# Kernel optimization log

Measured on AMD Instinct MI355X. Metric: run time of the kernel, lower is better.

## Reference

```python
"""Hybrid diffusion / flow-matching backbone: one inference step serving two request groups
with the same weights. DEPTH layers; even layers mix tokens with a chunked gMLP spatial gate and
a bidirectional Mamba-2 SSD in parallel head groups; odd layers use multi-head latent attention
and a Conformer convolution module in parallel. Every layer is wrapped in a macaron pair of
half-step SwiGLU FFNs. All sub-layers use adaLN modulation (shift, scale, gate).

Group (i) context pass: x_prompt (BATCH, SEQ, D_MODEL) context tokens, modulated by c_ctx (D_MODEL,),
reading only context tokens.
Group (ii) denoising step: x_sample (DEC_BATCH, DEC_SEQ, D_MODEL) latent tokens on a flattened
grid of width GRID_W, modulated by c (DEC_BATCH, D_MODEL). They read their own latent tokens plus
PAST_LEN cached context tokens.

Cache / state inputs (leading dim DEC_BATCH):
  state_ssd       (DEC_BATCH, N_EVEN, 2, SSM_HEADS, SSM_HEAD_DIM, SSM_STATE)  final context SSD states [fwd, bwd]
  cache_mla_ckv   (DEC_BATCH, N_ODD, PAST_LEN, MLA_KV_RANK)  normalised compressed context KV latents
  cache_mla_krope (DEC_BATCH, N_ODD, PAST_LEN, MLA_ROPE)     context decoupled rotary keys (no position)

Returns (y_prompt, y_sample, new_state_ssd, new_cache_mla_ckv, new_cache_mla_krope):
  y_prompt            (BATCH, SEQ, D_MODEL)
  y_sample            (DEC_BATCH, DEC_SEQ, D_MODEL)
  new_state_ssd       (BATCH, N_EVEN, 2, SSM_HEADS, SSM_HEAD_DIM, SSM_STATE)
  new_cache_mla_ckv   (BATCH, N_ODD, SEQ, MLA_KV_RANK)
  new_cache_mla_krope (BATCH, N_ODD, SEQ, MLA_ROPE)
"""
import jax, jax.numpy as jnp
from jax import lax
import numpy as np

D_MODEL = 1024
BATCH = 32
SEQ = 256
DEPTH = 4
DEC_BATCH = 2
DEC_SEQ = 1024
PAST_LEN = 256

GRID_W = 64
N_EVEN = (DEPTH + 1) // 2
N_ODD = DEPTH // 2
N_MOD = 9
D_FF = 2816
EPS = 1e-6
A_WIDTH = 512
A_GROUPS = 4
A_GROUP_DIM = A_WIDTH // A_GROUPS
A_CHUNK = 128
SSM_HEADS = 8
SSM_HEAD_DIM = 64
SSM_INNER = SSM_HEADS * SSM_HEAD_DIM
SSM_GROUPS = 2
SSM_STATE = 128
SSM_CONV = 3
SSM_CHUNK = 128
SSM_XBC = SSM_INNER + 2 * SSM_GROUPS * SSM_STATE
EVEN_IN = 2 * A_WIDTH + SSM_INNER + SSM_XBC + 2 * SSM_HEADS
EVEN_MIX = A_WIDTH + SSM_INNER
MLA_HEADS = 8
MLA_NOPE = 64
MLA_ROPE = 32
MLA_V = 64
MLA_Q_RANK = 384
MLA_KV_RANK = 256
ROPE_THETA = 10000.0
Q_BLOCK = 128
CONV_WIDTH = 512
CONV_K = 31
ODD_IN = MLA_Q_RANK + MLA_KV_RANK + MLA_ROPE + 2 * CONV_WIDTH
ODD_MIX = MLA_HEADS * MLA_V + CONV_WIDTH


def rmsnorm(x, g):
    xf = x.astype(jnp.float32)
    y = xf * lax.rsqrt(jnp.mean(xf * xf, axis=-1, keepdims=True) + EPS)
    return (y * g.astype(jnp.float32)).astype(x.dtype)


def layernorm(x, g, b):
    xf = x.astype(jnp.float32)
    xc = xf - jnp.mean(xf, axis=-1, keepdims=True)
    var = jnp.mean(xc * xc, axis=-1, keepdims=True)
    return (xc * lax.rsqrt(var + EPS) * g.astype(jnp.float32) + b.astype(jnp.float32)).astype(x.dtype)


def modulate(x, shift, scale):
    return x * (1 + scale) + shift


def swiglu(x, w_gu, w_d):
    g, u = jnp.split(x @ w_gu, 2, axis=-1)
    return (jax.nn.silu(g) * u) @ w_d


def ffn_sublayer(x, g, shift, scale, gate, w_gu, w_d):
    return x + 0.5 * gate * swiglu(modulate(rmsnorm(x, g), shift, scale), w_gu, w_d)


def depthwise_conv(x, w, b):
    k = w.shape[0]
    y = lax.conv_general_dilated(x, w[:, None, :].astype(x.dtype), window_strides=(1,),
                                 padding=[(k // 2, k // 2)], dimension_numbers=('NWC', 'WIO', 'NWC'),
                                 feature_group_count=x.shape[-1])
    return y + b


def chunk_gmlp(uv, w_s, b_s, g_v):
    bsz, length, _ = uv.shape
    u, v = jnp.split(jax.nn.gelu(uv), 2, axis=-1)
    v = rmsnorm(v, g_v).reshape(bsz, length // A_CHUNK, A_CHUNK, A_GROUPS, A_GROUP_DIM)
    s = jnp.einsum('gij,bcjgd->bcigd', w_s, v) + b_s.T[None, None, :, :, None]
    return u * s.reshape(bsz, length, A_WIDTH)


def ssd_scan(x, dt, a, bm, cm, h0):
    bsz, length, n_h, p = x.shape
    nc = length // SSM_CHUNK
    rep = n_h // SSM_GROUPS
    bh = jnp.repeat(bm, rep, axis=2).reshape(bsz, nc, SSM_CHUNK, n_h, SSM_STATE)
    ch = jnp.repeat(cm, rep, axis=2).reshape(bsz, nc, SSM_CHUNK, n_h, SSM_STATE)
    xdt = (x * dt[..., None]).reshape(bsz, nc, SSM_CHUNK, n_h, p)
    cum = jnp.cumsum((dt.astype(jnp.float32) * a.astype(jnp.float32)).reshape(bsz, nc, SSM_CHUNK, n_h), axis=2)
    seg = cum[:, :, :, None, :] - cum[:, :, None, :, :]
    lower = jnp.tril(jnp.ones((SSM_CHUNK, SSM_CHUNK), dtype=bool))[None, None, :, :, None]
    lmat = jnp.exp(jnp.where(lower, seg, -jnp.inf)).astype(x.dtype)
    scores = jnp.einsum('bcihn,bcjhn->bcijh', ch, bh) * lmat
    y_diag = jnp.einsum('bcijh,bcjhp->bcihp', scores, xdt)
    decay_end = jnp.exp(cum[:, :, -1:, :] - cum).astype(x.dtype)
    chunk_states = jnp.einsum('bcjhn,bcjh,bcjhp->bchpn', bh, decay_end, xdt)
    chunk_decay = jnp.exp(cum[:, :, -1, :]).astype(x.dtype)

    def step(h, inp):
        dec, st = inp
        return h * dec[:, :, None, None] + st, h

    h_last, h_in = lax.scan(step, h0, (jnp.moveaxis(chunk_decay, 1, 0), jnp.moveaxis(chunk_states, 1, 0)))
    h_in = jnp.moveaxis(h_in, 0, 1)
    y_off = jnp.einsum('bcihn,bchpn->bcihp', ch, h_in) * jnp.exp(cum).astype(x.dtype)[..., None]
    return (y_diag + y_off).reshape(bsz, length, n_h, p), h_last


def ssd_gmlp_mixer(h, w_in, w_out, w_s, b_s, g_v, w_conv, b_conv, dt_bias, a_log, d_skip, g_out, h0_f, h0_b):
    bsz, length, _ = h.shape
    proj = h @ w_in
    o1 = 2 * A_WIDTH
    o2 = o1 + SSM_INNER
    o3 = o2 + SSM_XBC
    y_a = chunk_gmlp(proj[..., :o1], w_s, b_s, g_v)
    z = proj[..., o1:o2]
    xbc = jax.nn.silu(depthwise_conv(proj[..., o2:o3], w_conv, b_conv))
    dt_raw = proj[..., o3:]
    xs = xbc[..., :SSM_INNER].reshape(bsz, length, SSM_HEADS, SSM_HEAD_DIM)
    bm = xbc[..., SSM_INNER:SSM_INNER + SSM_GROUPS * SSM_STATE].reshape(bsz, length, SSM_GROUPS, SSM_STATE)
    cm = xbc[..., SSM_INNER + SSM_GROUPS * SSM_STATE:].reshape(bsz, length, SSM_GROUPS, SSM_STATE)
    dt_f = jax.nn.softplus(dt_raw[..., :SSM_HEADS] + dt_bias[0])
    dt_b = jax.nn.softplus(dt_raw[..., SSM_HEADS:] + dt_bias[1])
    y_f, h_f = ssd_scan(xs, dt_f, -jnp.exp(a_log[0]), bm, cm, h0_f)
    y_b, h_b = ssd_scan(jnp.flip(xs, 1), jnp.flip(dt_b, 1), -jnp.exp(a_log[1]),
                        jnp.flip(bm, 1), jnp.flip(cm, 1), h0_b)
    y = y_f + jnp.flip(y_b, 1) + xs * (d_skip[0] + d_skip[1])[:, None]
    y = rmsnorm(y.reshape(bsz, length, SSM_INNER) * jax.nn.silu(z), g_out)
    return jnp.concatenate([y_a, y], axis=-1) @ w_out, h_f, h_b


def rope_2d(length):
    n_rows = length // GRID_W
    row = jnp.repeat(jnp.arange(n_rows, dtype=jnp.float32), GRID_W)
    col = jnp.tile(jnp.arange(GRID_W, dtype=jnp.float32), n_rows)
    n_freq = MLA_ROPE // 4
    freqs = ROPE_THETA ** (-jnp.arange(n_freq, dtype=jnp.float32) / n_freq)
    ang = jnp.stack([row[:, None] * freqs, col[:, None] * freqs], axis=1)
    return jnp.cos(ang), jnp.sin(ang)


def apply_rope(x, cos, sin):
    xs = x.reshape(x.shape[:-1] + (2, 2, MLA_ROPE // 4))
    x1, x2 = xs[..., 0, :], xs[..., 1, :]
    cos = cos.astype(x.dtype)
    sin = sin.astype(x.dtype)
    out = jnp.stack([x1 * cos - x2 * sin, x1 * sin + x2 * cos], axis=-2)
    return out.reshape(x.shape)


def mla_attend(q_nope, q_rope, k_nope, k_rope, v):
    bsz, lq = q_nope.shape[:2]
    nb = lq // Q_BLOCK
    scale = (MLA_NOPE + MLA_ROPE) ** -0.5
    qn_b = jnp.moveaxis(q_nope.reshape(bsz, nb, Q_BLOCK, MLA_HEADS, MLA_NOPE), 1, 0)
    qr_b = jnp.moveaxis(q_rope.reshape(bsz, nb, Q_BLOCK, MLA_HEADS, MLA_ROPE), 1, 0)

    def block(args):
        qn, qr = args
        s = jnp.einsum('bqhd,bkhd->bhqk', qn, k_nope) + jnp.einsum('bqhd,bkd->bhqk', qr, k_rope)
        p = jax.nn.softmax(s.astype(jnp.float32) * scale, axis=-1).astype(v.dtype)
        return jnp.einsum('bhqk,bkhd->bqhd', p, v)

    o = lax.map(block, (qn_b, qr_b))
    return jnp.moveaxis(o, 0, 1).reshape(bsz, lq, MLA_HEADS * MLA_V)


def up_kv(ckv, w_ukv):
    kv = (ckv @ w_ukv).reshape(ckv.shape[:-1] + (MLA_HEADS, MLA_NOPE + MLA_V))
    return kv[..., :MLA_NOPE], kv[..., MLA_NOPE:]


def mla_conv_mixer(h, w_in, w_out, g_cq, w_uq, g_ckv, w_ukv, w_dw, b_dw, g_ln, b_ln, ctx):
    bsz, length, _ = h.shape
    proj = h @ w_in
    o1 = MLA_Q_RANK
    o2 = o1 + MLA_KV_RANK
    o3 = o2 + MLA_ROPE
    q = (rmsnorm(proj[..., :o1], g_cq) @ w_uq).reshape(bsz, length, MLA_HEADS, MLA_NOPE + MLA_ROPE)
    q_nope, q_rope = q[..., :MLA_NOPE], q[..., MLA_NOPE:]
    ckv = rmsnorm(proj[..., o1:o2], g_ckv)
    k_rope = proj[..., o2:o3]
    k_nope, v = up_kv(ckv, w_ukv)
    if ctx is None:
        attn = mla_attend(q_nope, q_rope, k_nope, k_rope, v)
    else:
        cache_ckv, cache_kr, cos, sin = ctx
        kc_nope, vc = up_kv(cache_ckv, w_ukv)
        attn = mla_attend(q_nope, apply_rope(q_rope, cos[:, None], sin[:, None]),
                          jnp.concatenate([kc_nope, k_nope], axis=1),
                          jnp.concatenate([cache_kr, apply_rope(k_rope, cos, sin)], axis=1),
                          jnp.concatenate([vc, v], axis=1))
    a_half, g_half = jnp.split(proj[..., o3:], 2, axis=-1)
    d = depthwise_conv(a_half * jax.nn.sigmoid(g_half), w_dw, b_dw)
    d = jax.nn.silu(layernorm(d, g_ln, b_ln))
    return jnp.concatenate([attn, d], axis=-1) @ w_out, ckv, k_rope


def setup_inputs(seed: int = 0) -> dict:
    key = jax.random.key(seed)
    ks = jax.random.split(key, 34)
    f32 = jnp.float32

    def nrm(k, shape, scale):
        return jax.random.normal(k, shape, f32) * scale

    dt0 = jnp.exp(jax.random.uniform(ks[19], (N_EVEN, 2, SSM_HEADS), f32,
                                     np.log(1e-3), np.log(1e-1)))
    return {
        'x_prompt': nrm(ks[0], (BATCH, SEQ, D_MODEL), 1.0),
        'x_sample': nrm(ks[1], (DEC_BATCH, DEC_SEQ, D_MODEL), 1.0),
        'state_ssd': nrm(ks[2], (DEC_BATCH, N_EVEN, 2, SSM_HEADS, SSM_HEAD_DIM, SSM_STATE), 0.5),
        'cache_mla_ckv': nrm(ks[3], (DEC_BATCH, N_ODD, PAST_LEN, MLA_KV_RANK), 1.0),
        'cache_mla_krope': nrm(ks[4], (DEC_BATCH, N_ODD, PAST_LEN, MLA_ROPE), 1.0),
        'c': nrm(ks[5], (DEC_BATCH, D_MODEL), 1.0),
        'c_ctx': nrm(ks[6], (D_MODEL,), 1.0),
        'w_mod': nrm(ks[7], (DEPTH, D_MODEL, N_MOD * D_MODEL), 0.5 * D_MODEL ** -0.5),
        'b_mod': nrm(ks[8], (DEPTH, N_MOD * D_MODEL), 0.02),
        'g_norm': 1.0 + nrm(ks[9], (DEPTH, 3, D_MODEL), 0.1),
        'w_ff_gu': nrm(ks[10], (DEPTH, 2, D_MODEL, 2 * D_FF), D_MODEL ** -0.5),
        'w_ff_down': nrm(ks[11], (DEPTH, 2, D_FF, D_MODEL), D_FF ** -0.5),
        'w_in_even': nrm(ks[12], (N_EVEN, D_MODEL, EVEN_IN), D_MODEL ** -0.5),
        'w_out_even': nrm(ks[13], (N_EVEN, EVEN_MIX, D_MODEL), EVEN_MIX ** -0.5),
        'w_spatial': nrm(ks[14], (N_EVEN, A_GROUPS, A_CHUNK, A_CHUNK), A_CHUNK ** -0.5),
        'b_spatial': 1.0 + nrm(ks[15], (N_EVEN, A_GROUPS, A_CHUNK), 0.1),
        'g_gmlp_v': 1.0 + nrm(ks[16], (N_EVEN, A_WIDTH), 0.1),
        'w_conv_ssm': nrm(ks[17], (N_EVEN, SSM_CONV, SSM_XBC), SSM_CONV ** -0.5),
        'b_conv_ssm': nrm(ks[18], (N_EVEN, SSM_XBC), 0.02),
        'dt_bias': dt0 + jnp.log(-jnp.expm1(-dt0)),
        'a_log': jnp.log(jax.random.uniform(ks[20], (N_EVEN, 2, SSM_HEADS), f32, 1.0, 16.0)),
        'd_skip': 1.0 + nrm(ks[21], (N_EVEN, 2, SSM_HEADS), 0.1),
        'g_ssm_out': 1.0 + nrm(ks[22], (N_EVEN, SSM_INNER), 0.1),
        'w_in_odd': nrm(ks[23], (N_ODD, D_MODEL, ODD_IN), D_MODEL ** -0.5),
        'w_out_odd': nrm(ks[24], (N_ODD, ODD_MIX, D_MODEL), ODD_MIX ** -0.5),
        'g_cq': 1.0 + nrm(ks[25], (N_ODD, MLA_Q_RANK), 0.1),
        'w_uq': nrm(ks[26], (N_ODD, MLA_Q_RANK, MLA_HEADS * (MLA_NOPE + MLA_ROPE)), MLA_Q_RANK ** -0.5),
        'g_ckv': 1.0 + nrm(ks[27], (N_ODD, MLA_KV_RANK), 0.1),
        'w_ukv': nrm(ks[28], (N_ODD, MLA_KV_RANK, MLA_HEADS * (MLA_NOPE + MLA_V)), MLA_KV_RANK ** -0.5),
        'w_dwconv': nrm(ks[29], (N_ODD, CONV_K, CONV_WIDTH), CONV_K ** -0.5),
        'b_dwconv': nrm(ks[30], (N_ODD, CONV_WIDTH), 0.02),
        'g_conv_ln': 1.0 + nrm(ks[31], (N_ODD, CONV_WIDTH), 0.1),
        'b_conv_ln': nrm(ks[32], (N_ODD, CONV_WIDTH), 0.02),
        'g_final': 1.0 + nrm(ks[33], (D_MODEL,), 0.1),
    }


def reference(x_prompt, x_sample, state_ssd, cache_mla_ckv, cache_mla_krope, c, c_ctx,
              w_mod, b_mod, g_norm, w_ff_gu, w_ff_down,
              w_in_even, w_out_even, w_spatial, b_spatial, g_gmlp_v, w_conv_ssm, b_conv_ssm,
              dt_bias, a_log, d_skip, g_ssm_out,
              w_in_odd, w_out_odd, g_cq, w_uq, g_ckv, w_ukv, w_dwconv, b_dwconv, g_conv_ln, b_conv_ln,
              g_final):
    bp = x_prompt.shape[0]
    xc, xs = x_prompt, x_sample
    rope_cos, rope_sin = rope_2d(x_sample.shape[1])
    silu_ctx = jax.nn.silu(c_ctx)
    silu_c = jax.nn.silu(c)
    new_ssd, new_ckv, new_kr = [], [], []
    for l in range(DEPTH):
        mc = jnp.split(silu_ctx @ w_mod[l] + b_mod[l], N_MOD, axis=-1)
        ms = jnp.split((silu_c @ w_mod[l] + b_mod[l])[:, None, :], N_MOD, axis=-1)
        xc = ffn_sublayer(xc, g_norm[l, 0], mc[0], mc[1], mc[2], w_ff_gu[l, 0], w_ff_down[l, 0])
        xs = ffn_sublayer(xs, g_norm[l, 0], ms[0], ms[1], ms[2], w_ff_gu[l, 0], w_ff_down[l, 0])
        hc = modulate(rmsnorm(xc, g_norm[l, 1]), mc[3], mc[4])
        hs = modulate(rmsnorm(xs, g_norm[l, 1]), ms[3], ms[4])
        i = l // 2
        if l % 2 == 0:
            ep = (w_in_even[i], w_out_even[i], w_spatial[i], b_spatial[i], g_gmlp_v[i],
                  w_conv_ssm[i], b_conv_ssm[i], dt_bias[i], a_log[i], d_skip[i], g_ssm_out[i])
            h0 = jnp.zeros((bp, SSM_HEADS, SSM_HEAD_DIM, SSM_STATE), hc.dtype)
            oc, hf, hb = ssd_gmlp_mixer(hc, *ep, h0, h0)
            os_, _, _ = ssd_gmlp_mixer(hs, *ep, state_ssd[:, i, 0].astype(hs.dtype),
                                       state_ssd[:, i, 1].astype(hs.dtype))
            new_ssd.append(jnp.stack([hf, hb], axis=1))
        else:
            op = (w_in_odd[i], w_out_odd[i], g_cq[i], w_uq[i], g_ckv[i], w_ukv[i],
                  w_dwconv[i], b_dwconv[i], g_conv_ln[i], b_conv_ln[i])
            oc, ckv, kr = mla_conv_mixer(hc, *op, None)
            os_, _, _ = mla_conv_mixer(hs, *op, (cache_mla_ckv[:, i].astype(hs.dtype),
                                                 cache_mla_krope[:, i].astype(hs.dtype),
                                                 rope_cos, rope_sin))
            new_ckv.append(ckv)
            new_kr.append(kr)
        xc = xc + mc[5] * oc
        xs = xs + ms[5] * os_
        xc = ffn_sublayer(xc, g_norm[l, 2], mc[6], mc[7], mc[8], w_ff_gu[l, 1], w_ff_down[l, 1])
        xs = ffn_sublayer(xs, g_norm[l, 2], ms[6], ms[7], ms[8], w_ff_gu[l, 1], w_ff_down[l, 1])
    y_prompt = rmsnorm(xc, g_final)
    y_sample = rmsnorm(xs, g_final)
    new_state_ssd = jnp.stack(new_ssd, axis=1)
    new_cache_mla_ckv = jnp.stack(new_ckv, axis=1)
    new_cache_mla_krope = jnp.stack(new_kr, axis=1)
    return (y_prompt, y_sample, new_state_ssd, new_cache_mla_ckv, new_cache_mla_krope)
```

## Files before the change

### kernel.hip

```cpp
#include <hip/hip_runtime.h>
#include <cstdio>
#include <cstdint>
#ifndef GEMM_SP2
#define GEMM_SP2 1
#endif
#ifndef PG8_AUXA
#define PG8_AUXA 0
#endif
#ifndef PG8_AUXB
#define PG8_AUXB 0
#endif
namespace pg8 {
#define PG8_LAS __attribute__((address_space(3)))
typedef unsigned short bf16_t;
typedef short bf16x8 __attribute__((ext_vector_type(8)));
typedef float f32x4 __attribute__((ext_vector_type(4)));
typedef unsigned u32x4 __attribute__((ext_vector_type(4)));
typedef unsigned u32x2 __attribute__((ext_vector_type(2)));
constexpr int BM = 256, BK = 64, HALF = 128, HTB = HALF * BK * 2  , STAGE_BYTES = 8 * HTB, NXCD = 8, WGM = 8;

__host__ __device__ __forceinline__ int lds_byte(int r, int c) { const int st = (r >> 4) * 2 + (c >> 5), rr = r & 15, cc = c & 31, ob = rr * 64 + cc * 2; return st * 1024 + (ob ^ (((ob >> 9) & 1) << 5)); }
__host__ __device__ __forceinline__ void stage_rc(int b, int& R, int& C) { const int st = b / 1024, sb = b % 1024, swz = sb ^ (((sb >> 9) & 1) << 5); R = (st >> 1) * 16 + swz / 64; C = (st & 1) * 32 + (swz % 64) / 2; }
__host__ __device__ __forceinline__ int perm32(int rho) { const int n = rho >> 4, i = rho & 15; return 8 * (i >> 2) + 4 * n + (i & 3); }

struct Unit { int pm, pn; };
struct Gemm { const bf16_t* A; const bf16_t* Bt; int M, N, K, lda, ldb; };

struct StaticOrder {
    int nM, nN, nwg, G, c;
    __host__ __device__ void init(int M, int N, int G_, int c_, int bmr = BM) { nM = M / bmr; nN = N / BM; nwg = nM * nN; G = G_; c = c_; }
    __host__ __device__ bool next(int i, Unit& u) const {
        const long L = (long)i * G + c; if (L >= nwg) return false;
        int wgid = (int)L; { const int q = nwg / NXCD, r = nwg % NXCD, xcd = wgid % NXCD, off = wgid / NXCD; wgid = (xcd < r ? xcd * (q + 1) : r * (q + 1) + (xcd - r) * q) + off; }
        const int nig = WGM * nN, gid = wgid / nig, fm = gid * WGM, gsz = (nM - fm) < WGM ? (nM - fm) : WGM;
        u.pm = fm + ((wgid % nig) % gsz); u.pn = (wgid % nig) / gsz; return true;
    }
    __device__ __forceinline__ void a_ready(const Unit&) const {}
    __device__ __forceinline__ void done(const Unit&) const {}
};

__device__ __forceinline__ unsigned cvt_pk_bf16(float lo, float hi) { unsigned r; asm volatile("v_cvt_pk_bf16_f32 %0, %1, %2" : "=v"(r) : "v"(lo), "v"(hi)); return r; }

template <class Epi, class Sched, bool ALIGN_EPI, int MH1 = 4>
__device__ __forceinline__ void gemm_phase(PG8_LAS unsigned char* lds, const int tid, const Gemm g, const Sched& S, const Epi& E) {
    const int wid = __builtin_amdgcn_readfirstlane(tid >> 6), lane = tid & 63, wr = wid >> 2, wc = wid & 3, fr = lane & 15, fq = lane >> 4;
    static_assert(MH1 == 4 || MH1 == 1, "row tile");
    constexpr bool R160 = (MH1 == 1); constexpr int BMR = R160 ? 160 : 256;
    const int K = g.K, nt = K / BK;
    unsigned voffA[2], voffB[2], voffA1[2];
#pragma unroll
    for (int i = 0; i < 2; ++i) { int R, C; stage_rc(tid * 16 + i * 8192, R, C); const int Rb = Epi::PERM ? ((R & ~31) + perm32(R & 31)) : R;
        voffA[i] = (unsigned)(R * g.lda + C) * 2u; voffB[i] = (unsigned)(Rb * g.ldb + C) * 2u;
        int R1, C1; stage_rc(wid * 256 + (lane & 15) * 16 + i * 2048, R1, C1); voffA1[i] = (unsigned)(R1 * g.lda + C1) * 2u; }
    const size_t kstep = (size_t)(BK * 2);
    const size_t hstepA = (size_t)HALF * g.lda * 2, hstepB = (size_t)HALF * g.ldb * 2;
    const size_t tstepA = (size_t)BMR * g.lda * 2, tstepB = 2 * hstepB;
    const unsigned ldsw = (unsigned)wid * 1024u, ldsw1 = (unsigned)wid * 256u;
    const int aoff = lds_byte(wr * 64 + fr, fq * 8), boff = lds_byte(wc * 32 + fr, fq * 8), aoff1 = lds_byte(wr * 16 + fr, fq * 8);
#define PG8_SA(b, h) (((b) * 2 + (h)) * HTB)
#define PG8_SB(b, h) ((4 + (b) * 2 + (h)) * HTB)
#define PG8_STAGE(bufoff, gbase, voff) do { _Pragma("unroll") for (int _i = 0; _i < 2; ++_i) \
        __builtin_amdgcn_global_load_lds((const unsigned*)((const char*)(gbase) + (voff)[_i]), (PG8_LAS unsigned*)(lds + (bufoff) + ldsw + _i * 8192), 16, 0, (&(voff)[0] == &voffB[0]) ? PG8_AUXB : PG8_AUXA); } while (0)
#define PG8_LDA_(dst, b, h) do { _Pragma("unroll") for (int m = 0; m < 4; ++m) _Pragma("unroll") for (int k = 0; k < 2; ++k) dst[m][k] = *(const PG8_LAS bf16x8*)(lds + PG8_SA(b, h) + aoff + m * 2048 + k * 1024); } while (0)
#define PG8_LDA(dst, b, h) do { if constexpr (R160 && (h) == 1) { _Pragma("unroll") for (int k = 0; k < 2; ++k) dst[0][k] = *(const PG8_LAS bf16x8*)(lds + PG8_SA(b, 1) + aoff1 + k * 1024); } else PG8_LDA_(dst, b, h); } while (0)
#define PG8_STAGE_A1(bufoff, gbase) do { if constexpr (R160) { if (lane < 16) { _Pragma("unroll") for (int _i = 0; _i < 2; ++_i) \
        __builtin_amdgcn_global_load_lds((const unsigned*)((const char*)(gbase) + voffA1[_i]), (PG8_LAS unsigned*)(lds + (bufoff) + ldsw1 + _i * 2048), 16, 0, 0); } } else PG8_STAGE(bufoff, gbase, voffA); } while (0)
#define PG8_LDB(dst, b, h) do { _Pragma("unroll") for (int n = 0; n < 2; ++n) _Pragma("unroll") for (int k = 0; k < 2; ++k) dst[n][k] = *(const PG8_LAS bf16x8*)(lds + PG8_SB(b, h) + boff + n * 2048 + k * 1024); } while (0)
#define PG8_MMA(ai, bj, At, Bt) do { __builtin_amdgcn_s_setprio(1); _Pragma("unroll") for (int m = 0; m < ((R160 && (ai) == 1) ? 1 : 4); ++m) _Pragma("unroll") for (int n = 0; n < 2; ++n) _Pragma("unroll") for (int k = 0; k < 2; ++k) \
        acc[ai][bj][m][n] = __builtin_amdgcn_mfma_f32_16x16x32_bf16(Bt[n][k], At[m][k], acc[ai][bj][m][n], 0, 0, 0); __builtin_amdgcn_s_setprio(0); } while (0)
#define PG8_WAIT_V(n) asm volatile("s_waitcnt vmcnt(" #n ")" ::: "memory")
#define PG8_WAIT_L(n) asm volatile("s_waitcnt lgkmcnt(" #n ")" ::: "memory")
#define PG8_BAR __builtin_amdgcn_s_barrier()
#define PG8_SCHED __builtin_amdgcn_sched_barrier(0)
    Unit cur, nxt; int ui = 0;
    if (!S.next(0, cur)) return;
    f32x4 acc[2][2][4][2];
#pragma unroll
    for (int a = 0; a < 2; ++a)
#pragma unroll
        for (int b = 0; b < 2; ++b)
#pragma unroll
            for (int m = 0; m < 4; ++m)
#pragma unroll
                for (int n = 0; n < 2; ++n) acc[a][b][m][n] = (f32x4){0.f, 0.f, 0.f, 0.f};
    bf16x8 At[4][2], B0[2][2], B1[2][2];
    const char* cA = (const char*)g.A + (size_t)cur.pm * tstepA; const char* cB = (const char*)g.Bt + (size_t)cur.pn * tstepB;
    S.a_ready(cur);
    E.prefetch_sync(cur, tid, lds, 0); E.prefetch_dma(cur, wid, lane, lds, 0);
    typename Epi::Pre pre;
    if constexpr (R160) { E.pre_dma(cur, wid, lane, lds); E.pre_x(pre, cur, wr, wc, fr, fq); }
#if GEMM_SP2
    PG8_STAGE(PG8_SB(0, 0), cB, voffB); PG8_STAGE(PG8_SB(0, 1), cB + hstepB, voffB); PG8_STAGE(PG8_SA(0, 0), cA, voffA); PG8_STAGE_A1(PG8_SA(0, 1), cA + hstepA);
    if (wr == 1) PG8_BAR;
    PG8_WAIT_V(2); PG8_BAR;
    PG8_STAGE(PG8_SB(1, 0), cB + kstep, voffB); PG8_STAGE(PG8_SA(1, 0), cA + kstep, voffA); PG8_STAGE(PG8_SB(1, 1), cB + hstepB + kstep, voffB);
    PG8_WAIT_V(6); PG8_BAR;
#else
    static_assert(!R160, "the 160-row unit exists for the SP2 schedule only");
    PG8_STAGE(PG8_SB(0, 0), cB, voffB); PG8_STAGE(PG8_SA(0, 0), cA, voffA); PG8_STAGE(PG8_SB(0, 1), cB + hstepB, voffB); PG8_STAGE(PG8_SA(0, 1), cA + hstepA, voffA);
    if (wr == 1) PG8_BAR;
    PG8_WAIT_V(4); PG8_BAR;
    PG8_STAGE(PG8_SB(1, 0), cB + kstep, voffB); PG8_STAGE(PG8_SA(1, 0), cA + kstep, voffA); PG8_STAGE(PG8_SB(1, 1), cB + hstepB + kstep, voffB);
    PG8_WAIT_V(6); PG8_BAR;
#endif
    for (;;) {
        const bool has_next = S.next(ui + 1, nxt);
        const char* nA = has_next ? (const char*)g.A + (size_t)nxt.pm * tstepA : cA; const char* nB = has_next ? (const char*)g.Bt + (size_t)nxt.pn * tstepB : cB;
        for (int t = 0; t < nt; t += 2) {
            const bool last = (t == nt - 2);
            const char* a1 = cA + (size_t)(t + 1) * kstep;
            const char* a2 = last ? nA : cA + (size_t)(t + 2) * kstep; const char* b2 = last ? nB : cB + (size_t)(t + 2) * kstep;
            const char* a3 = a2 + kstep; const char* b3 = b2 + kstep;
            if (last && has_next) { S.a_ready(nxt); E.prefetch_dma(nxt, wid, lane, lds, (ui + 1) & 1); }
#if GEMM_SP2
            PG8_LDB(B0, 0, 0); PG8_LDB(B1, 0, 1); PG8_SCHED; PG8_LDA(At, 0, 0); PG8_STAGE_A1(PG8_SA(1, 1), a1 + hstepA);
            PG8_WAIT_V(8); PG8_WAIT_L(0); PG8_BAR; PG8_MMA(0, 0, At, B0); PG8_MMA(0, 1, At, B1); PG8_BAR; PG8_SCHED;
            PG8_LDA(At, 0, 1); PG8_STAGE(PG8_SB(0, 0), b2, voffB); PG8_STAGE(PG8_SB(0, 1), b2 + hstepB, voffB); PG8_STAGE(PG8_SA(0, 0), a2, voffA);
            PG8_WAIT_V(8); PG8_WAIT_L(0); PG8_BAR; PG8_MMA(1, 0, At, B0); PG8_MMA(1, 1, At, B1); PG8_BAR; PG8_SCHED;
            PG8_LDB(B0, 1, 0); PG8_LDB(B1, 1, 1); PG8_SCHED; PG8_LDA(At, 1, 0); PG8_STAGE_A1(PG8_SA(0, 1), a2 + hstepA);
            PG8_WAIT_V(8); PG8_WAIT_L(0); PG8_BAR; PG8_MMA(0, 0, At, B0); PG8_MMA(0, 1, At, B1); PG8_BAR; PG8_SCHED;
            PG8_LDA(At, 1, 1); PG8_STAGE(PG8_SB(1, 0), b3, voffB); PG8_STAGE(PG8_SB(1, 1), b3 + hstepB, voffB); PG8_STAGE(PG8_SA(1, 0), a3, voffA);
            PG8_WAIT_V(8); PG8_WAIT_L(0); PG8_BAR; PG8_MMA(1, 0, At, B0); PG8_MMA(1, 1, At, B1); PG8_BAR; PG8_SCHED;
#else
            PG8_LDB(B0, 0, 0); PG8_SCHED; PG8_LDA(At, 0, 0); PG8_STAGE(PG8_SA(1, 1), a1 + hstepA, voffA);
            PG8_WAIT_L(8); PG8_BAR; PG8_WAIT_L(0); PG8_MMA(0, 0, At, B0); PG8_BAR; PG8_SCHED;
            PG8_LDB(B1, 0, 1); PG8_STAGE(PG8_SB(0, 0), b2, voffB);
            PG8_BAR; PG8_WAIT_L(0); PG8_MMA(0, 1, At, B1); PG8_BAR;
            PG8_LDA(At, 0, 1); PG8_STAGE(PG8_SA(0, 0), a2, voffA);
            PG8_BAR; PG8_WAIT_L(0); PG8_MMA(1, 0, At, B0); PG8_BAR; PG8_SCHED;
            PG8_STAGE(PG8_SB(0, 1), b2 + hstepB, voffB);
            PG8_WAIT_V(6); PG8_BAR; PG8_MMA(1, 1, At, B1); PG8_BAR;
            PG8_LDB(B0, 1, 0); PG8_SCHED; PG8_LDA(At, 1, 0); PG8_STAGE(PG8_SA(0, 1), a2 + hstepA, voffA);
            PG8_WAIT_L(8); PG8_BAR; PG8_WAIT_L(0); PG8_MMA(0, 0, At, B0); PG8_BAR; PG8_SCHED;
            PG8_LDB(B1, 1, 1); PG8_STAGE(PG8_SB(1, 0), b3, voffB);
            PG8_BAR; PG8_WAIT_L(0); PG8_MMA(0, 1, At, B1); PG8_BAR;
            PG8_LDA(At, 1, 1); PG8_STAGE(PG8_SA(1, 0), a3, voffA);
            PG8_BAR; PG8_WAIT_L(0); PG8_MMA(1, 0, At, B0); PG8_BAR; PG8_SCHED;
            PG8_STAGE(PG8_SB(1, 1), b3 + hstepB, voffB);
            PG8_WAIT_V(6); PG8_BAR; PG8_MMA(1, 1, At, B1); PG8_BAR;
#endif
        }
        if constexpr (ALIGN_EPI) { if (wr == 0) PG8_BAR; }
        if constexpr (R160) E(acc, cur, wr, wc, fr, fq, lds, pre); else E(acc, cur, wr, wc, fr, fq, lds, ui & 1);
#if defined(PROBE_EPI)
        if constexpr ((Epi::KIND & PROBE_EPI) != 0) { for (int er_ = 1; er_ < PROBE_EPI_REP; ++er_) { if constexpr (R160) E(acc, cur, wr, wc, fr, fq, lds, pre); else E(acc, cur, wr, wc, fr, fq, lds, ui & 1); } }
#endif
        if (!has_next) break;
#pragma unroll
        for (int a = 0; a < 2; ++a)
#pragma unroll
            for (int b = 0; b < 2; ++b)
#pragma unroll
                for (int m = 0; m < 4; ++m)
#pragma unroll
                    for (int n = 0; n < 2; ++n) acc[a][b][m][n] = (f32x4){0.f, 0.f, 0.f, 0.f};
        cur = nxt; cA = nA; cB = nB; ++ui;
        E.prefetch_sync(cur, tid, lds, ui & 1);
        if constexpr (R160) { PG8_BAR; E.pre_dma(cur, wid, lane, lds); E.pre_x(pre, cur, wr, wc, fr, fq); PG8_WAIT_V(0); }
        if constexpr (ALIGN_EPI) { if (wr == 1) PG8_BAR; }
    }
    PG8_WAIT_V(0);
    if constexpr (!ALIGN_EPI) { if (wr == 0) PG8_BAR; }
    PG8_BAR;
#undef PG8_SA
#undef PG8_SB
#undef PG8_STAGE
#undef PG8_LDA
#undef PG8_LDA_
#undef PG8_STAGE_A1
#undef PG8_LDB
#undef PG8_MMA
#undef PG8_WAIT_V
#undef PG8_WAIT_L
#undef PG8_BAR
#undef PG8_SCHED
}
}
constexpr int NWAVES = 8, NTHR = 512;
constexpr int D = 1024, TCTX = 8192, TSMP = 2048, T = 10240, TP = T + 512;
constexpr int DFF = 2816, NMODV = 9 * 1024;
constexpr int EVEN_NP = 2816, ODD_NP = 1792;
constexpr float EPS = 1e-6f;
constexpr int NCHUNK = 80;

constexpr size_t MiB = 1u << 20;
constexpr size_t WS_CTL = 0, CTL_ZERO_BYTES = 64 * 1024;
constexpr size_t WS_MOD = 1 * MiB;
constexpr size_t WS_ROPE = WS_MOD + 512 * 1024;
constexpr size_t WS_DEC = WS_ROPE + 160 * 1024;
constexpr size_t WS_SSQ = WS_MOD + 768 * 1024;
constexpr size_t WS_BIAS = 2 * MiB;
constexpr size_t BIAS_LD = 5632, BIAS_MS = 16 * BIAS_LD;
constexpr size_t WS_BIASF = 15 * MiB;
constexpr size_t WS_WGU = 16 * MiB;
constexpr size_t SZ_WGU = (size_t)5632 * 1024 * 2;
constexpr size_t WS_WD = WS_WGU + 8 * SZ_WGU;
constexpr size_t SZ_WD = (size_t)1024 * 2816 * 2;
constexpr size_t WS_WIE = WS_WD + 8 * SZ_WD;
constexpr size_t SZ_WIE = (size_t)EVEN_NP * 1024 * 2;
constexpr size_t WS_WOE = WS_WIE + 2 * SZ_WIE;
constexpr size_t SZ_WO = (size_t)1024 * 1024 * 2;
constexpr size_t WS_WIO = WS_WOE + 2 * SZ_WO;
constexpr size_t SZ_WIO = (size_t)ODD_NP * 1024 * 2;
constexpr size_t WS_WOO = WS_WIO + 2 * SZ_WIO;
constexpr size_t WS_WUQ = WS_WOO + 2 * SZ_WO;
constexpr size_t SZ_WUQ = (size_t)768 * 384 * 2;
constexpr size_t WS_WKV = WS_WUQ + 2 * SZ_WUQ;
constexpr size_t SZ_WKV = (size_t)1024 * 256 * 2;
constexpr size_t WS_WEND = WS_WKV + 2 * SZ_WKV;
constexpr size_t WS_X = (WS_WEND + MiB - 1) / MiB * MiB;
constexpr size_t WS_XA = WS_X + (size_t)T * D * 4;
constexpr size_t WS_PROJ = WS_XA + (size_t)T * D * 2;
constexpr size_t WS_YMIX = WS_PROJ + (size_t)T * EVEN_NP * 2;
constexpr size_t WS_H = WS_YMIX + (size_t)T * D * 2;
constexpr size_t WS_ST = WS_H;
constexpr size_t WS_QA = WS_H;
constexpr size_t WS_CKVA = WS_QA + (size_t)T * 384 * 2;
constexpr size_t WS_KR = WS_CKVA + (size_t)TP * 256 * 2;
constexpr size_t WS_Q = WS_KR + (size_t)TP * 32 * 2;
constexpr size_t WS_KN = WS_Q + (size_t)T * 768 * 2;
constexpr size_t WS_VT = WS_KN + (size_t)TP * 512 * 2;
constexpr size_t WS_HEND = WS_H + (size_t)T * DFF * 2;
static_assert(WS_VT + (size_t)512 * TP * 2 <= WS_HEND, "odd-layer scratch fits the H overlay");
static_assert(WS_ST + (size_t)NCHUNK * 8 * 2 * 8192 * 4 <= WS_HEND, "chunk states fit the H overlay");
constexpr size_t WS_XCT = WS_HEND;
constexpr size_t WS_CC = WS_XCT + (size_t)NCHUNK * 8 * 8192 * 2;
constexpr size_t WS_CBM = WS_CC + (size_t)T * 256 * 2;
constexpr size_t WS_HIN = WS_CBM + (size_t)NCHUNK * 2 * 16384 * 2;
constexpr size_t WS_END = WS_HIN + (size_t)NCHUNK * 8 * 2 * 8192 * 2;

constexpr size_t OUT_Y = 0, OUT_SSD = (size_t)T * D, OUT_CKV = OUT_SSD + (size_t)32 * 2 * 2 * 8 * 64 * 128, OUT_KR = OUT_CKV + (size_t)32 * 2 * 256 * 256, OUT_END = OUT_KR + (size_t)32 * 2 * 256 * 32;

constexpr int RING_BYTES = 131072;
constexpr int LDSCTL_OFF = 144 * 1024 - 512, MISC_OFF = LDSCTL_OFF + 320;
constexpr int LDS_BYTES = 147456;

#define GAS __attribute__((address_space(1)))
#define LAS __attribute__((address_space(3)))
typedef unsigned short bf16;
typedef unsigned v4u __attribute__((ext_vector_type(4)));
typedef unsigned v2u __attribute__((ext_vector_type(2)));
typedef float f32x4 __attribute__((ext_vector_type(4)));
typedef short bf16x8 __attribute__((ext_vector_type(8)));
typedef GAS unsigned gu32;
#define RLX_AGENT __ATOMIC_RELAXED, __HIP_MEMORY_SCOPE_AGENT
__device__ __forceinline__ unsigned f2bf(float f) { unsigned u = __builtin_bit_cast(unsigned, f); return (u + 0x7fffu + ((u >> 16) & 1u)) >> 16; }
typedef float f32x2_t __attribute__((ext_vector_type(2)));
typedef __bf16 bf16x2_t __attribute__((ext_vector_type(2)));
__device__ __forceinline__ unsigned pk2(float lo, float hi) { const f32x2_t v = {lo, hi}; const bf16x2_t b = __builtin_convertvector(v, bf16x2_t); return __builtin_bit_cast(unsigned, b); }
__device__ __forceinline__ unsigned f2bf1(float f) { return pk2(f, 0.f) & 0xffffu; }
__device__ __forceinline__ float bflo(unsigned w) { return __builtin_bit_cast(float, w << 16); }
__device__ __forceinline__ float bfhi(unsigned w) { return __builtin_bit_cast(float, w & 0xffff0000u); }
__device__ __forceinline__ float bf1(bf16 h) { return __builtin_bit_cast(float, ((unsigned)h) << 16); }
__device__ __forceinline__ void unpack8(const v4u v, float* o) { o[0] = bflo(v.x); o[1] = bfhi(v.x); o[2] = bflo(v.y); o[3] = bfhi(v.y); o[4] = bflo(v.z); o[5] = bfhi(v.z); o[6] = bflo(v.w); o[7] = bfhi(v.w); }
__device__ __forceinline__ v4u pack8(const float* o) { v4u v; v.x = pk2(o[0], o[1]); v.y = pk2(o[2], o[3]); v.z = pk2(o[4], o[5]); v.w = pk2(o[6], o[7]); return v; }
template <int K> __device__ __forceinline__ float xlane(float v) { static_assert(K >= 1 && K < 32, "xor mask inside a 32-lane half");
    return __builtin_bit_cast(float, __builtin_amdgcn_ds_swizzle(__builtin_bit_cast(int, v), (K << 10) | 0x1F)); }
__device__ __forceinline__ float sum_x32(float v) { const unsigned u = __builtin_bit_cast(unsigned, v); const auto r = __builtin_amdgcn_permlane32_swap(u, u, false, false);
    return __builtin_bit_cast(float, (unsigned)r[0]) + __builtin_bit_cast(float, (unsigned)r[1]); }
__device__ __forceinline__ float max_x32(float v) { const unsigned u = __builtin_bit_cast(unsigned, v); const auto r = __builtin_amdgcn_permlane32_swap(u, u, false, false);
    return fmaxf(__builtin_bit_cast(float, (unsigned)r[0]), __builtin_bit_cast(float, (unsigned)r[1])); }
__device__ __forceinline__ float wave_sum(float v) {
    v += xlane<1>(v); v += xlane<2>(v); v += xlane<4>(v); v += xlane<8>(v); v += xlane<16>(v);
    return sum_x32(v);
}
__device__ __forceinline__ float frcp(float x) { return __builtin_amdgcn_rcpf(x); }
__device__ __forceinline__ float frsq(float x) { return __builtin_amdgcn_rsqf(x); }
__device__ __forceinline__ float sigmoidf_(float x) { return frcp(1.0f + __expf(-x)); }
__device__ __forceinline__ float siluf_(float x) { return x * frcp(1.0f + __expf(-x)); }
__device__ __forceinline__ float gelu_tanh(float x) { const float y = 0.7978845608028654f * (x + 0.044715f * x * x * x); const float t = 1.0f - 2.0f * frcp(1.0f + __expf(2.0f * y)); return 0.5f * x * (1.0f + t); }
__device__ __forceinline__ float softplusf_(float x) { const float e = __expf(x); return x > 20.f ? x : (e < 1e-3f ? e * (1.0f - 0.5f * e) : __logf(1.0f + e)); }
__device__ __forceinline__ int modrow_of_tile(int pm) { return pm < 32 ? 0 : 1 + ((pm - 32) >> 2); }
__device__ __forceinline__ int modrow_of_tok(int t) { return t < TCTX ? 0 : 1 + ((t - TCTX) >> 10); }

#define XB_TMO      128
#define XB_XCNT(j)  (256  + 64 * (j))
#define XB_XSUB(j)  (1280 + 64 * (j))
#define XB_XGEN(j)  (2304 + 64 * (j))
#define XB_TOP      3328
#define XB_TOPGEN   3392
#define XCD_BAR_WORDS 3456
#define XB_SPIN_CAP (1u << 22)
__device__ __forceinline__ unsigned xb_ld(unsigned* p)              { return __hip_atomic_load(p, __ATOMIC_RELAXED, __HIP_MEMORY_SCOPE_AGENT); }
__device__ __forceinline__ unsigned xb_add(unsigned* p, unsigned v) { return __hip_atomic_fetch_add(p, v, __ATOMIC_RELAXED, __HIP_MEMORY_SCOPE_AGENT); }
__device__ __forceinline__ unsigned xb_xcc_id() { return (unsigned)__builtin_amdgcn_s_getreg((3 << 11) | 20) & 0xFu; }
#define XB_SPIN(cond, bar) do { unsigned _sp = 0; while (cond) { __builtin_amdgcn_s_sleep(1); \
    if ((++_sp & 255u) == 0u) { if (xb_ld(&(bar)[XB_TMO])) break; if (_sp > XB_SPIN_CAP) { atomicAdd(&(bar)[XB_TMO], 1u); break; } } } } while (0)
struct XcdBarrier { unsigned* bar; unsigned x; volatile LAS unsigned* st; };
__device__ __forceinline__ XcdBarrier xcd_barrier_post(unsigned* bar, volatile LAS unsigned* st) {
    XcdBarrier b; b.bar = bar; b.x = xb_xcc_id(); b.st = st;
    if (threadIdx.x == 0) (void)xb_add(&bar[XB_XCNT(b.x)], 1u);
    return b;
}
__device__ __forceinline__ void xcd_barrier_complete(unsigned* bar, unsigned x, unsigned& nloc, unsigned& nx) {
    const unsigned G = gridDim.x * gridDim.y * gridDim.z;
    unsigned sum, cnt, mine, sp = 0u;
    for (;;) {
        sum = 0u; cnt = 0u; mine = 0u;
#pragma unroll
        for (unsigned j = 0; j < 16; ++j) { const unsigned c = xb_ld(&bar[XB_XCNT(j)]); sum += c; cnt += (c > 0u) ? 1u : 0u; mine = (j == x) ? c : mine; }
        if (sum == G) break;
        __builtin_amdgcn_s_sleep(1);
        if ((++sp & 255u) == 0u) { if (xb_ld(&bar[XB_TMO])) break; if (sp > XB_SPIN_CAP) { atomicAdd(&bar[XB_TMO], 1u); break; } }
    }
    nloc = mine > 0u ? mine : 1u; nx = cnt > 0u ? cnt : 1u;
}
__device__ __forceinline__ void xcd_barrier(const XcdBarrier& b) {
    asm volatile("s_waitcnt vmcnt(0)" ::: "memory");
    __syncthreads();
    if (threadIdx.x == 0) {
        unsigned* bar = b.bar;
        __builtin_amdgcn_s_waitcnt(0);
        unsigned nloc = b.st[0], nx = b.st[1];
        if (nloc == 0u) { xcd_barrier_complete(bar, b.x, nloc, nx); b.st[0] = nloc; b.st[1] = nx; }
        const unsigned k = b.st[2] + 1u; b.st[2] = k;
        const unsigned old = xb_add(&bar[XB_XSUB(b.x)], 1u);
        if (old + 1u == k * nloc) {
            __builtin_amdgcn_fence(__ATOMIC_RELEASE, "agent");
            asm volatile("s_waitcnt vmcnt(0)" ::: "memory");
            const unsigned og = xb_add(&bar[XB_TOP], 1u);
            if (og + 1u == k * nx) xb_add(&bar[XB_TOPGEN], 1u);
        }
        XB_SPIN(xb_ld(&bar[XB_TOPGEN]) < k, bar);
        __builtin_amdgcn_fence(__ATOMIC_ACQUIRE, "agent");
        asm volatile("s_waitcnt vmcnt(0)" ::: "memory");
    }
    __syncthreads();
}

struct Args { const float* in[34]; float* out; unsigned char* ws; int ph_lo, ph_hi, li, pad; };
typedef const __attribute__((address_space(4))) Args* CArgsP;
enum { I_XP = 0, I_XS, I_SSD, I_CCKV, I_CKR, I_C, I_CCTX, I_WMOD, I_BMOD, I_GNORM, I_WGU, I_WDN, I_WIE, I_WOE, I_WSP, I_BSP, I_GV, I_WCS, I_BCS, I_DTB, I_ALOG, I_DSK, I_GSO,
       I_WIO, I_WOO, I_GCQ, I_WUQ, I_GCKV, I_WUKV, I_WDW, I_BDW, I_GLN, I_BLN, I_GFIN };
using pg8::Unit;
constexpr int EP_PART = RING_BYTES, EP_S = RING_BYTES + 4096, EP_B = RING_BYTES + 4096 + 8192;
__device__ __forceinline__ void epi_prefetch_dma(GAS unsigned char* ws, int bias_off, const Unit& u, int wid, int lane, PG8_LAS unsigned char* ldsl, int par) {
    if (wid < 4) __builtin_amdgcn_global_load_lds((const GAS unsigned*)(ws + WS_SSQ + ((size_t)(u.pm * 256 + 64 * wid + lane) * 4) * 4), (PG8_LAS unsigned*)(ldsl + EP_S + par * 4096 + wid * 1024), 16, 0, 0);
    else if (wid == 4) __builtin_amdgcn_global_load_lds((const GAS unsigned*)(ws + WS_BIASF + ((size_t)bias_off / 16 + (size_t)modrow_of_tile(u.pm) * BIAS_LD + u.pn * 256 + 4 * lane) * 4), (PG8_LAS unsigned*)(ldsl + EP_B + par * 1024), 16, 0, 0);
}
__device__ __forceinline__ void epi_prefetch_sync16(GAS unsigned char* ws, int bias_off, const Unit& u, int tid, PG8_LAS unsigned char* ldsl, int par) {
    if (tid < 256) *(PG8_LAS pg8::f32x4*)(ldsl + EP_S + par * 4096 + tid * 16) = *(const GAS pg8::f32x4*)(ws + WS_SSQ + ((size_t)(u.pm * 256 + tid) * 4) * 4);
    else { const GAS float* bp = (const GAS float*)(ws + WS_BIAS) + (size_t)bias_off + (size_t)modrow_of_tile(u.pm) * BIAS_MS + u.pn * 256 + (tid - 256); float b = 0.f;
#pragma unroll
        for (int kb = 0; kb < 16; ++kb) b += bp[(size_t)kb * BIAS_LD];
        ((PG8_LAS float*)(ldsl + EP_B))[par * 256 + (tid - 256)] = b; }
}
__device__ __forceinline__ float epi_row_rstd(const PG8_LAS unsigned char* ldsl, int par, int rl) { const pg8::f32x4 s = *(const PG8_LAS pg8::f32x4*)(ldsl + EP_S + par * 4096 + rl * 16); return frsq(((s[0] + s[1]) + (s[2] + s[3])) * (1.f / D) + EPS); }
struct EpiSwiglu {
    static constexpr bool PERM = true; static constexpr int KIND = 1; struct Pre {};
    GAS unsigned char* ws; int bias_off, nparts;
    __device__ __forceinline__ void prefetch_dma(const Unit& u, int wid, int lane, PG8_LAS unsigned char* ldsl, int par) const { if (nparts == 1) epi_prefetch_dma(ws, bias_off, u, wid, lane, ldsl, par); }
    __device__ __forceinline__ void prefetch_sync(const Unit& u, int tid, PG8_LAS unsigned char* ldsl, int par) const { if (nparts != 1) epi_prefetch_sync16(ws, bias_off, u, tid, ldsl, par); }
    __device__ __forceinline__ void operator()(const pg8::f32x4 (&acc)[2][2][4][2], const Unit& u, int wr, int wc, int fr, int fq, PG8_LAS unsigned char* ldsl, int par) const {
        bf16* H = (bf16*)(GAS bf16*)(ws + WS_H);
        const PG8_LAS float* bb = (const PG8_LAS float*)(ldsl + EP_B) + par * 256 + wc * 32 + 8 * fq;
        const int row0 = u.pm * 256 + wr * 64 + fr, col0 = u.pn * 128 + wc * 32 + 8 * fq;
        const pg8::f32x4 bg0 = *(const PG8_LAS pg8::f32x4*)bb, bg1 = *(const PG8_LAS pg8::f32x4*)(bb + 4), bu0 = *(const PG8_LAS pg8::f32x4*)(bb + 128), bu1 = *(const PG8_LAS pg8::f32x4*)(bb + 132);
#pragma unroll
        for (int ai = 0; ai < 2; ++ai)
#pragma unroll
            for (int m = 0; m < 4; ++m) {
                const int rl = ai * 128 + wr * 64 + m * 16 + fr;
                const float rs = epi_row_rstd(ldsl, par, rl);
                bf16* rowp = H + (size_t)(u.pm * 256 + rl) * DFF + col0;
                const pg8::f32x4 g0 = acc[ai][0][m][0] * rs + bg0, g1 = acc[ai][0][m][1] * rs + bg1, u0 = acc[ai][1][m][0] * rs + bu0, u1 = acc[ai][1][m][1] * rs + bu1;
                float gg[8], uu[8], e[8], o[8];
#pragma unroll
                for (int j = 0; j < 4; ++j) { gg[j] = g0[j]; gg[4 + j] = g1[j]; uu[j] = u0[j]; uu[4 + j] = u1[j]; }
#pragma unroll
                for (int j = 0; j < 8; ++j) e[j] = __builtin_amdgcn_exp2f(gg[j] * -1.4426950408889634f);
#pragma unroll
                for (int j = 0; j < 8; ++j) e[j] = __builtin_amdgcn_rcpf(1.0f + e[j]);
#pragma unroll
                for (int j = 0; j < 8; ++j) o[j] = (gg[j] * uu[j]) * e[j];
                pg8::u32x4 w; w.x = pg8::cvt_pk_bf16(o[0], o[1]); w.y = pg8::cvt_pk_bf16(o[2], o[3]); w.z = pg8::cvt_pk_bf16(o[4], o[5]); w.w = pg8::cvt_pk_bf16(o[6], o[7]);
                *(pg8::u32x4*)rowp = w;
            }
        (void)row0;
    }
};
struct EpiResid {
    static constexpr bool PERM = true; static constexpr int KIND = 4;
    GAS unsigned char* ws; const float* gn; int gate_off, scn_off; float coef;
    __device__ __forceinline__ void prefetch_dma(const Unit&, int, int, PG8_LAS unsigned char*, int) const {}
    __device__ __forceinline__ void prefetch_sync(const Unit&, int, PG8_LAS unsigned char*, int) const {}
    __device__ __forceinline__ void operator()(const pg8::f32x4 (&acc)[2][2][4][2], const Unit& u, int wr, int wc, int fr, int fq, PG8_LAS unsigned char* ldsl, int) const {
        bf16* X = (bf16*)(GAS bf16*)(ws + WS_X); const float* gate = (const float*)(const GAS float*)(ws + WS_MOD) + gate_off; const float* scn = (const float*)(const GAS float*)(ws + WS_MOD) + scn_off;
        bf16* XA = (bf16*)(GAS bf16*)(ws + WS_XA); float* SSQ = (float*)(GAS float*)(ws + WS_SSQ); PG8_LAS float* part = (PG8_LAS float*)(ldsl + EP_PART);
        const int row0 = u.pm * 256 + wr * 64 + fr, col0 = u.pn * 256 + wc * 32 + 8 * fq;
        const int mr = modrow_of_tile(u.pm);
        float ss[2][4];
#pragma unroll
        for (int ai = 0; ai < 2; ++ai)
#pragma unroll
            for (int m = 0; m < 4; ++m) ss[ai][m] = 0.f;
#pragma unroll
        for (int bj = 0; bj < 2; ++bj) {
            const int co = col0 + bj * 128;
            const float* gp = gate + (size_t)mr * NMODV + co; const float* sp = scn + (size_t)mr * NMODV + co;
            const pg8::f32x4 gv0 = *(const pg8::f32x4*)gp * coef, gv1 = *(const pg8::f32x4*)(gp + 4) * coef;
            const pg8::f32x4 gc0 = *(const pg8::f32x4*)(gn + co) * (*(const pg8::f32x4*)sp + 1.0f), gc1 = *(const pg8::f32x4*)(gn + co + 4) * (*(const pg8::f32x4*)(sp + 4) + 1.0f);
#pragma unroll
            for (int ai = 0; ai < 2; ++ai) {
                pg8::u32x4 xo[4];
#pragma unroll
                for (int m = 0; m < 4; ++m) xo[m] = *(const pg8::u32x4*)(X + (size_t)(row0 + ai * 128 + m * 16) * D + co);
#pragma unroll
                for (int m = 0; m < 4; ++m) {
                    const size_t off = (size_t)(row0 + ai * 128 + m * 16) * D + co;
                    const pg8::u32x4 xw = xo[m];
                    const pg8::f32x4 x0 = {bflo(xw.x), bfhi(xw.x), bflo(xw.y), bfhi(xw.y)}, x1 = {bflo(xw.z), bfhi(xw.z), bflo(xw.w), bfhi(xw.w)};
                    const pg8::f32x4 n0 = x0 + gv0 * acc[ai][bj][m][0], n1 = x1 + gv1 * acc[ai][bj][m][1];
                    ss[ai][m] += ((n0[0] * n0[0] + n0[1] * n0[1]) + (n0[2] * n0[2] + n0[3] * n0[3])) + ((n1[0] * n1[0] + n1[1] * n1[1]) + (n1[2] * n1[2] + n1[3] * n1[3]));
                    pg8::u32x4 w; w.x = pg8::cvt_pk_bf16(n0[0], n0[1]); w.y = pg8::cvt_pk_bf16(n0[2], n0[3]); w.z = pg8::cvt_pk_bf16(n1[0], n1[1]); w.w = pg8::cvt_pk_bf16(n1[2], n1[3]);
                    *(pg8::u32x4*)(X + off) = w;
                    const pg8::f32x4 a0 = n0 * gc0, a1 = n1 * gc1;
                    pg8::u32x4 v; v.x = pg8::cvt_pk_bf16(a0[0], a0[1]); v.y = pg8::cvt_pk_bf16(a0[2], a0[3]); v.z = pg8::cvt_pk_bf16(a1[0], a1[1]); v.w = pg8::cvt_pk_bf16(a1[2], a1[3]);
                    *(pg8::u32x4*)(XA + off) = v;
                }
            }
        }
#pragma unroll
        for (int ai = 0; ai < 2; ++ai)
#pragma unroll
            for (int m = 0; m < 4; ++m) { float s = ss[ai][m]; s += xlane<16>(s); s = sum_x32(s);
                if (fq == 0) part[wc * 256 + ai * 128 + wr * 64 + m * 16 + fr] = s; }
        asm volatile("s_waitcnt lgkmcnt(0)" ::: "memory"); __builtin_amdgcn_s_barrier(); asm volatile("" ::: "memory");
        const int t = (wr * 4 + wc) * 64 + fq * 16 + fr;
        if (t < 256) SSQ[(size_t)(u.pm * 256 + t) * 4 + u.pn] = (part[t] + part[256 + t]) + (part[512 + t] + part[768 + t]);
    }
};
struct EpiResid160 {
    static constexpr bool PERM = true; static constexpr int KIND = 4;
    GAS unsigned char* ws; const float* gn; int gate_off, scn_off; float coef;
    struct Pre { pg8::u32x4 xo[2][5]; };
    __device__ __forceinline__ void prefetch_dma(const Unit&, int, int, PG8_LAS unsigned char*, int) const {}
    __device__ __forceinline__ void prefetch_sync(const Unit&, int, PG8_LAS unsigned char*, int) const {}
    __device__ __forceinline__ void pre_dma(const Unit& u, int wid, int lane, PG8_LAS unsigned char* ldsl) const {
        const int rowbase = u.pm * 160, mrA = modrow_of_tok(rowbase), mrB = modrow_of_tok(rowbase + 159), col = u.pn * 256 + 4 * lane;
        if (wid < 5) {
            const int mr = wid >= 3 ? mrB : mrA;
            const GAS float* modp = (const GAS float*)(ws + WS_MOD) + (size_t)mr * NMODV + col;
            const GAS float* src = (wid == 2) ? (const GAS float*)gn + col : ((wid == 0 || wid == 3) ? modp + gate_off : modp + scn_off);
            __builtin_amdgcn_global_load_lds((const GAS unsigned*)src, (PG8_LAS unsigned*)(ldsl + EP_S + wid * 1024), 16, 0, 0);
        }
    }
    __device__ __forceinline__ void pre_x(Pre& pre, const Unit& u, int wr, int wc, int fr, int fq) const {
        const bf16* X = (const bf16*)(const GAS bf16*)(ws + WS_X);
        const int rowbase = u.pm * 160, col0 = u.pn * 256 + wc * 32 + 8 * fq;
#pragma unroll
        for (int bj = 0; bj < 2; ++bj)
#pragma unroll
            for (int i = 0; i < 5; ++i) { const int rl = i < 4 ? wr * 64 + i * 16 + fr : 128 + wr * 16 + fr; pre.xo[bj][i] = *(const pg8::u32x4*)(X + (size_t)(rowbase + rl) * D + col0 + bj * 128); }
    }
    __device__ __forceinline__ void operator()(const pg8::f32x4 (&acc)[2][2][4][2], const Unit& u, int wr, int wc, int fr, int fq, PG8_LAS unsigned char* ldsl, const Pre& pre) const {
        bf16* X = (bf16*)(GAS bf16*)(ws + WS_X);
        bf16* XA = (bf16*)(GAS bf16*)(ws + WS_XA); float* SSQ = (float*)(GAS float*)(ws + WS_SSQ); PG8_LAS float* part = (PG8_LAS float*)(ldsl + EP_PART);
        const PG8_LAS float* V = (const PG8_LAS float*)(ldsl + EP_S);
        const int rowbase = u.pm * 160, col0 = u.pn * 256 + wc * 32 + 8 * fq;
        const int mrA = modrow_of_tok(rowbase), mrB = modrow_of_tok(rowbase + 159);
        const int bnd = (mrA == mrB) ? (1 << 30) : (mrB == 1 ? TCTX : TCTX + 1024);
        float ss[5];
#pragma unroll
        for (int i = 0; i < 5; ++i) ss[i] = 0.f;
#pragma unroll
        for (int bj = 0; bj < 2; ++bj) {
            const int co = col0 + bj * 128, cl = wc * 32 + 8 * fq + bj * 128;
            const pg8::f32x4 gn0 = *(const PG8_LAS pg8::f32x4*)(V + 512 + cl), gn1 = *(const PG8_LAS pg8::f32x4*)(V + 512 + cl + 4);
            const pg8::f32x4 gvA0 = *(const PG8_LAS pg8::f32x4*)(V + cl) * coef, gvA1 = *(const PG8_LAS pg8::f32x4*)(V + cl + 4) * coef, gvB0 = *(const PG8_LAS pg8::f32x4*)(V + 768 + cl) * coef, gvB1 = *(const PG8_LAS pg8::f32x4*)(V + 768 + cl + 4) * coef;
            const pg8::f32x4 gcA0 = gn0 * (*(const PG8_LAS pg8::f32x4*)(V + 256 + cl) + 1.0f), gcA1 = gn1 * (*(const PG8_LAS pg8::f32x4*)(V + 256 + cl + 4) + 1.0f);
            const pg8::f32x4 gcB0 = gn0 * (*(const PG8_LAS pg8::f32x4*)(V + 1024 + cl) + 1.0f), gcB1 = gn1 * (*(const PG8_LAS pg8::f32x4*)(V + 1024 + cl + 4) + 1.0f);
#pragma unroll
            for (int i = 0; i < 5; ++i) {
                const int rb = i < 4 ? wr * 64 + i * 16 : 128 + wr * 16;
                const bool hb = rowbase + rb >= bnd;
                const pg8::f32x4 gv0 = hb ? gvB0 : gvA0, gv1 = hb ? gvB1 : gvA1, gc0 = hb ? gcB0 : gcA0, gc1 = hb ? gcB1 : gcA1;
                const size_t off = (size_t)(rowbase + rb + fr) * D + co;
                const pg8::u32x4 xw = pre.xo[bj][i];
                const pg8::f32x4 c0 = i < 4 ? acc[0][bj][i & 3][0] : acc[1][bj][0][0], c1 = i < 4 ? acc[0][bj][i & 3][1] : acc[1][bj][0][1];
                const pg8::f32x4 x0 = {bflo(xw.x), bfhi(xw.x), bflo(xw.y), bfhi(xw.y)}, x1 = {bflo(xw.z), bfhi(xw.z), bflo(xw.w), bfhi(xw.w)};
                const pg8::f32x4 n0 = x0 + gv0 * c0, n1 = x1 + gv1 * c1;
                ss[i] += ((n0[0] * n0[0] + n0[1] * n0[1]) + (n0[2] * n0[2] + n0[3] * n0[3])) + ((n1[0] * n1[0] + n1[1] * n1[1]) + (n1[2] * n1[2] + n1[3] * n1[3]));
                pg8::u32x4 w; w.x = pg8::cvt_pk_bf16(n0[0], n0[1]); w.y = pg8::cvt_pk_bf16(n0[2], n0[3]); w.z = pg8::cvt_pk_bf16(n1[0], n1[1]); w.w = pg8::cvt_pk_bf16(n1[2], n1[3]);
                *(pg8::u32x4*)(X + off) = w;
                const pg8::f32x4 a0 = n0 * gc0, a1 = n1 * gc1;
                pg8::u32x4 v; v.x = pg8::cvt_pk_bf16(a0[0], a0[1]); v.y = pg8::cvt_pk_bf16(a0[2], a0[3]); v.z = pg8::cvt_pk_bf16(a1[0], a1[1]); v.w = pg8::cvt_pk_bf16(a1[2], a1[3]);
                *(pg8::u32x4*)(XA + off) = v;
            }
        }
#pragma unroll
        for (int i = 0; i < 5; ++i) { float s = ss[i]; s += xlane<16>(s); s = sum_x32(s);
            if (fq == 0) part[wc * 160 + (i < 4 ? wr * 64 + i * 16 + fr : 128 + wr * 16 + fr)] = s; }
        asm volatile("s_waitcnt lgkmcnt(0)" ::: "memory"); __builtin_amdgcn_s_barrier(); asm volatile("" ::: "memory");
        const int t = (wr * 4 + wc) * 64 + fq * 16 + fr;
        if (t < 160) SSQ[(size_t)(rowbase + t) * 4 + u.pn] = (part[t] + part[160 + t]) + (part[320 + t] + part[480 + t]);
    }
};
struct EpiStore {
    static constexpr bool PERM = true; static constexpr int KIND = 2; struct Pre {};
    GAS unsigned char* ws; unsigned o_off; int ldc; int bias_off;
    __device__ __forceinline__ void prefetch_dma(const Unit& u, int wid, int lane, PG8_LAS unsigned char* ldsl, int par) const { if (bias_off >= 0) epi_prefetch_dma(ws, bias_off, u, wid, lane, ldsl, par); }
    __device__ __forceinline__ void prefetch_sync(const Unit&, int, PG8_LAS unsigned char*, int) const {}
    __device__ __forceinline__ void operator()(const pg8::f32x4 (&acc)[2][2][4][2], const Unit& u, int wr, int wc, int fr, int fq, PG8_LAS unsigned char* ldsl, int par) const {
        bf16* O = (bf16*)(GAS bf16*)(ws + o_off);
        const PG8_LAS float* bb = (const PG8_LAS float*)(ldsl + EP_B) + par * 256 + wc * 32 + 8 * fq;
        const int col0 = u.pn * 256 + wc * 32 + 8 * fq; const bool nrm = bias_off >= 0;
        pg8::f32x4 b[2][2];
#pragma unroll
        for (int bj = 0; bj < 2; ++bj)
#pragma unroll
            for (int n = 0; n < 2; ++n) { const pg8::f32x4 bv = *(const PG8_LAS pg8::f32x4*)(bb + bj * 128 + 4 * n); b[bj][n] = nrm ? bv : (pg8::f32x4){0.f, 0.f, 0.f, 0.f}; }
#pragma unroll
        for (int ai = 0; ai < 2; ++ai)
#pragma unroll
            for (int m = 0; m < 4; ++m) {
                const int rl = ai * 128 + wr * 64 + m * 16 + fr;
                const float rs0 = epi_row_rstd(ldsl, par, rl), rs = nrm ? rs0 : 1.0f;
                bf16* rowp = O + (size_t)(u.pm * 256 + rl) * ldc + col0;
#pragma unroll
                for (int bj = 0; bj < 2; ++bj) {
                    const pg8::f32x4 v0 = acc[ai][bj][m][0] * rs + b[bj][0], v1 = acc[ai][bj][m][1] * rs + b[bj][1];
                    pg8::u32x4 w; w.x = pg8::cvt_pk_bf16(v0[0], v0[1]); w.y = pg8::cvt_pk_bf16(v0[2], v0[3]); w.z = pg8::cvt_pk_bf16(v1[0], v1[1]); w.w = pg8::cvt_pk_bf16(v1[2], v1[3]);
                    *(pg8::u32x4*)(rowp + bj * 128) = w;
                }
            }
    }
};

struct Frame {
    unsigned char* lds;
    mutable int tid, lane; int wave, bid, G;
    __device__ __forceinline__ void relane() const { int ln; asm volatile("v_mbcnt_lo_u32_b32 %0, -1, 0\n\tv_mbcnt_hi_u32_b32 %0, -1, %0" : "=v"(ln)); lane = ln; tid = wave * 64 + ln; }
    CArgsP a;
    GAS unsigned char* ws;
};
#define WSP(type, off) ((type*)(GAS type*)(F.ws + (off)))
#define AIN(i) ((const float*)(const GAS float*)F.a->in[i])
#define AOUT ((float*)(GAS float*)F.a->out)

struct ConvD { const float* W; bf16* WT; const float* shift; float* bias_out; int N, ldt, k0, n0, dst; };
__device__ __forceinline__ void conv_load(const ConvD& d, int lane, f32x4 (&v)[8]) {
    const int n4 = (lane & 7) * 4; const bool ok4 = d.n0 + n4 < d.N;
#pragma unroll
    for (int i = 0; i < 8; ++i) { const int kk = 8 * i + (lane >> 3);
        v[i] = ok4 ? *(const f32x4*)(d.W + (size_t)(d.k0 + kk) * d.N + d.n0 + n4) : (f32x4){0.f, 0.f, 0.f, 0.f}; }
}
__device__ __forceinline__ void conv_proc(const ConvD& d, const f32x4 (&v)[8], float* scr, int lane) {
    const int n4 = (lane & 7) * 4;
#pragma unroll
    for (int i = 0; i < 8; ++i) { const int kk = 8 * i + (lane >> 3);
        scr[kk * 33 + n4] = v[i].x; scr[kk * 33 + n4 + 1] = v[i].y; scr[kk * 33 + n4 + 2] = v[i].z; scr[kk * 33 + n4 + 3] = v[i].w; }
    if (d.bias_out) {
#pragma unroll
        for (int m = 0; m < 3; ++m) scr[64 * 33 + m * 64 + lane] = d.shift[(size_t)m * NMODV + lane];
    }
    asm volatile("s_waitcnt lgkmcnt(0)" ::: "memory");
    const int c = lane & 7;
#pragma unroll
    for (int j = 0; j < 4; ++j) { const int nn = (lane >> 3) + 8 * j; const float* s = scr + (8 * c) * 33 + nn;
        v4u o; o.x = pk2(s[0 * 33], s[1 * 33]); o.y = pk2(s[2 * 33], s[3 * 33]); o.z = pk2(s[4 * 33], s[5 * 33]); o.w = pk2(s[6 * 33], s[7 * 33]);
        *(v4u*)(d.WT + (size_t)(d.dst + nn) * d.ldt + d.k0 + 8 * c) = o; }
    if (d.bias_out) {
        const int kh = lane >> 5, nl = lane & 31; float a0 = 0.f, a1 = 0.f, a2 = 0.f;
#pragma unroll 8
        for (int i = 0; i < 32; ++i) { const int kk = kh * 32 + i; const float wv = scr[kk * 33 + nl];
            a0 += wv * scr[64 * 33 + kk]; a1 += wv * scr[64 * 33 + 64 + kk]; a2 += wv * scr[64 * 33 + 128 + kk]; }
        a0 = sum_x32(a0); a1 = sum_x32(a1); a2 = sum_x32(a2);
        if (lane < 32) { float* bo = d.bias_out + (size_t)(d.k0 >> 6) * BIAS_LD + d.dst + nl; bo[0] = a0; bo[BIAS_MS] = a1; bo[2 * BIAS_MS] = a2; }
    }
    asm volatile("s_waitcnt lgkmcnt(0)" ::: "memory");
}
constexpr int CI_DN = 44 * 32, CI_OE = 16 * 32, CI_UQ = 6 * 24, CI_KV = 4 * 32, CI_GU = 16 * 176, CI_IE = 16 * 88, CI_IO = 16 * 56;
__host__ __device__ constexpr int conv_na(int l) { return 2 * CI_DN + CI_OE + ((l & 1) ? CI_UQ + CI_KV : 0); }
__host__ __device__ constexpr int conv_nb(int l) { return 2 * CI_GU + ((l & 1) ? CI_IO : CI_IE); }
__device__ __forceinline__ ConvD conv_desc_a(const Frame& F, int l, int it) {
    int r = it; const int hi = l >> 1;
    if (r < 2 * CI_DN) { const int w = l * 2 + r / CI_DN, q = r % CI_DN, kb = q / 32, nb = q % 32;
        return ConvD{AIN(I_WDN) + (size_t)w * DFF * 1024, WSP(bf16, WS_WD + w * SZ_WD), nullptr, nullptr, 1024, DFF, kb * 64, nb * 32, nb * 32}; } r -= 2 * CI_DN;
    if (r < CI_OE) { const int kb = r / 32, nb = r % 32;
        if (l & 1) return ConvD{AIN(I_WOO) + (size_t)hi * 1024 * 1024, WSP(bf16, WS_WOO + hi * SZ_WO), nullptr, nullptr, 1024, 1024, kb * 64, nb * 32, nb * 32};
        return ConvD{AIN(I_WOE) + (size_t)hi * 1024 * 1024, WSP(bf16, WS_WOE + hi * SZ_WO), nullptr, nullptr, 1024, 1024, kb * 64, nb * 32, nb * 32}; } r -= CI_OE;
    if (r < CI_UQ) { const int kb = r / 24, nb = r % 24;
        return ConvD{AIN(I_WUQ) + (size_t)hi * 384 * 768, WSP(bf16, WS_WUQ + hi * SZ_WUQ), nullptr, nullptr, 768, 384, kb * 64, nb * 32, nb * 32}; } r -= CI_UQ;
    { const int kb = r / 32, nb = r % 32, n0 = nb * 32, h = n0 >> 7, rr = n0 & 127;
        const int dst = (rr < 64 ? 0 : 512) + h * 64 + (rr & 63);
        return ConvD{AIN(I_WUKV) + (size_t)hi * 256 * 1024, WSP(bf16, WS_WKV + hi * SZ_WKV), nullptr, nullptr, 1024, 256, kb * 64, n0, dst}; }
}
__device__ __forceinline__ ConvD conv_desc_b(const Frame& F, int l, int it) {
    int r = it; const int hi = l >> 1; const float* MOD = WSP(float, WS_MOD) + (size_t)l * 3 * NMODV; float* BIAS = WSP(float, WS_BIAS) + (size_t)(l * 3) * 3 * BIAS_MS;
    if (r < 2 * CI_GU) { const int f = r / CI_GU, w = l * 2 + f, q = r % CI_GU, kb = q / 176, nb = q % 176, n0 = nb * 32;
        const int dst = (n0 < DFF) ? ((n0 >> 7) * 256 + (n0 & 127)) : (((n0 - DFF) >> 7) * 256 + 128 + ((n0 - DFF) & 127));
        return ConvD{AIN(I_WGU) + (size_t)w * 1024 * 5632, WSP(bf16, WS_WGU + w * SZ_WGU), MOD + (f == 0 ? 0 : 6) * 1024 + kb * 64, BIAS + (size_t)(f == 0 ? 0 : 2) * 3 * BIAS_MS, 5632, 1024, kb * 64, n0, dst}; } r -= 2 * CI_GU;
    if (l & 1) { const int kb = r / 56, nb = r % 56;
        return ConvD{AIN(I_WIO) + (size_t)hi * 1024 * 1696, WSP(bf16, WS_WIO + hi * SZ_WIO), MOD + 3 * 1024 + kb * 64, BIAS + (size_t)3 * BIAS_MS, 1696, 1024, kb * 64, nb * 32, nb * 32}; }
    { const int kb = r / 88, nb = r % 88;
        return ConvD{AIN(I_WIE) + (size_t)hi * 1024 * 2576, WSP(bf16, WS_WIE + hi * SZ_WIE), MOD + 3 * 1024 + kb * 64, BIAS + (size_t)3 * BIAS_MS, 2576, 1024, kb * 64, nb * 32, nb * 32}; }
}
template <bool LB> __device__ __forceinline__ void conv_run(const Frame& F, int l, int lo, int hi, int gw, int NGW, float* scr) {
    int it = lo + gw; if (it >= hi) return;
    ConvD d = LB ? conv_desc_b(F, l, it) : conv_desc_a(F, l, it);
    f32x4 v[8]; conv_load(d, F.lane, v);
    for (;;) {
        const int itn = it + NGW; const bool more = itn < hi;
        ConvD dn = d; f32x4 vn[8];
        if (more) { dn = LB ? conv_desc_b(F, l, itn) : conv_desc_a(F, l, itn); conv_load(dn, F.lane, vn); }
        conv_proc(d, v, scr, F.lane);
        if (!more) break;
        d = dn; it = itn;
#pragma unroll
        for (int i = 0; i < 8; ++i) v[i] = vn[i];
    }
}
template <int N4> __device__ __forceinline__ void mod_tile(const Frame& F, int l, int tile) {
    constexpr int KG = 504 / N4, NC = 4 * N4, NTW = KG * N4;
    float* sv = (float*)F.lds;
    float* red = (float*)(F.lds + 12288);
    __syncthreads();
    for (int i = F.tid; i < 3072; i += NTHR) { const int r = i >> 10, k = i & 1023; const float c = (r == 0) ? AIN(I_CCTX)[k] : AIN(I_C)[(r - 1) * 1024 + k]; sv[i] = siluf_(c); }
    __syncthreads();
    const int n0 = tile * NC, n4 = F.tid % N4, kg = F.tid / N4;
    if (F.tid < NTW) {
        f32x4 a0 = {0.f, 0.f, 0.f, 0.f}, a1 = a0, a2 = a0;
        const float* wp = AIN(I_WMOD) + (size_t)l * 1024 * NMODV + n0 + 4 * n4;
#pragma unroll 8
        for (int k = kg; k < 1024; k += KG) { const f32x4 w = *(const f32x4*)(wp + (size_t)k * NMODV); a0 += w * sv[k]; a1 += w * sv[1024 + k]; a2 += w * sv[2048 + k]; }
        *(f32x4*)(red + (kg * 3 + 0) * NC + 4 * n4) = a0; *(f32x4*)(red + (kg * 3 + 1) * NC + 4 * n4) = a1; *(f32x4*)(red + (kg * 3 + 2) * NC + 4 * n4) = a2;
    }
    __syncthreads();
    for (int o = F.tid; o < 3 * NC; o += NTHR) { const int r = o / NC, n = o % NC; float s = AIN(I_BMOD)[l * NMODV + n0 + n];
        for (int g = 0; g < KG; ++g) s += red[(g * 3 + r) * NC + n];
        WSP(float, WS_MOD)[(size_t)(l * 3 + r) * NMODV + n0 + n] = s; }
    __syncthreads();
}
__device__ __forceinline__ void bias_reduce(const Frame& F, int l, int kmask, int bgi, int nbg) {
    const float* BP = WSP(float, WS_BIAS); float* BF = WSP(float, WS_BIASF);
    const int gt = bgi * NTHR + F.tid, NT = nbg * NTHR;
    for (int i = gt; i < 3 * 3 * (int)BIAS_LD; i += NT) { const int kind = i / (3 * (int)BIAS_LD), rem = i % (3 * (int)BIAS_LD), m = rem / (int)BIAS_LD, n = rem % (int)BIAS_LD;
        if (!((kmask >> kind) & 1)) continue;
        const float* p = BP + ((size_t)(l * 3 + kind) * 3 + m) * BIAS_MS + n; float b = 0.f;
#pragma unroll
        for (int kb = 0; kb < 16; ++kb) b += p[(size_t)kb * BIAS_LD];
        BF[((size_t)(l * 3 + kind) * 3 + m) * BIAS_LD + n] = b; }
}
__device__ __forceinline__ void background_work(const Frame& F, int l, int win, int bgi, int nbg) {
    F.relane();
    if (nbg <= 0) return;
    if (win == 0) bias_reduce(F, l, 6, bgi, nbg);
    if (l >= 3) return;
    const int ln = l + 1;
    float* scr = (float*)(F.lds + F.wave * 16384);
    const int gw = bgi * NWAVES + F.wave, NGW = nbg * NWAVES;
    if (win == 0) {
        for (int t = bgi; t < 144; t += nbg) mod_tile<16>(F, ln, t);
        conv_run<false>(F, ln, 0, conv_na(ln), gw, NGW, scr);
    } else {
        conv_run<true>(F, ln, 0, conv_nb(ln), gw, NGW, scr);
    }
}
__device__ __forceinline__ void p0_phase(const Frame& F) {
    F.relane();
    for (int t = F.bid; t < 256; t += F.G) mod_tile<9>(F, 0, t);
    {
        float* scr = (float*)(F.lds + F.wave * 16384);
        const int gw = F.bid * NWAVES + F.wave, NGW = F.G * NWAVES;
        conv_run<false>(F, 0, 0, conv_na(0), gw, NGW, scr);
    }
    {
        const size_t gt = (size_t)F.bid * NTHR + F.tid, NT = (size_t)F.G * NTHR;
        for (size_t i = gt; i < 1024 * 16; i += NT) { const int pos = (int)(i >> 4), ax = (int)(i >> 3) & 1, f = (int)i & 7;
            const float freq = exp2f(-(float)f * (13.287712379549449f / 8.0f));
            const float ang = (float)(ax == 0 ? (pos >> 6) : (pos & 63)) * freq;
            float sn, cs; sincosf(ang, &sn, &cs);
            WSP(float, WS_ROPE)[2 * i] = cs; WSP(float, WS_ROPE)[2 * i + 1] = sn; }
    }
}
__device__ __forceinline__ void p1_copy_phase(const Frame& F) {
    F.relane();
    float* scr = (float*)(F.lds + F.wave * 16384);
    const int gw = F.bid * NWAVES + F.wave, NGW = F.G * NWAVES;
    conv_run<true>(F, 0, 0, conv_nb(0), gw, NGW, scr);
}

__device__ __forceinline__ void norm0_phase(const Frame& F) {
    F.relane();
    const int gw = F.bid * NWAVES + F.wave, NGW = F.G * NWAVES;
    bf16* X = WSP(bf16, WS_X); bf16* XA = WSP(bf16, WS_XA); float* SSQ = WSP(float, WS_SSQ);
    const float* g = AIN(I_GNORM); const float* scale = WSP(float, WS_MOD) + 1024;
    constexpr int RB = 5;
    for (int row0 = gw; row0 < T; row0 += RB * NGW) {
        f32x4 v[RB][4];
#pragma unroll
        for (int q = 0; q < RB; ++q) { const int row = row0 + q * NGW; if (row < T) {
            const f32x4* xr = (const f32x4*)(row < TCTX ? AIN(I_XP) + (size_t)row * D : AIN(I_XS) + (size_t)(row - TCTX) * D) + F.lane;
#pragma unroll
            for (int j = 0; j < 4; ++j) v[q][j] = xr[64 * j]; } }
#pragma unroll
        for (int q = 0; q < RB; ++q) { const int row = row0 + q * NGW; if (row < T) {
            const int r = modrow_of_tok(row);
            float s = 0.f;
#pragma unroll
            for (int j = 0; j < 4; ++j) s += (v[q][j].x * v[q][j].x + v[q][j].y * v[q][j].y) + (v[q][j].z * v[q][j].z + v[q][j].w * v[q][j].w);
            s = wave_sum(s);
            if (F.lane == 0) *(f32x4*)(SSQ + (size_t)row * 4) = (f32x4){s, 0.f, 0.f, 0.f};
            unsigned long long* o8 = (unsigned long long*)(XA + (size_t)row * D) + F.lane;
            unsigned long long* xo = (unsigned long long*)(X + (size_t)row * D) + F.lane;
#pragma unroll
            for (int j = 0; j < 4; ++j) {
                const f32x4 gg = *((const f32x4*)g + F.lane + 64 * j), sc = *((const f32x4*)(scale + (size_t)r * NMODV) + F.lane + 64 * j);
                const f32x4 o = v[q][j] * gg * (sc + 1.0f);
                xo[64 * j] = (unsigned long long)pk2(v[q][j].x, v[q][j].y) | ((unsigned long long)pk2(v[q][j].z, v[q][j].w) << 32);
                o8[64 * j] = (unsigned long long)pk2(o.x, o.y) | ((unsigned long long)pk2(o.z, o.w) << 32);
            } } }
    }
}
__device__ __forceinline__ void final_phase(const Frame& F) {
    F.relane();
    const int gw = F.bid * NWAVES + F.wave, NGW = F.G * NWAVES;
    const bf16* X = WSP(bf16, WS_X); const float* g = AIN(I_GFIN); float* out = AOUT + OUT_Y;
    constexpr int RB = 5;
    for (int row0 = gw; row0 < T; row0 += RB * NGW) {
        v2u w[RB][4];
#pragma unroll
        for (int q = 0; q < RB; ++q) { const int row = row0 + q * NGW; if (row < T) {
            const v2u* xr = (const v2u*)(X + (size_t)row * D) + F.lane;
#pragma unroll
            for (int j = 0; j < 4; ++j) w[q][j] = xr[64 * j]; } }
#pragma unroll
        for (int q = 0; q < RB; ++q) { const int row = row0 + q * NGW; if (row < T) {
            f32x4 v[4]; float s = 0.f;
#pragma unroll
            for (int j = 0; j < 4; ++j) { v[j] = (f32x4){bflo(w[q][j].x), bfhi(w[q][j].x), bflo(w[q][j].y), bfhi(w[q][j].y)}; s += (v[j].x * v[j].x + v[j].y * v[j].y) + (v[j].z * v[j].z + v[j].w * v[j].w); }
            const float rstd = frsq(wave_sum(s) * (1.f / D) + EPS);
            f32x4* o = (f32x4*)(out + (size_t)row * D) + F.lane;
#pragma unroll
            for (int j = 0; j < 4; ++j) o[64 * j] = v[j] * rstd * *((const f32x4*)g + F.lane + 64 * j);
        } }
    }
}
constexpr int LDT = 136;
__device__ __forceinline__ bf16x8 ld_frag16(const unsigned char* p) { return *(const bf16x8*)p; }
__device__ __forceinline__ bf16x8 ld_frag8x2(const unsigned char* p0, const unsigned char* p1) {
    const v2u a = *(const v2u*)p0, b = *(const v2u*)p1; v4u v; v.x = a.x; v.y = a.y; v.z = b.x; v.w = b.y; return __builtin_bit_cast(bf16x8, v); }
#define MFMA16(a, b, c) __builtin_amdgcn_mfma_f32_16x16x32_bf16((a), (b), (c), 0, 0, 0)

__device__ __forceinline__ void chunk_info(int c, int& cfirst, int& clast, bool& is_ctx, int& sb) {
    if (c < 64) { cfirst = c & ~1; clast = cfirst + 1; is_ctx = true; sb = c >> 1; }
    else { cfirst = 64 + ((c - 64) & ~7); clast = cfirst + 7; is_ctx = false; sb = (c - 64) >> 3; }
}
struct ConvW { f32x4 w0a, w0b, w1a, w1b, w2a, w2b, ba, bb; };
__device__ __forceinline__ ConvW conv_w(const float* wc, const float* bc, int ch) {
    ConvW W; W.w0a = *(const f32x4*)(wc + ch); W.w0b = *(const f32x4*)(wc + ch + 4); W.w1a = *(const f32x4*)(wc + 1024 + ch); W.w1b = *(const f32x4*)(wc + 1024 + ch + 4);
    W.w2a = *(const f32x4*)(wc + 2048 + ch); W.w2b = *(const f32x4*)(wc + 2048 + ch + 4); W.ba = *(const f32x4*)(bc + ch); W.bb = *(const f32x4*)(bc + ch + 4); return W;
}
__device__ __forceinline__ void conv8(const bf16* PROJ, int t, bool has_prev, bool has_next, int ch, const ConvW& W, float* out) {
    const bf16* p = PROJ + (size_t)t * EVEN_NP + 1536 + ch;
    const v4u z = {0u, 0u, 0u, 0u};
    const v4u c0 = *(const v4u*)p, cm = has_prev ? *(const v4u*)(p - EVEN_NP) : z, cp = has_next ? *(const v4u*)(p + EVEN_NP) : z;
    float x0[8], xm[8], xp[8]; unpack8(c0, x0); unpack8(cm, xm); unpack8(cp, xp);
#pragma unroll
    for (int i = 0; i < 4; ++i) { out[i] = siluf_(W.ba[i] + W.w0a[i] * xm[i] + W.w1a[i] * x0[i] + W.w2a[i] * xp[i]); out[4 + i] = siluf_(W.bb[i] + W.w0b[i] * xm[4 + i] + W.w1b[i] * x0[4 + i] + W.w2b[i] * xp[4 + i]); }
}
__device__ __forceinline__ void ssd_tables(const Frame& F, int ei, int t0, float* dtl, float* cml) {
    const bf16* PROJ = WSP(bf16, WS_PROJ);
    if (F.tid < 256) { const int j = F.tid >> 1, dir = F.tid & 1;
        const v4u raw = *(const v4u*)(PROJ + (size_t)(t0 + j) * EVEN_NP + 2560 + 8 * dir); float x[8]; unpack8(raw, x);
#pragma unroll
        for (int h = 0; h < 8; ++h) dtl[(dir * 8 + h) * 128 + j] = softplusf_(x[h] + AIN(I_DTB)[ei * 16 + dir * 8 + h]); }
    __syncthreads();
#pragma unroll
    for (int k = 0; k < 2; ++k) {
        const int row = 2 * F.wave + k, rev = row >> 3;
        const float a = -__expf(AIN(I_ALOG)[ei * 16 + row]);
        const int i0 = rev ? 127 - 2 * F.lane : 2 * F.lane, i1 = rev ? 126 - 2 * F.lane : 2 * F.lane + 1;
        const float v0 = dtl[row * 128 + i0] * a, v1 = dtl[row * 128 + i1] * a;
        float x = v0 + v1;
#pragma unroll
        for (int d = 1; d < 64; d <<= 1) { const float t = __builtin_bit_cast(float, __builtin_amdgcn_ds_bpermute((F.lane - d) * 4, __builtin_bit_cast(int, x))); x += (F.lane >= d) ? t : 0.f; }
        const float ex = x - (v0 + v1);
        cml[row * 128 + i0] = ex + v0; cml[row * 128 + i1] = ex + (v0 + v1);
    }
    __syncthreads();
}
constexpr int TILE128 = 34816, TILE64 = 17408;
constexpr int S1_BT = 0, S1_B = TILE128, S1_C = 2 * TILE128, S1_XT = TILE128  , S1_DT = 3 * TILE128, S1_CUM = S1_DT + 8192;
constexpr int S2_XT = 0  , S2_H = 2 * TILE64  , S2_DT = 6 * TILE64, S2_CUM = S2_DT + 8192, S2_SSQ = S2_CUM + 8192;

__device__ __forceinline__ void ssd_state_item(const Frame& F, int ei, int c, int g) {
    F.relane();
    const bf16* PROJ = WSP(bf16, WS_PROJ);
    const float* wc = AIN(I_WCS) + (size_t)ei * 3 * 1024; const float* bc = AIN(I_BCS) + (size_t)ei * 1024;
    int cfirst, clast, sb; bool is_ctx; chunk_info(c, cfirst, clast, is_ctx, sb);
    const int t0 = c * 128, len = is_ctx ? 256 : 1024, pos0 = (c - cfirst) * 128;
    bf16* BT = (bf16*)(F.lds + S1_BT); bf16* Bl = (bf16*)(F.lds + S1_B); bf16* Cl = (bf16*)(F.lds + S1_C); bf16* XT4 = (bf16*)(F.lds + S1_XT);
    float* dtl = (float*)(F.lds + S1_DT); float* cml = (float*)(F.lds + S1_CUM);
    bf16* ST = WSP(bf16, WS_ST); float* DEC = WSP(float, WS_DEC);
    bf16* CC = WSP(bf16, WS_CC); bf16* CBM = WSP(bf16, WS_CBM); bf16* XCT = WSP(bf16, WS_XCT);
    const int r = F.lane & 15, q = F.lane >> 4, w = F.wave;
    __syncthreads();
    ssd_tables(F, ei, t0, dtl, cml);
    { const ConvW W = conv_w(wc, bc, 512 + g * 128 + (F.tid & 15) * 8);
#pragma unroll 4
    for (int e = F.tid; e < 128 * 16; e += NTHR) { const int j = e >> 4, n8 = (e & 15) * 8; float o[8];
        conv8(PROJ, t0 + j, pos0 + j > 0, pos0 + j < len - 1, 512 + g * 128 + n8, W, o);
        const v4u pk = pack8(o);
        *(v4u*)((unsigned char*)Bl + (j * LDT + n8) * 2) = pk;
#pragma unroll
        for (int i = 0; i < 8; ++i) BT[(n8 + i) * LDT + j] = (bf16)f2bf1(o[i]); } }
    { const ConvW W = conv_w(wc, bc, 768 + g * 128 + (F.tid & 15) * 8);
#pragma unroll 4
    for (int e = F.tid; e < 128 * 16; e += NTHR) { const int j = e >> 4, n8 = (e & 15) * 8; float o[8];
        conv8(PROJ, t0 + j, pos0 + j > 0, pos0 + j < len - 1, 768 + g * 128 + n8, W, o);
        const v4u pk = pack8(o);
        *(v4u*)((unsigned char*)Cl + (j * LDT + n8) * 2) = pk;
        *(v4u*)(CC + (size_t)(t0 + j) * 256 + g * 128 + n8) = pk; } }
    __syncthreads();
    {
        bf16x8 cf[4];
#pragma unroll
        for (int ks = 0; ks < 4; ++ks) cf[ks] = ld_frag16((const unsigned char*)Cl + ((16 * w + r) * LDT + 32 * ks + 8 * q) * 2);
        bf16* dst = CBM + ((size_t)(c * 2 + g) * 128 + 16 * w + r) * 128 + 4 * q;
#pragma unroll
        for (int jt = 0; jt < 8; ++jt) { f32x4 a = {0.f, 0.f, 0.f, 0.f};
#pragma unroll
            for (int ks = 0; ks < 4; ++ks) a = MFMA16(ld_frag16((const unsigned char*)Bl + ((16 * jt + r) * LDT + 32 * ks + 8 * q) * 2), cf[ks], a);
            v2u o; o.x = pk2(a[0], a[1]); o.y = pk2(a[2], a[3]); *(v2u*)(dst + 16 * jt) = o; }
    }
    __syncthreads();
    { const ConvW W = conv_w(wc, bc, g * 256 + (F.tid & 31) * 8);
#pragma unroll 4
    for (int e = F.tid; e < 128 * 32; e += NTHR) { const int j = e >> 5, p8 = (e & 31) * 8; float o[8];
        conv8(PROJ, t0 + j, pos0 + j > 0, pos0 + j < len - 1, g * 256 + p8, W, o);
#pragma unroll
        for (int i = 0; i < 8; ++i) XT4[(p8 + i) * LDT + j] = (bf16)f2bf1(o[i]); } }
    __syncthreads();
#pragma unroll 4
    for (int e = F.tid; e < 256 * 16; e += NTHR) { const int row = e >> 4, ch = (e & 15) * 8;
        *(v4u*)(XCT + ((size_t)(c * 8 + 4 * g) * 64 + row) * 128 + ch) = *(const v4u*)((const unsigned char*)XT4 + (row * LDT + ch) * 2); }
#pragma unroll 2
    for (int hd = 0; hd < 8; ++hd) {
        const int hh = hd >> 1, dir = hd & 1, h = 4 * g + hh;
        const float* dth = dtl + (dir * 8 + h) * 128; const float* cmh = cml + (dir * 8 + h) * 128;
        const float cend = dir == 0 ? cmh[127] : cmh[0];
        const bf16* XT = XT4 + hh * 64 * LDT;
        f32x4 acc[4];
#pragma unroll
        for (int pt = 0; pt < 4; ++pt) acc[pt] = (f32x4){0.f, 0.f, 0.f, 0.f};
#pragma unroll
        for (int ks = 0; ks < 4; ++ks) {
            const int j0 = 32 * ks + 8 * q;
            const v4u braw = *(const v4u*)((const unsigned char*)BT + ((16 * w + r) * LDT + j0) * 2); float bv[8]; unpack8(braw, bv);
            const f32x4 d0 = *(const f32x4*)(dth + j0), d1 = *(const f32x4*)(dth + j0 + 4), c0 = *(const f32x4*)(cmh + j0), c1 = *(const f32x4*)(cmh + j0 + 4);
#pragma unroll
            for (int i = 0; i < 4; ++i) { bv[i] *= d0[i] * __expf(cend - c0[i]); bv[4 + i] *= d1[i] * __expf(cend - c1[i]); }
            const bf16x8 af = __builtin_bit_cast(bf16x8, pack8(bv));
#pragma unroll
            for (int pt = 0; pt < 4; ++pt) { const bf16x8 bf = ld_frag16((const unsigned char*)XT + ((16 * pt + r) * LDT + j0) * 2); acc[pt] = MFMA16(af, bf, acc[pt]); }
        }
        bf16* dst = ST + ((size_t)(c * 8 + h) * 2 + dir) * 8192;
#pragma unroll
        for (int pt = 0; pt < 4; ++pt) { v2u o; o.x = pk2(acc[pt][0], acc[pt][1]); o.y = pk2(acc[pt][2], acc[pt][3]); *(v2u*)(dst + (16 * pt + r) * 128 + 16 * w + 4 * q) = o; }
        if (F.tid == 0) DEC[(c * 8 + h) * 2 + dir] = __expf(cend);
    }
}

__device__ __forceinline__ void gmlp_item(const Frame& F, int ei, int c, int g) {
    F.relane();
    const bf16* PROJ = WSP(bf16, WS_PROJ); bf16* YMIX = WSP(bf16, WS_YMIX);
    const int t0 = c * 128;
    float* rs = (float*)F.lds; bf16* Vt = (bf16*)(F.lds + 1024); bf16* Wl = (bf16*)(F.lds + 1024 + 34816);
    const float* gv = AIN(I_GV) + ei * 512;
    __syncthreads();
#pragma unroll 1
    for (int kb = 0; kb < 16; kb += 8) {
        v4u raw[8];
#pragma unroll
        for (int k = 0; k < 8; ++k) raw[k] = *(const v4u*)(PROJ + (size_t)(t0 + F.wave * 16 + kb + k) * EVEN_NP + 512 + 8 * F.lane);
#pragma unroll
        for (int k = 0; k < 8; ++k) { float x[8]; unpack8(raw[k], x); float s = 0.f;
#pragma unroll
            for (int i = 0; i < 8; ++i) { const float y = gelu_tanh(x[i]); s += y * y; }
            s = wave_sum(s); if (F.lane == 0) rs[F.wave * 16 + kb + k] = frsq(s * (1.f / 512.f) + EPS); }
    }
    { const float* ws_ = AIN(I_WSP) + ((size_t)ei * 4 + g) * 16384;
#pragma unroll
      for (int e = F.tid; e < 4096; e += NTHR) { const int i = e >> 5, j4 = (e & 31) * 4; const f32x4 v = *(const f32x4*)(ws_ + i * 128 + j4);
          v2u o; o.x = pk2(v.x, v.y); o.y = pk2(v.z, v.w); *(v2u*)((unsigned char*)Wl + (i * LDT + j4) * 2) = o; } }
    __syncthreads();
    { const int d8 = (F.tid & 15) * 8; v4u raw[4];
#pragma unroll
      for (int k = 0; k < 4; ++k) raw[k] = *(const v4u*)(PROJ + (size_t)(t0 + (F.tid >> 4) + 32 * k) * EVEN_NP + 512 + g * 128 + d8);
#pragma unroll
      for (int k = 0; k < 4; ++k) { const int j = (F.tid >> 4) + 32 * k; float x[8]; unpack8(raw[k], x); const float rj = rs[j];
#pragma unroll
          for (int i = 0; i < 8; ++i) Vt[(d8 + i) * LDT + j] = (bf16)f2bf1(gelu_tanh(x[i]) * rj * gv[g * 128 + d8 + i]); } }
    __syncthreads();
    const int r = F.lane & 15, q = F.lane >> 4, w = F.wave;
    bf16x8 af[4];
#pragma unroll
    for (int ks = 0; ks < 4; ++ks) af[ks] = ld_frag16((const unsigned char*)Vt + ((16 * w + r) * LDT + 32 * ks + 8 * q) * 2);
    const float* bs = AIN(I_BSP) + ((size_t)ei * 4 + g) * 128;
    v2u uraw[8];
#pragma unroll
    for (int it = 0; it < 8; ++it) uraw[it] = *(const v2u*)(PROJ + (size_t)(t0 + 16 * it + r) * EVEN_NP + g * 128 + 16 * w + 4 * q);
#pragma unroll
    for (int it = 0; it < 8; ++it) {
        f32x4 acc = {0.f, 0.f, 0.f, 0.f};
#pragma unroll
        for (int ks = 0; ks < 4; ++ks) acc = MFMA16(af[ks], ld_frag16((const unsigned char*)Wl + ((16 * it + r) * LDT + 32 * ks + 8 * q) * 2), acc);
        const int i = 16 * it + r, col = g * 128 + 16 * w + 4 * q; const float b = bs[i];
        const float u0 = gelu_tanh(bflo(uraw[it].x)), u1 = gelu_tanh(bfhi(uraw[it].x)), u2 = gelu_tanh(bflo(uraw[it].y)), u3 = gelu_tanh(bfhi(uraw[it].y));
        v2u o; o.x = pk2(u0 * (acc[0] + b), u1 * (acc[1] + b)); o.y = pk2(u2 * (acc[2] + b), u3 * (acc[3] + b));
        *(v2u*)(YMIX + (size_t)(t0 + i) * D + col) = o;
    }
}

__device__ __forceinline__ f32x4 ld_bf4(const bf16* p) { const v2u w = *(const v2u*)p; return (f32x4){bflo(w.x), bfhi(w.x), bflo(w.y), bfhi(w.y)}; }
__device__ __forceinline__ void ssd_scan_phase(const Frame& F, int ei) {
    F.relane();
    const bf16* ST = WSP(bf16, WS_ST); const float* DEC = WSP(float, WS_DEC); bf16* HIN = WSP(bf16, WS_HIN);
    const size_t gt = (size_t)F.bid * NTHR + F.tid, NT = (size_t)F.G * NTHR;
    constexpr size_t N_SMP = (size_t)2 * 8 * 2 * 2048, N_CTX = (size_t)32 * 8 * 2 * 2048;
    for (size_t it = gt; it < N_SMP + N_CTX; it += NT) {
        if (it < N_SMP) {
            const int e = (int)(it & 2047) * 4, dir = (int)(it >> 11) & 1, h = (int)(it >> 12) & 7, b = (int)(it >> 15);
            const int c0 = 64 + 8 * b;
            f32x4 st[8]; float dc[8];
#pragma unroll
            for (int k = 0; k < 8; ++k) { const int cc = dir == 0 ? c0 + k : c0 + 7 - k; st[k] = ld_bf4(ST + ((size_t)(cc * 8 + h) * 2 + dir) * 8192 + e); dc[k] = DEC[(cc * 8 + h) * 2 + dir]; }
            f32x4 v = *(const f32x4*)(AIN(I_SSD) + ((size_t)((b * 2 + ei) * 2 + dir) * 8 + h) * 8192 + e);
#pragma unroll
            for (int k = 0; k < 8; ++k) { const int cc = dir == 0 ? c0 + k : c0 + 7 - k;
                v2u o; o.x = pk2(v.x, v.y); o.y = pk2(v.z, v.w); *(v2u*)(HIN + ((size_t)(cc * 8 + h) * 2 + dir) * 8192 + e) = o;
                v = v * dc[k] + st[k]; }
        } else {
            const size_t i2 = it - N_SMP;
            const int e = (int)(i2 & 2047) * 4, dir = (int)(i2 >> 11) & 1, h = (int)(i2 >> 12) & 7, s = (int)(i2 >> 15);
            const int ca = dir == 0 ? 2 * s : 2 * s + 1, cb = dir == 0 ? 2 * s + 1 : 2 * s;
            const f32x4 sa = ld_bf4(ST + ((size_t)(ca * 8 + h) * 2 + dir) * 8192 + e), sb_ = ld_bf4(ST + ((size_t)(cb * 8 + h) * 2 + dir) * 8192 + e);
            const float db = DEC[(cb * 8 + h) * 2 + dir];
            *(f32x4*)(AOUT + OUT_SSD + ((size_t)((s * 2 + ei) * 2 + dir) * 8 + h) * 8192 + e) = sa * db + sb_;
        }
    }
}

__device__ __forceinline__ void ssd_out_item(const Frame& F, int ei, int c, int th) {
    F.relane();
    const bf16* PROJ = WSP(bf16, WS_PROJ); bf16* YMIX = WSP(bf16, WS_YMIX);
    const bf16* CC = WSP(bf16, WS_CC); const bf16* CBM = WSP(bf16, WS_CBM); const bf16* XCT = WSP(bf16, WS_XCT); const bf16* HIN = WSP(bf16, WS_HIN); const bf16* ST = WSP(bf16, WS_ST);
    const int t0 = c * 128;
    float* dtl = (float*)(F.lds + S2_DT); float* cml = (float*)(F.lds + S2_CUM); float* ssqx = (float*)(F.lds + S2_SSQ);
    const int r = F.lane & 15, q = F.lane >> 4, w = F.wave, it = w & 3, g = w >> 2;
    const int irow = 64 * th + 16 * it + r;
    const bool hzero[2] = {c < 64 && (c & 1) == 0, c < 64 && (c & 1) == 1};
    __syncthreads();
    ssd_tables(F, ei, t0, dtl, cml);
    v2u cbp[8]; bf16x8 cf[4];
    {
        const bf16* cbr = CBM + ((size_t)(c * 2 + g) * 128 + irow) * 128 + 4 * q;
#pragma unroll
        for (int jt = 0; jt < 8; ++jt) cbp[jt] = *(const v2u*)(cbr + 16 * jt);
#pragma unroll
        for (int kn = 0; kn < 4; ++kn) cf[kn] = *(const bf16x8*)(CC + (size_t)(t0 + irow) * 256 + g * 128 + 32 * kn + 8 * q);
    }
    float ssq = 0.f;
    v4u pre[12];
    const int goff = (F.tid >> 4) * 128 + (F.tid & 15) * 8, loff = ((F.tid >> 4) * LDT + (F.tid & 15) * 8) * 2;
#define E2_SRC(m_, hh_) ((m_) < 2 ? XCT + (size_t)(c * 8 + 4 * (m_) + (hh_)) * 8192 : \
        (c < 64 ? ST + ((size_t)((((m_) - 2) & 1) == 0 ? c - 1 : c + 1) * 8 + 4 * (((m_) - 2) >> 1) + (hh_)) * 16384 + (((m_) - 2) & 1) * 8192 \
                : HIN + ((size_t)c * 8 + 4 * (((m_) - 2) >> 1) + (hh_)) * 16384 + (((m_) - 2) & 1) * 8192))
#define E2_FETCH(hh_) do { _Pragma("unroll") for (int m = 0; m < 6; ++m) { if (m >= 2 && hzero[(m - 2) & 1]) continue; const bf16* sp = E2_SRC(m, hh_) + goff; \
            pre[2 * m] = *(const v4u*)sp; pre[2 * m + 1] = *(const v4u*)(sp + 32 * 128); } } while (0)
    E2_FETCH(0);
#pragma unroll 1
    for (int hh = 0; hh < 4; ++hh) {
        __syncthreads();
#pragma unroll
        for (int m = 0; m < 6; ++m) { if (m >= 2 && hzero[(m - 2) & 1]) continue;
            unsigned char* dp = F.lds + (m < 2 ? S2_XT + m * TILE64 : S2_H + (m - 2) * TILE64) + loff;
            *(v4u*)dp = pre[2 * m]; *(v4u*)(dp + 32 * LDT * 2) = pre[2 * m + 1]; }
        __syncthreads();
        if (hh < 3) E2_FETCH(hh + 1);
        v2u zr4[4];
#pragma unroll
        for (int pt = 0; pt < 4; ++pt) zr4[pt] = *(const v2u*)(PROJ + (size_t)(t0 + irow) * EVEN_NP + 1024 + (4 * g + hh) * 64 + 16 * pt + 4 * q);
        const int h = 4 * g + hh;
        const bf16* XT = (const bf16*)(F.lds + S2_XT + g * TILE64);
        f32x4 yacc[4];
#pragma unroll
        for (int pt = 0; pt < 4; ++pt) yacc[pt] = (f32x4){0.f, 0.f, 0.f, 0.f};
        const float* dt0 = dtl + h * 128; const float* cm0 = cml + h * 128; const float* dt1 = dtl + (8 + h) * 128; const float* cm1 = cml + (8 + h) * 128;
        const float ci0 = cm0[irow], ci1 = cm1[irow];
#pragma unroll
        for (int ks = 0; ks < 4; ++ks) {
            float sl0[8], sl1[8];
#pragma unroll
            for (int hf = 0; hf < 2; ++hf) {
                const int j0 = 32 * ks + 16 * hf + 4 * q; const v2u cw = cbp[2 * ks + hf];
                const f32x4 c0v = *(const f32x4*)(cm0 + j0), d0v = *(const f32x4*)(dt0 + j0), c1v = *(const f32x4*)(cm1 + j0), d1v = *(const f32x4*)(dt1 + j0);
                const float cbv[4] = {bflo(cw.x), bfhi(cw.x), bflo(cw.y), bfhi(cw.y)};
#pragma unroll
                for (int e = 0; e < 4; ++e) { const int j = j0 + e;
                    const float e0 = __expf(ci0 - c0v[e]) * d0v[e] * cbv[e], e1 = __expf(ci1 - c1v[e]) * d1v[e] * cbv[e];
                    sl0[4 * hf + e] = (j <= irow) ? e0 : 0.f; sl1[4 * hf + e] = (j >= irow) ? e1 : 0.f; }
            }
            const bf16x8 sf0 = __builtin_bit_cast(bf16x8, pack8(sl0)), sf1 = __builtin_bit_cast(bf16x8, pack8(sl1));
#pragma unroll
            for (int pt = 0; pt < 4; ++pt) { const unsigned char* xr = (const unsigned char*)XT + ((16 * pt + r) * LDT + 32 * ks + 4 * q) * 2;
                const bf16x8 xf = ld_frag8x2(xr, xr + 32);
                yacc[pt] = MFMA16(xf, sf0, yacc[pt]); yacc[pt] = MFMA16(xf, sf1, yacc[pt]); }
        }
#pragma unroll
        for (int dir = 0; dir < 2; ++dir) {
            if (hzero[dir]) continue;
            const unsigned char* Hl = F.lds + S2_H + (g * 2 + dir) * TILE64;
            const float ei_ = __expf(dir == 0 ? ci0 : ci1);
#pragma unroll
            for (int pt = 0; pt < 4; ++pt) { f32x4 t = {0.f, 0.f, 0.f, 0.f};
#pragma unroll
                for (int kn = 0; kn < 4; ++kn) t = MFMA16(ld_frag16(Hl + ((16 * pt + r) * LDT + 32 * kn + 8 * q) * 2), cf[kn], t);
                yacc[pt] += t * ei_; }
        }
        const float dsk = AIN(I_DSK)[ei * 16 + h] + AIN(I_DSK)[ei * 16 + 8 + h];
#pragma unroll
        for (int pt = 0; pt < 4; ++pt) {
            const int p0 = 16 * pt + 4 * q;
            const v2u zr = zr4[pt];
            const float z0 = bflo(zr.x), z1 = bfhi(zr.x), z2 = bflo(zr.y), z3 = bfhi(zr.y);
            float y0 = yacc[pt][0] + dsk * bf1(XT[(p0 + 0) * LDT + irow]), y1 = yacc[pt][1] + dsk * bf1(XT[(p0 + 1) * LDT + irow]),
                  y2 = yacc[pt][2] + dsk * bf1(XT[(p0 + 2) * LDT + irow]), y3 = yacc[pt][3] + dsk * bf1(XT[(p0 + 3) * LDT + irow]);
            y0 *= siluf_(z0); y1 *= siluf_(z1); y2 *= siluf_(z2); y3 *= siluf_(z3);
            ssq += (y0 * y0 + y1 * y1) + (y2 * y2 + y3 * y3);
            v2u o; o.x = pk2(y0, y1); o.y = pk2(y2, y3);
            *(v2u*)(YMIX + (size_t)(t0 + irow) * D + 512 + h * 64 + p0) = o;
        }
    }
#undef E2_FETCH
#undef E2_SRC
    ssq += xlane<16>(ssq); ssq = sum_x32(ssq);
    if (q == 0) ssqx[w * 16 + r] = ssq;
    __syncthreads();
    ssq += ssqx[(w ^ 4) * 16 + r];
    const float rstd = frsq(ssq * (1.f / 512.f) + EPS);
    const float* go = AIN(I_GSO) + ei * 512;
#pragma unroll 1
    for (int hh = 0; hh < 4; ++hh)
#pragma unroll
        for (int pt = 0; pt < 4; ++pt) {
            const int col = (4 * g + hh) * 64 + 16 * pt + 4 * q;
            v2u* p = (v2u*)(YMIX + (size_t)(t0 + irow) * D + 512 + col); const v2u v = *p; const f32x4 gg = *(const f32x4*)(go + col);
            v2u o; o.x = pk2(bflo(v.x) * rstd * gg.x, bfhi(v.x) * rstd * gg.y); o.y = pk2(bflo(v.y) * rstd * gg.z, bfhi(v.y) * rstd * gg.w);
            *p = o;
        }
}

__device__ __forceinline__ void even_phase1(const Frame& F, int ei) {
    if (F.G >= 256) {
        if (F.bid < 160) ssd_state_item(F, ei, F.bid >> 1, F.bid & 1);
        else for (int it = F.bid - 160; it < 192; it += F.G - 160) gmlp_item(F, ei, it >> 2, it & 3);
        return;
    }
    for (int it = F.bid; it < 160 + 320; it += F.G) {
        if (it < 160) ssd_state_item(F, ei, it >> 1, it & 1);
        else gmlp_item(F, ei, (it - 160) >> 2, (it - 160) & 3);
    }
}
__device__ __forceinline__ void even_phase2(const Frame& F, int ei) {
    if (F.G >= 256) {
        if (F.bid < 160) ssd_out_item(F, ei, F.bid >> 1, F.bid & 1);
        else for (int it = 192 + F.bid - 160; it < 320; it += F.G - 160) gmlp_item(F, ei, it >> 2, it & 3);
        return;
    }
    for (int it = F.bid; it < 160; it += F.G) ssd_out_item(F, ei, it >> 1, it & 1);
}
constexpr int CV_T = 43, CV_W = CV_T + 30, CV_ITEMS = 32 * 6 + 2 * 24;
__device__ __forceinline__ void conv_item(const Frame& F, int oi, int item) {
    F.relane();
    const bf16* PROJ = WSP(bf16, WS_PROJ); bf16* YMIX = WSP(bf16, WS_YMIX);
    int sbeg, slen, tile; if (item < 192) { sbeg = (item / 6) * 256; slen = 256; tile = item % 6; } else { const int i2 = item - 192; sbeg = TCTX + (i2 / 24) * 1024; slen = 1024; tile = i2 % 24; }
    const int send = sbeg + slen, t0 = sbeg + tile * CV_T, nt = (slen - tile * CV_T) < CV_T ? (slen - tile * CV_T) : CV_T;
    float* Dl = (float*)F.lds;
    const int c = F.tid;
    float glu[CV_W];
#pragma unroll
    for (int w0 = 0; w0 < CV_W; w0 += 8) {
        bf16 av[8], gv[8];
#pragma unroll
        for (int i = 0; i < 8; ++i) if (w0 + i < CV_W) { int t = t0 - 15 + w0 + i; t = t < sbeg ? sbeg : (t >= send ? send - 1 : t);
            av[i] = PROJ[(size_t)t * ODD_NP + 672 + c]; gv[i] = PROJ[(size_t)t * ODD_NP + 1184 + c]; }
#pragma unroll
        for (int i = 0; i < 8; ++i) if (w0 + i < CV_W) { const int t = t0 - 15 + w0 + i; const float v = bf1(av[i]) * sigmoidf_(bf1(gv[i])); glu[w0 + i] = (t >= sbeg && t < send) ? v : 0.f; }
    }
    float wk[31];
#pragma unroll
    for (int k = 0; k < 31; ++k) wk[k] = AIN(I_WDW)[((size_t)oi * 31 + k) * 512 + c];
    const float bd = AIN(I_BDW)[oi * 512 + c];
    __syncthreads();
#pragma unroll
    for (int tt = 0; tt < CV_T; ++tt) { float s = bd;
#pragma unroll
        for (int k = 0; k < 31; ++k) s += wk[k] * glu[tt + k];
        Dl[tt * 512 + c] = s; }
    __syncthreads();
    const float* gl = AIN(I_GLN) + oi * 512; const float* bl = AIN(I_BLN) + oi * 512;
    const f32x4 g0 = *(const f32x4*)(gl + 8 * F.lane), g1 = *(const f32x4*)(gl + 8 * F.lane + 4), b0 = *(const f32x4*)(bl + 8 * F.lane), b1 = *(const f32x4*)(bl + 8 * F.lane + 4);
#pragma unroll 1
    for (int tt = F.wave; tt < nt; tt += NWAVES) {
        const f32x4 v0 = *(const f32x4*)(Dl + tt * 512 + 8 * F.lane), v1 = *(const f32x4*)(Dl + tt * 512 + 8 * F.lane + 4);
        float s = (v0.x + v0.y) + (v0.z + v0.w) + (v1.x + v1.y) + (v1.z + v1.w);
        const float mean = wave_sum(s) * (1.f / 512.f);
        const f32x4 d0 = v0 - mean, d1 = v1 - mean;
        float s2 = (d0.x * d0.x + d0.y * d0.y) + (d0.z * d0.z + d0.w * d0.w) + (d1.x * d1.x + d1.y * d1.y) + (d1.z * d1.z + d1.w * d1.w);
        const float rstd = frsq(wave_sum(s2) * (1.f / 512.f) + EPS);
        float o[8];
#pragma unroll
        for (int i = 0; i < 4; ++i) { o[i] = siluf_(d0[i] * rstd * g0[i] + b0[i]); o[4 + i] = siluf_(d1[i] * rstd * g1[i] + b1[i]); }
        *(v4u*)(YMIX + (size_t)(t0 + tt) * D + 512 + 8 * F.lane) = pack8(o);
    }
}
__device__ __forceinline__ void odd_rows(const Frame& F, int oi) {
    F.relane();
    const bf16* PROJ = WSP(bf16, WS_PROJ);
    bf16* QA = WSP(bf16, WS_QA); bf16* CKVA = WSP(bf16, WS_CKVA); bf16* KR = WSP(bf16, WS_KR); const float* ROPE = WSP(float, WS_ROPE);
    const int gw = F.bid * NWAVES + F.wave, NGW = F.G * NWAVES, lane = F.lane;
    for (int row = T + gw; row < TP; row += NGW) {
        const int b = (row - T) >> 8, j = (row - T) & 255;
        const f32x4 v = *(const f32x4*)(AIN(I_CCKV) + ((size_t)(b * 2 + oi) * 256 + j) * 256 + 4 * lane);
        v2u o; o.x = pk2(v.x, v.y); o.y = pk2(v.z, v.w); *(v2u*)(CKVA + (size_t)row * 256 + 4 * lane) = o;
        if (lane < 32) KR[(size_t)row * 32 + lane] = (bf16)f2bf1(AIN(I_CKR)[((size_t)(b * 2 + oi) * 256 + j) * 32 + lane]);
    }
    const f32x4 gkv = *(const f32x4*)(AIN(I_GCKV) + oi * 256 + 4 * lane);
    float gq[6];
#pragma unroll
    for (int k = 0; k < 3; ++k) { gq[2 * k] = AIN(I_GCQ)[oi * 384 + 128 * k + 2 * lane]; gq[2 * k + 1] = AIN(I_GCQ)[oi * 384 + 128 * k + 2 * lane + 1]; }
    unsigned qw[3], nqw[3]; v2u kw, nkw; bf16 krw, nkrw;
    int row = gw;
    if (row < T) { const bf16* pr = PROJ + (size_t)row * ODD_NP;
#pragma unroll
        for (int k = 0; k < 3; ++k) nqw[k] = *(const unsigned*)(pr + 128 * k + 2 * lane);
        nkw = *(const v2u*)(pr + 384 + 4 * lane); nkrw = pr[640 + (lane & 31)]; }
#pragma unroll 1
    for (; row < T; row += NGW) {
#pragma unroll
        for (int k = 0; k < 3; ++k) qw[k] = nqw[k];
        kw = nkw; krw = nkrw;
        if (row + NGW < T) { const bf16* pr = PROJ + (size_t)(row + NGW) * ODD_NP;
#pragma unroll
            for (int k = 0; k < 3; ++k) nqw[k] = *(const unsigned*)(pr + 128 * k + 2 * lane);
            nkw = *(const v2u*)(pr + 384 + 4 * lane); nkrw = pr[640 + (lane & 31)]; }
        float qv[6]; float s = 0.f;
#pragma unroll
        for (int k = 0; k < 3; ++k) { qv[2 * k] = bflo(qw[k]); qv[2 * k + 1] = bfhi(qw[k]); s += qv[2 * k] * qv[2 * k] + qv[2 * k + 1] * qv[2 * k + 1]; }
        f32x4 kv = {bflo(kw.x), bfhi(kw.x), bflo(kw.y), bfhi(kw.y)};
        float s2 = (kv.x * kv.x + kv.y * kv.y) + (kv.z * kv.z + kv.w * kv.w);
        s += xlane<1>(s); s2 += xlane<1>(s2); s += xlane<2>(s); s2 += xlane<2>(s2); s += xlane<4>(s); s2 += xlane<4>(s2); s += xlane<8>(s); s2 += xlane<8>(s2); s += xlane<16>(s); s2 += xlane<16>(s2);
        s = sum_x32(s); s2 = sum_x32(s2);
        const float rq = frsq(s * (1.f / 384.f) + EPS), rk = frsq(s2 * (1.f / 256.f) + EPS);
#pragma unroll
        for (int k = 0; k < 3; ++k) *(unsigned*)(QA + (size_t)row * 384 + 128 * k + 2 * lane) = pk2(qv[2 * k] * rq * gq[2 * k], qv[2 * k + 1] * rq * gq[2 * k + 1]);
        kv = kv * rk * gkv;
        { v2u o; o.x = pk2(kv.x, kv.y); o.y = pk2(kv.z, kv.w); *(v2u*)(CKVA + (size_t)row * 256 + 4 * lane) = o; }
        float kr = bf1(krw);
        if (row < TCTX) {
            const int b = row >> 8, pos = row & 255;
            *(f32x4*)(AOUT + OUT_CKV + ((size_t)(b * 2 + oi) * 256 + pos) * 256 + 4 * lane) = kv;
            if (lane < 32) AOUT[OUT_KR + ((size_t)(b * 2 + oi) * 256 + pos) * 32 + lane] = kr;
        } else {
            const int pos = (row - TCTX) & 1023, e = lane & 31, ax = e >> 4, half = (e >> 3) & 1, f = e & 7;
            const float other = xlane<8>(kr);
            const float cs = ROPE[((pos * 2 + ax) * 8 + f) * 2], sn = ROPE[((pos * 2 + ax) * 8 + f) * 2 + 1];
            kr = half == 0 ? (kr * cs - other * sn) : (other * sn + kr * cs);
        }
        if (lane < 32) KR[(size_t)row * 32 + lane] = (bf16)f2bf1(kr);
    }
}
__device__ __forceinline__ void odd_phase1(const Frame& F, int oi) {
    for (int it = F.bid; it < CV_ITEMS; it += F.G) conv_item(F, oi, it);
    odd_rows(F, oi);
}

constexpr int AT_KROW = 208, AT_VROW = 272, AT_KBYTES = 128 * AT_KROW, AT_BUF = 45056;
struct AttnPre { v4u k[3]; v4u v[2]; };
__device__ __forceinline__ void attn_load_tile(const Frame& F, int h, int krow0, AttnPre& P) {
    const bf16* KN = WSP(bf16, WS_KN); const bf16* KR = WSP(bf16, WS_KR); const bf16* VT = WSP(bf16, WS_VT);
#pragma unroll
    for (int i = 0; i < 3; ++i) { const int e = F.tid + NTHR * i, key = e / 12, c = e % 12; const size_t kr = (size_t)(krow0 + key);
        P.k[i] = c < 8 ? *(const v4u*)(KN + kr * 512 + h * 64 + c * 8) : *(const v4u*)(KR + kr * 32 + (c - 8) * 8); }
#pragma unroll
    for (int i = 0; i < 2; ++i) { const int e = F.tid + NTHR * i, row = e >> 4, c = e & 15;
        P.v[i] = *(const v4u*)(VT + (size_t)(h * 64 + row) * TP + krow0 + c * 8); }
}
__device__ __forceinline__ void attn_store_tile(const Frame& F, unsigned char* buf, const AttnPre& P) {
#pragma unroll
    for (int i = 0; i < 3; ++i) { const int e = F.tid + NTHR * i, key = e / 12, c = e % 12; *(v4u*)(buf + key * AT_KROW + c * 16) = P.k[i]; }
#pragma unroll
    for (int i = 0; i < 2; ++i) { const int e = F.tid + NTHR * i, row = e >> 4, c = e & 15; *(v4u*)(buf + AT_KBYTES + row * AT_VROW + c * 16) = P.v[i]; }
}
__device__ __forceinline__ int attn_tile_row(bool is_smp, int sb, int i) {
    if (!is_smp) return sb * 256 + 128 * i;
    return i < 2 ? T + sb * 256 + 128 * i : TCTX + sb * 1024 + 128 * (i - 2);
}
__device__ __forceinline__ void attn_item(const Frame& F, int q0, int h, bool is_smp, int spos0, int sb) {
    F.relane();
    const bf16* Q = WSP(bf16, WS_Q); bf16* YMIX = WSP(bf16, WS_YMIX); const float* ROPE = WSP(float, WS_ROPE);
    const int r = F.lane & 15, g = F.lane >> 4, w = F.wave;
    const int tq = q0 + 16 * w + r;
    const int ntile = is_smp ? 10 : 2;
    AttnPre P;
    attn_load_tile(F, h, attn_tile_row(is_smp, sb, 0), P);
    bf16x8 qf[3];
#pragma unroll
    for (int ks = 0; ks < 3; ++ks) qf[ks] = *(const bf16x8*)(Q + (size_t)tq * 768 + h * 96 + 32 * ks + 8 * g);
    if (is_smp) {
        float x[8], o[8]; unpack8(__builtin_bit_cast(v4u, qf[2]), x);
        const int pos = spos0 + 16 * w + r, ax = g >> 1, half = g & 1;
        const float* rp = ROPE + ((size_t)(pos * 2 + ax) * 8) * 2;
#pragma unroll
        for (int j = 0; j < 8; ++j) { const float other = xlane<16>(x[j]); const float cs = rp[2 * j], sn = rp[2 * j + 1];
            o[j] = half == 0 ? (x[j] * cs - other * sn) : (other * sn + x[j] * cs); }
        qf[2] = __builtin_bit_cast(bf16x8, pack8(o));
    }
    const float csc = 0.10206207261596577f * 1.4426950408889634f;
    float m = -1e30f, l = 0.f;
    f32x4 oacc[4];
#pragma unroll
    for (int dt = 0; dt < 4; ++dt) oacc[dt] = (f32x4){0.f, 0.f, 0.f, 0.f};
    __syncthreads();
    attn_store_tile(F, F.lds, P);
    AttnPre P2;
    if (ntile > 1) attn_load_tile(F, h, attn_tile_row(is_smp, sb, 1), P);
    __syncthreads();
#define ATTN_COMPUTE(buf) do { \
        f32x4 sacc[8]; \
        _Pragma("unroll") \
        for (int st = 0; st < 8; ++st) { \
            const unsigned char* kp = buf + (16 * st + r) * AT_KROW + 16 * g; \
            f32x4 a = {0.f, 0.f, 0.f, 0.f}; \
            a = MFMA16(ld_frag16(kp), qf[0], a); a = MFMA16(ld_frag16(kp + 64), qf[1], a); a = MFMA16(ld_frag16(kp + 128), qf[2], a); \
            sacc[st] = a; \
        } \
        float mx = -1e30f; \
        _Pragma("unroll") \
        for (int st = 0; st < 8; ++st) mx = fmaxf(fmaxf(fmaxf(sacc[st][0], sacc[st][1]), fmaxf(sacc[st][2], sacc[st][3])), mx); \
        mx = fmaxf(mx, xlane<16>(mx)); mx = max_x32(mx); \
        const float mn = fmaxf(m, mx), alpha = __builtin_amdgcn_exp2f((m - mn) * csc); m = mn; \
        float ps = 0.f; float p[32]; \
        _Pragma("unroll") \
        for (int st = 0; st < 8; ++st) \
            _Pragma("unroll") \
            for (int j = 0; j < 4; ++j) { const float e = __builtin_amdgcn_exp2f((sacc[st][j] - mn) * csc); p[4 * st + j] = e; ps += e; } \
        l = l * alpha + ps; \
        _Pragma("unroll") \
        for (int dt = 0; dt < 4; ++dt) oacc[dt] *= alpha; \
        _Pragma("unroll") \
        for (int ks2 = 0; ks2 < 4; ++ks2) { \
            const bf16x8 pf = __builtin_bit_cast(bf16x8, pack8(p + 8 * ks2)); \
            _Pragma("unroll") \
            for (int dt = 0; dt < 4; ++dt) { \
                const unsigned char* vp = buf + AT_KBYTES + (16 * dt + r) * AT_VROW + (32 * ks2 + 4 * g) * 2; \
                oacc[dt] = MFMA16(ld_frag8x2(vp, vp + 32), pf, oacc[dt]); \
            } \
        } } while (0)
#pragma unroll 1
    for (int ti = 0; ti < ntile; ti += 2) {
        if (ti + 2 < ntile) attn_load_tile(F, h, attn_tile_row(is_smp, sb, ti + 2), P2);
        { const unsigned char* buf = F.lds; ATTN_COMPUTE(buf); }
        if (ti + 1 < ntile) attn_store_tile(F, F.lds + AT_BUF, P);
        __syncthreads();
        if (ti + 1 >= ntile) break;
        if (ti + 3 < ntile) attn_load_tile(F, h, attn_tile_row(is_smp, sb, ti + 3), P);
        { const unsigned char* buf = F.lds + AT_BUF; ATTN_COMPUTE(buf); }
        if (ti + 2 < ntile) attn_store_tile(F, F.lds, P2);
        __syncthreads();
    }
#undef ATTN_COMPUTE
    l += xlane<16>(l); l = sum_x32(l);
    const float inv = 1.0f / l;
#pragma unroll
    for (int dt = 0; dt < 4; ++dt) { v2u o; o.x = pk2(oacc[dt][0] * inv, oacc[dt][1] * inv); o.y = pk2(oacc[dt][2] * inv, oacc[dt][3] * inv);
        *(v2u*)(YMIX + (size_t)tq * D + h * 64 + 16 * dt + 4 * g) = o; }
}
__device__ __forceinline__ void odd_phase3(const Frame& F) {
    if (F.G >= 256) {
        if (F.bid < 128) {
            const int bh = F.bid & 15, qt = F.bid >> 4, b = bh >> 3, h = bh & 7;
            attn_item(F, TCTX + b * 1024 + qt * 128, h, true, qt * 128, b);
        } else {
            for (int p = F.bid - 128; p < 256; p += F.G - 128) { const int s = p >> 3, h = p & 7;
                attn_item(F, s * 256, h, false, 0, s); attn_item(F, s * 256 + 128, h, false, 0, s); }
        }
        return;
    }
    for (int it = F.bid; it < 640; it += F.G) {
        if (it < 128) { const int b = it >> 6, h = (it >> 3) & 7, qt = it & 7; attn_item(F, TCTX + b * 1024 + qt * 128, h, true, qt * 128, b); }
        else { const int i2 = it - 128, s = i2 >> 4, h = (i2 >> 1) & 7, qt = i2 & 1; attn_item(F, s * 256 + qt * 128, h, false, 0, s); }
    }
}
constexpr int PH_PER_LAYER = 9, PH_L0 = 2, N_PHASES = PH_L0 + 4 * PH_PER_LAYER + 1;
#ifndef MK_ONE_LAUNCH
#define MK_ONE_LAUNCH 1
#endif
#ifndef PROBE_REP
#define PROBE_REP 1
#define PROBE_SLOT -2
#endif

__global__ void __launch_bounds__(NTHR, 2) fwd_kernel(Args args) {
    extern __shared__ __attribute__((aligned(16))) unsigned char lds[];
    Frame F; F.lds = lds; F.tid = threadIdx.x; F.lane = F.tid & 63; F.wave = __builtin_amdgcn_readfirstlane(F.tid >> 6); F.bid = blockIdx.x; F.G = gridDim.x;
    const int wave_id = F.wave;
    { CArgsP ap = (CArgsP)__builtin_amdgcn_kernarg_segment_ptr(); asm volatile("" : "+s"(ap)); F.a = ap; F.ws = (GAS unsigned char*)ap->ws; }
    LAS unsigned char* ldsl = (LAS unsigned char*)lds;
    for (int u = F.tid; u < (LDS_BYTES - LDSCTL_OFF) / 4; u += NTHR) ((LAS unsigned*)(ldsl + LDSCTL_OFF))[u] = 0u;
    __syncthreads();
    XcdBarrier bar; bar.bar = (unsigned*)(GAS unsigned*)(F.ws + WS_CTL) + 1024; bar.x = 0; bar.st = nullptr;
    const bool multi = (args.ph_hi - args.ph_lo) > 1;
    if (multi) bar = xcd_barrier_post((unsigned*)(GAS unsigned*)(F.ws + WS_CTL) + 1024, (volatile LAS unsigned*)(ldsl + MISC_OFF) + 8);

#define FRESH_F() do { int wv_ = wave_id; asm volatile("" : "+s"(wv_)); int ln_; asm volatile("v_mbcnt_lo_u32_b32 %0, -1, 0\n\tv_mbcnt_hi_u32_b32 %0, -1, %0" : "=v"(ln_)); F.tid = wv_ * 64 + ln_; F.lane = ln_; F.wave = wv_; } while (0)
    int rep = 0;
    for (int ph = args.ph_lo; ph < args.ph_hi; ) {
        { CArgsP ap = (CArgsP)__builtin_amdgcn_kernarg_segment_ptr(); asm volatile("" : "+s"(ap)); F.a = ap; F.ws = (GAS unsigned char*)ap->ws;
          int bid_ = blockIdx.x; asm volatile("" : "+s"(bid_)); F.bid = bid_; }
        if (ph == 0) { FRESH_F(); p0_phase(F); }
        else if (ph == 1) { FRESH_F(); p1_copy_phase(F); norm0_phase(F); }
        else if (ph == N_PHASES - 1) { FRESH_F(); final_phase(F); }
        else {
            const int l = (ph - PH_L0) / PH_PER_LAYER, s = (ph - PH_L0) % PH_PER_LAYER, hi = l >> 1; const bool odd = l & 1;
            if (s == 0 || s == 7) {
                FRESH_F();
                const int f = s == 0 ? 0 : 1;
                pg8::Gemm g{(const bf16*)(const GAS bf16*)(F.ws + WS_XA), (const bf16*)(const GAS bf16*)(F.ws + WS_WGU + (size_t)(l * 2 + f) * SZ_WGU), T, 2 * DFF, D, D, D};
                pg8::StaticOrder S; S.init(T, 2 * DFF, F.G, F.bid);
                EpiSwiglu E{F.ws, (int)(((l * 3) + (f == 0 ? 0 : 2)) * 3 * BIAS_MS), (l == 0 && f == 0) ? 16 : 1};
                pg8::gemm_phase<EpiSwiglu, pg8::StaticOrder, true>(ldsl, F.tid, g, S, E);
                FRESH_F();
                { const int nfull = (40 * 22) % F.G, nbg = F.G - nfull, bgi = F.bid - nfull;
                  if (bgi >= 0 && rep == 0) {
#ifdef PROBE_BG
                    for (int pb = 0; pb < PROBE_BG - 1; ++pb) { background_work(F, l, f, bgi, nbg); FRESH_F(); }
#endif
                    background_work(F, l, f, bgi, nbg); } }
            } else if (s == 1 || s == 8 || s == 6) {
                FRESH_F();
                const int f = s == 1 ? 0 : 1;
                const bool mix = s == 6, lastg = (s == 8 && l == 3);
                const bf16* gA = mix ? (const bf16*)(const GAS bf16*)(F.ws + WS_YMIX) : (const bf16*)(const GAS bf16*)(F.ws + WS_H);
                const bf16* gB = mix ? (const bf16*)(const GAS bf16*)(F.ws + (odd ? WS_WOO : WS_WOE) + (size_t)hi * SZ_WO) : (const bf16*)(const GAS bf16*)(F.ws + WS_WD + (size_t)(l * 2 + f) * SZ_WD);
                const int gK = mix ? D : DFF;
                const int gate_off = l * 3 * NMODV + (mix ? 5 : (f == 0 ? 2 : 8)) * 1024;
                const float coef = rep ? 0.f : (mix ? 1.0f : 0.5f);
                const int nl = (s == 8) ? l + 1 : l, ni = mix ? 2 : (f == 0 ? 1 : 0), sci = mix ? 7 : (f == 0 ? 4 : 1);
                const float* gn = AIN(I_GNORM) + (size_t)((lastg ? 0 : nl) * 3 + ni) * D;
                const int scn_off = (lastg ? 0 : nl) * 3 * NMODV + sci * 1024;
                pg8::Gemm g{gA, gB, T, D, gK, gK, gK};
                EpiResid160 E{F.ws, gn, gate_off, scn_off, coef};
                pg8::StaticOrder S; S.init(T, D, F.G, F.bid, 160);
                pg8::gemm_phase<EpiResid160, pg8::StaticOrder, true, 1>(ldsl, F.tid, g, S, E);
                FRESH_F();
                if (s == 8 && l < 3 && rep == 0) bias_reduce(F, l + 1, 1, F.bid, F.G);
            } else if (s == 2 || (s == 4 && odd)) {
                const int ng = s == 2 ? 1 : 3;
                for (int gi = 0; gi < ng; ++gi) {
                    FRESH_F();
                    const bool inproj = s == 2;
                    const int kind = inproj ? 0 : 1 + gi;
                    const size_t offA = kind == 0 ? WS_XA : (kind == 1 ? WS_QA : (kind == 2 ? WS_CKVA : WS_WKV + (size_t)hi * SZ_WKV + (size_t)512 * 256 * 2));
                    const size_t offB = kind == 0 ? (odd ? WS_WIO + (size_t)hi * SZ_WIO : WS_WIE + (size_t)hi * SZ_WIE) : (kind == 1 ? WS_WUQ + (size_t)hi * SZ_WUQ : (kind == 2 ? WS_WKV + (size_t)hi * SZ_WKV : WS_CKVA));
                    const size_t offO = kind == 0 ? WS_PROJ : (kind == 1 ? WS_Q : (kind == 2 ? WS_KN : WS_VT));
                    const int gM = kind == 3 ? 512 : (kind == 2 ? TP : T);
                    const int gN = kind == 0 ? (odd ? ODD_NP : EVEN_NP) : (kind == 1 ? 768 : (kind == 2 ? 512 : TP));
                    const int gK = kind == 0 ? D : (kind == 1 ? 384 : 256);
                    const int ldc = kind == 3 ? TP : gN;
                    const int off = kind == 2 ? 136 : (kind == 3 ? 52 : 0);
                    pg8::Gemm g{(const bf16*)(const GAS bf16*)(F.ws + offA), (const bf16*)(const GAS bf16*)(F.ws + offB), gM, gN, gK, gK, gK};
                    EpiStore E{F.ws, (unsigned)offO, ldc, inproj ? (int)((l * 3 + 1) * 3 * BIAS_MS) : -1};
                    pg8::StaticOrder S; S.init(gM, gN, F.G, (F.bid + off) % F.G);
                    pg8::gemm_phase<EpiStore, pg8::StaticOrder, true>(ldsl, F.tid, g, S, E);
                }
            } else if (s == 3) { if (!odd) { FRESH_F(); even_phase1(F, hi); } else { FRESH_F(); odd_phase1(F, hi); } }
            else if (s == 4) { FRESH_F(); ssd_scan_phase(F, hi); }
            else if (s == 5) { if (odd) { FRESH_F(); odd_phase3(F); } else { FRESH_F(); even_phase2(F, hi); } }
        }
        {
            const int slot = ph < PH_L0 ? 100 + ph : (ph == N_PHASES - 1 ? 102 : ((ph - PH_L0) % PH_PER_LAYER) + 20 * (((ph - PH_L0) / PH_PER_LAYER) & 1));
            const int reps = ((PROBE_SLOT == 200 && slot < 100) || slot == PROBE_SLOT || (PROBE_SLOT < 20 && slot == PROBE_SLOT + 20 && (PROBE_SLOT < 2 || PROBE_SLOT > 5))) ? PROBE_REP : 1;
            if (++rep >= reps) { rep = 0; ++ph; }
            if (ph < args.ph_hi) xcd_barrier(bar);
#if defined(PROBE_BAR)
            if (ph < args.ph_hi) { for (int pb_ = 1; pb_ < PROBE_BAR; ++pb_) xcd_barrier(bar); }
#endif
        }
    }
}

extern "C" void kernel_launch(void* const* d_in, const int* in_sizes, int n_in, void* d_out, int out_size, void* d_ws, size_t ws_size, hipStream_t stream) {
    static int grid = 0;
    if (grid == 0) {
        if (n_in != 34 || (size_t)out_size != OUT_END || ws_size < WS_END) { fprintf(stderr, "kernel_launch: unexpected problem: n_in %d out %d ws %zu (need %zu)\n", n_in, out_size, ws_size, (size_t)WS_END); grid = -1; return; }
        int dev = 0, cus = 0, per_cu = 0;
        if (hipGetDevice(&dev) != hipSuccess || hipDeviceGetAttribute(&cus, hipDeviceAttributeMultiprocessorCount, dev) != hipSuccess) { grid = -1; return; }
        if (hipFuncSetAttribute((const void*)fwd_kernel, hipFuncAttributeMaxDynamicSharedMemorySize, LDS_BYTES) != hipSuccess) { fprintf(stderr, "kernel_launch: hipFuncSetAttribute failed\n"); grid = -1; return; }
        if (hipOccupancyMaxActiveBlocksPerMultiprocessor(&per_cu, (const void*)fwd_kernel, NTHR, LDS_BYTES) != hipSuccess || per_cu < 1) { fprintf(stderr, "kernel_launch: occupancy query says %d blocks per CU\n", per_cu); per_cu = 1; }
        (void)hipGetLastError();
        grid = cus;
        if (grid < 256) fprintf(stderr, "kernel_launch: %d CUs (tuned for 256)\n", grid);
    }
    if (grid < 0) return;
    (void)hipMemsetAsync((char*)d_ws + WS_CTL, 0, CTL_ZERO_BYTES, stream);
    Args a{};
    for (int i = 0; i < 34; ++i) a.in[i] = (const float*)d_in[i];
    a.out = (float*)d_out; a.ws = (unsigned char*)d_ws;
#if MK_ONE_LAUNCH
    a.ph_lo = 0; a.ph_hi = N_PHASES; a.li = 0;
    hipLaunchKernelGGL(fwd_kernel, dim3(grid), dim3(NTHR), LDS_BYTES, stream, a);
#else
    int li = 0;
    for (int ph = 0; ph < N_PHASES; ++ph) {
        a.ph_lo = ph; a.ph_hi = ph + 1; a.li = li++;
        hipLaunchKernelGGL(fwd_kernel, dim3(grid), dim3(NTHR), LDS_BYTES, stream, a);
    }
#endif
}
```

Measured before the change: 2.385 ms.

## Run FFN GEMMs in FP8 with scaled MFMA and switch staging to buffer loads

The SwiGLU gate/up and down-projection GEMMs now run on FP8 operands through the scaled 16x16x128 f8f6f4 MFMA, except the first layer's first FFN. The SwiGLU epilogue writes its hidden activations as FP8 with a fixed scale, and later epilogues undo the scales. All tile staging moves from global_load_lds to buffer_load_lds with 32-bit offsets. The change also reshuffles background work and SSD context-state finalisation into phases that had idle blocks, and alters one scheduling offset. The aim is to halve the GEMM operand bytes and double MFMA throughput, at the cost of FP8 accuracy and fixed-scale saturation risk.

```diff
diff --git a/kernel.hip b/kernel.hip
--- a/kernel.hip
+++ b/kernel.hip
@@ -23,6 +23,9 @@
 __host__ __device__ __forceinline__ void stage_rc(int b, int& R, int& C) { const int st = b / 1024, sb = b % 1024, swz = sb ^ (((sb >> 9) & 1) << 5); R = (st >> 1) * 16 + swz / 64; C = (st & 1) * 32 + (swz % 64) / 2; }
 __host__ __device__ __forceinline__ int perm32(int rho) { const int n = rho >> 4, i = rho & 15; return 8 * (i >> 2) + 4 * n + (i & 3); }
 
+typedef int i32x4 __attribute__((ext_vector_type(4)));
+typedef int i32x8 __attribute__((ext_vector_type(8)));
+__device__ __forceinline__ i32x8 cat8(bf16x8 lo, bf16x8 hi) { return __builtin_shufflevector(__builtin_bit_cast(i32x4, lo), __builtin_bit_cast(i32x4, hi), 0, 1, 2, 3, 4, 5, 6, 7); }
 struct Unit { int pm, pn; };
 struct Gemm { const bf16_t* A; const bf16_t* Bt; int M, N, K, lda, ldb; };
 
@@ -41,7 +44,7 @@
 
 __device__ __forceinline__ unsigned cvt_pk_bf16(float lo, float hi) { unsigned r; asm volatile("v_cvt_pk_bf16_f32 %0, %1, %2" : "=v"(r) : "v"(lo), "v"(hi)); return r; }
 
-template <class Epi, class Sched, bool ALIGN_EPI, int MH1 = 4>
+template <class Epi, class Sched, bool ALIGN_EPI, int MH1 = 4, bool FP8 = false>
 __device__ __forceinline__ void gemm_phase(PG8_LAS unsigned char* lds, const int tid, const Gemm g, const Sched& S, const Epi& E) {
     const int wid = __builtin_amdgcn_readfirstlane(tid >> 6), lane = tid & 63, wr = wid >> 2, wc = wid & 3, fr = lane & 15, fq = lane >> 4;
     static_assert(MH1 == 4 || MH1 == 1, "row tile");
@@ -52,22 +55,31 @@
     for (int i = 0; i < 2; ++i) { int R, C; stage_rc(tid * 16 + i * 8192, R, C); const int Rb = Epi::PERM ? ((R & ~31) + perm32(R & 31)) : R;
         voffA[i] = (unsigned)(R * g.lda + C) * 2u; voffB[i] = (unsigned)(Rb * g.ldb + C) * 2u;
         int R1, C1; stage_rc(wid * 256 + (lane & 15) * 16 + i * 2048, R1, C1); voffA1[i] = (unsigned)(R1 * g.lda + C1) * 2u; }
-    const size_t kstep = (size_t)(BK * 2);
-    const size_t hstepA = (size_t)HALF * g.lda * 2, hstepB = (size_t)HALF * g.ldb * 2;
-    const size_t tstepA = (size_t)BMR * g.lda * 2, tstepB = 2 * hstepB;
+    const unsigned kstep = (unsigned)(BK * 2);
+    const unsigned hstepA = (unsigned)HALF * g.lda * 2, hstepB = (unsigned)HALF * g.ldb * 2;
+    const unsigned tstepA = (unsigned)BMR * g.lda * 2, tstepB = 2 * hstepB;
+    const __amdgpu_buffer_rsrc_t rsA = __builtin_amdgcn_make_buffer_rsrc((void*)g.A, 0, 0x7ffffff0, 0x00020000), rsB = __builtin_amdgcn_make_buffer_rsrc((void*)g.Bt, 0, 0x7ffffff0, 0x00020000);
     const unsigned ldsw = (unsigned)wid * 1024u, ldsw1 = (unsigned)wid * 256u;
+    const unsigned r64A = 64u * g.lda * 2, r64B = 64u * g.ldb * 2, r16A = 16u * g.lda * 2;
     const int aoff = lds_byte(wr * 64 + fr, fq * 8), boff = lds_byte(wc * 32 + fr, fq * 8), aoff1 = lds_byte(wr * 16 + fr, fq * 8);
+    int boffh = boff + 65536; asm volatile("" : "+v"(boffh));
 #define PG8_SA(b, h) (((b) * 2 + (h)) * HTB)
 #define PG8_SB(b, h) ((4 + (b) * 2 + (h)) * HTB)
 #define PG8_STAGE(bufoff, gbase, voff) do { _Pragma("unroll") for (int _i = 0; _i < 2; ++_i) \
-        __builtin_amdgcn_global_load_lds((const unsigned*)((const char*)(gbase) + (voff)[_i]), (PG8_LAS unsigned*)(lds + (bufoff) + ldsw + _i * 8192), 16, 0, (&(voff)[0] == &voffB[0]) ? PG8_AUXB : PG8_AUXA); } while (0)
-#define PG8_LDA_(dst, b, h) do { _Pragma("unroll") for (int m = 0; m < 4; ++m) _Pragma("unroll") for (int k = 0; k < 2; ++k) dst[m][k] = *(const PG8_LAS bf16x8*)(lds + PG8_SA(b, h) + aoff + m * 2048 + k * 1024); } while (0)
-#define PG8_LDA(dst, b, h) do { if constexpr (R160 && (h) == 1) { _Pragma("unroll") for (int k = 0; k < 2; ++k) dst[0][k] = *(const PG8_LAS bf16x8*)(lds + PG8_SA(b, 1) + aoff1 + k * 1024); } else PG8_LDA_(dst, b, h); } while (0)
+        __builtin_amdgcn_raw_ptr_buffer_load_lds((&(voff)[0] == &voffB[0]) ? rsB : rsA, (PG8_LAS void*)(lds + (bufoff) + ldsw + _i * 8192), 16, (int)(voff)[0], (int)((gbase) + _i * ((&(voff)[0] == &voffB[0]) ? r64B : r64A)), 0, 0); } while (0)
+#define PG8_RD16(addr) (*(const PG8_LAS i32x4*)(lds + (addr)))
+#define PG8_LDA_(dst, b, h) do { _Pragma("unroll") for (int m = 0; m < 4; ++m) { if constexpr (FP8) dst##8[m] = __builtin_shufflevector(PG8_RD16(PG8_SA(b, h) + aoff + m * 2048), PG8_RD16(PG8_SA(b, h) + aoff + m * 2048 + 1024), 0, 1, 2, 3, 4, 5, 6, 7); \
+        else { _Pragma("unroll") for (int k = 0; k < 2; ++k) dst[m][k] = *(const PG8_LAS bf16x8*)(lds + PG8_SA(b, h) + aoff + m * 2048 + k * 1024); } } } while (0)
+#define PG8_LDA(dst, b, h) do { if constexpr (R160 && (h) == 1) { if constexpr (FP8) dst##8[0] = __builtin_shufflevector(PG8_RD16(PG8_SA(b, 1) + aoff1), PG8_RD16(PG8_SA(b, 1) + aoff1 + 1024), 0, 1, 2, 3, 4, 5, 6, 7); \
+        else { _Pragma("unroll") for (int k = 0; k < 2; ++k) dst[0][k] = *(const PG8_LAS bf16x8*)(lds + PG8_SA(b, 1) + aoff1 + k * 1024); } } else PG8_LDA_(dst, b, h); } while (0)
 #define PG8_STAGE_A1(bufoff, gbase) do { if constexpr (R160) { if (lane < 16) { _Pragma("unroll") for (int _i = 0; _i < 2; ++_i) \
-        __builtin_amdgcn_global_load_lds((const unsigned*)((const char*)(gbase) + voffA1[_i]), (PG8_LAS unsigned*)(lds + (bufoff) + ldsw1 + _i * 2048), 16, 0, 0); } } else PG8_STAGE(bufoff, gbase, voffA); } while (0)
-#define PG8_LDB(dst, b, h) do { _Pragma("unroll") for (int n = 0; n < 2; ++n) _Pragma("unroll") for (int k = 0; k < 2; ++k) dst[n][k] = *(const PG8_LAS bf16x8*)(lds + PG8_SB(b, h) + boff + n * 2048 + k * 1024); } while (0)
-#define PG8_MMA(ai, bj, At, Bt) do { __builtin_amdgcn_s_setprio(1); _Pragma("unroll") for (int m = 0; m < ((R160 && (ai) == 1) ? 1 : 4); ++m) _Pragma("unroll") for (int n = 0; n < 2; ++n) _Pragma("unroll") for (int k = 0; k < 2; ++k) \
-        acc[ai][bj][m][n] = __builtin_amdgcn_mfma_f32_16x16x32_bf16(Bt[n][k], At[m][k], acc[ai][bj][m][n], 0, 0, 0); __builtin_amdgcn_s_setprio(0); } while (0)
+        __builtin_amdgcn_raw_ptr_buffer_load_lds(rsA, (PG8_LAS void*)(lds + (bufoff) + ldsw1 + _i * 2048), 16, (int)voffA1[0], (int)((gbase) + _i * r16A), 0, 0); } } else PG8_STAGE(bufoff, gbase, voffA); } while (0)
+#define PG8_LDB(dst, b, h) do { _Pragma("unroll") for (int n = 0; n < 2; ++n) { if constexpr (FP8) dst##8[n] = __builtin_shufflevector(PG8_RD16(boffh + (PG8_SB(b, h) - 65536 + n * 2048)), PG8_RD16(boffh + (PG8_SB(b, h) - 65536 + n * 2048 + 1024)), 0, 1, 2, 3, 4, 5, 6, 7); \
+        else { _Pragma("unroll") for (int k = 0; k < 2; ++k) dst[n][k] = *(const PG8_LAS bf16x8*)(lds + boffh + (PG8_SB(b, h) - 65536 + n * 2048 + k * 1024)); } } } while (0)
+#define PG8_MMA(ai, bj, At, Bt) do { __builtin_amdgcn_s_setprio(1); _Pragma("unroll") for (int m = 0; m < ((R160 && (ai) == 1) ? 1 : 4); ++m) _Pragma("unroll") for (int n = 0; n < 2; ++n) { \
+        if constexpr (FP8) { acc[ai][bj][m][n] = __builtin_amdgcn_mfma_scale_f32_16x16x128_f8f6f4(Bt##8[n], At##8[m], acc[ai][bj][m][n], 0, 0, 0, 0x7f7f7f7f, 0, 0x7f7f7f7f); } \
+        else { _Pragma("unroll") for (int k = 0; k < 2; ++k) acc[ai][bj][m][n] = __builtin_amdgcn_mfma_f32_16x16x32_bf16(Bt[n][k], At[m][k], acc[ai][bj][m][n], 0, 0, 0); } } \
+        __builtin_amdgcn_s_setprio(0); } while (0)
 #define PG8_WAIT_V(n) asm volatile("s_waitcnt vmcnt(" #n ")" ::: "memory")
 #define PG8_WAIT_L(n) asm volatile("s_waitcnt lgkmcnt(" #n ")" ::: "memory")
 #define PG8_BAR __builtin_amdgcn_s_barrier()
@@ -84,7 +96,8 @@
 #pragma unroll
                 for (int n = 0; n < 2; ++n) acc[a][b][m][n] = (f32x4){0.f, 0.f, 0.f, 0.f};
     bf16x8 At[4][2], B0[2][2], B1[2][2];
-    const char* cA = (const char*)g.A + (size_t)cur.pm * tstepA; const char* cB = (const char*)g.Bt + (size_t)cur.pn * tstepB;
+    i32x8 At8[4], B08[2], B18[2];
+    unsigned cA = (unsigned)cur.pm * tstepA, cB = (unsigned)cur.pn * tstepB;
     S.a_ready(cur);
     E.prefetch_sync(cur, tid, lds, 0); E.prefetch_dma(cur, wid, lane, lds, 0);
     typename Epi::Pre pre;
@@ -105,12 +118,13 @@
 #endif
     for (;;) {
         const bool has_next = S.next(ui + 1, nxt);
-        const char* nA = has_next ? (const char*)g.A + (size_t)nxt.pm * tstepA : cA; const char* nB = has_next ? (const char*)g.Bt + (size_t)nxt.pn * tstepB : cB;
+        const unsigned nA = has_next ? (unsigned)nxt.pm * tstepA : cA, nB = has_next ? (unsigned)nxt.pn * tstepB : cB;
+#pragma unroll 1
         for (int t = 0; t < nt; t += 2) {
             const bool last = (t == nt - 2);
-            const char* a1 = cA + (size_t)(t + 1) * kstep;
-            const char* a2 = last ? nA : cA + (size_t)(t + 2) * kstep; const char* b2 = last ? nB : cB + (size_t)(t + 2) * kstep;
-            const char* a3 = a2 + kstep; const char* b3 = b2 + kstep;
+            const unsigned a1 = cA + (unsigned)(t + 1) * kstep;
+            const unsigned a2 = last ? nA : cA + (unsigned)(t + 2) * kstep, b2 = last ? nB : cB + (unsigned)(t + 2) * kstep;
+            const unsigned a3 = a2 + kstep, b3 = b2 + kstep;
             if (last && has_next) { S.a_ready(nxt); E.prefetch_dma(nxt, wid, lane, lds, (ui + 1) & 1); }
 #if GEMM_SP2
             PG8_LDB(B0, 0, 0); PG8_LDB(B1, 0, 1); PG8_SCHED; PG8_LDA(At, 0, 0); PG8_STAGE_A1(PG8_SA(1, 1), a1 + hstepA);
@@ -141,7 +155,8 @@
 #endif
         }
         if constexpr (ALIGN_EPI) { if (wr == 0) PG8_BAR; }
-        if constexpr (R160) E(acc, cur, wr, wc, fr, fq, lds, pre); else E(acc, cur, wr, wc, fr, fq, lds, ui & 1);
+        int fr_ = fr, fq_ = fq; asm volatile("" : "+v"(fr_), "+v"(fq_));
+        if constexpr (R160) E(acc, cur, wr, wc, fr_, fq_, lds, pre); else E(acc, cur, wr, wc, fr_, fq_, lds, ui & 1);
 #if defined(PROBE_EPI)
         if constexpr ((Epi::KIND & PROBE_EPI) != 0) { for (int er_ = 1; er_ < PROBE_EPI_REP; ++er_) { if constexpr (R160) E(acc, cur, wr, wc, fr, fq, lds, pre); else E(acc, cur, wr, wc, fr, fq, lds, ui & 1); } }
 #endif
@@ -167,6 +182,7 @@
 #undef PG8_STAGE
 #undef PG8_LDA
 #undef PG8_LDA_
+#undef PG8_RD16
 #undef PG8_STAGE_A1
 #undef PG8_LDB
 #undef PG8_MMA
@@ -242,6 +258,7 @@
 typedef unsigned v2u __attribute__((ext_vector_type(2)));
 typedef float f32x4 __attribute__((ext_vector_type(4)));
 typedef short bf16x8 __attribute__((ext_vector_type(8)));
+#define Z4() ({ float z_; asm volatile("v_mov_b32 %0, 0" : "=v"(z_)); (f32x4){z_, z_, z_, z_}; })
 typedef GAS unsigned gu32;
 #define RLX_AGENT __ATOMIC_RELAXED, __HIP_MEMORY_SCOPE_AGENT
 __device__ __forceinline__ unsigned f2bf(float f) { unsigned u = __builtin_bit_cast(unsigned, f); return (u + 0x7fffu + ((u >> 16) & 1u)) >> 16; }
@@ -332,11 +349,17 @@
 typedef const __attribute__((address_space(4))) Args* CArgsP;
 enum { I_XP = 0, I_XS, I_SSD, I_CCKV, I_CKR, I_C, I_CCTX, I_WMOD, I_BMOD, I_GNORM, I_WGU, I_WDN, I_WIE, I_WOE, I_WSP, I_BSP, I_GV, I_WCS, I_BCS, I_DTB, I_ALOG, I_DSK, I_GSO,
        I_WIO, I_WOO, I_GCQ, I_WUQ, I_GCKV, I_WUKV, I_WDW, I_BDW, I_GLN, I_BLN, I_GFIN };
+constexpr int G1F8_L = 1;
+constexpr float H8_SCALE = 4.0f, WD8_SCALE = 256.0f, XA8_SCALE = 4.0f, WGU8_SCALE = 256.0f;
+__device__ __forceinline__ unsigned pk4_fp8(float a, float b, float c, float d, float sc) {
+    a = __builtin_amdgcn_fmed3f(a * sc, -448.f, 448.f); b = __builtin_amdgcn_fmed3f(b * sc, -448.f, 448.f); c = __builtin_amdgcn_fmed3f(c * sc, -448.f, 448.f); d = __builtin_amdgcn_fmed3f(d * sc, -448.f, 448.f);
+    int r = __builtin_amdgcn_cvt_pk_fp8_f32(a, b, 0, false); r = __builtin_amdgcn_cvt_pk_fp8_f32(c, d, r, true); return (unsigned)r; }
 using pg8::Unit;
 constexpr int EP_PART = RING_BYTES, EP_S = RING_BYTES + 4096, EP_B = RING_BYTES + 4096 + 8192;
 __device__ __forceinline__ void epi_prefetch_dma(GAS unsigned char* ws, int bias_off, const Unit& u, int wid, int lane, PG8_LAS unsigned char* ldsl, int par) {
-    if (wid < 4) __builtin_amdgcn_global_load_lds((const GAS unsigned*)(ws + WS_SSQ + ((size_t)(u.pm * 256 + 64 * wid + lane) * 4) * 4), (PG8_LAS unsigned*)(ldsl + EP_S + par * 4096 + wid * 1024), 16, 0, 0);
-    else if (wid == 4) __builtin_amdgcn_global_load_lds((const GAS unsigned*)(ws + WS_BIASF + ((size_t)bias_off / 16 + (size_t)modrow_of_tile(u.pm) * BIAS_LD + u.pn * 256 + 4 * lane) * 4), (PG8_LAS unsigned*)(ldsl + EP_B + par * 1024), 16, 0, 0);
+    const __amdgpu_buffer_rsrc_t rs = __builtin_amdgcn_make_buffer_rsrc((void*)ws, 0, 0x7ffffff0, 0x00020000);
+    if (wid < 4) __builtin_amdgcn_raw_ptr_buffer_load_lds(rs, (PG8_LAS void*)(ldsl + EP_S + par * 4096 + wid * 1024), 16, lane * 16, (int)(WS_SSQ + (size_t)(u.pm * 256 + 64 * wid) * 16), 0, 0);
+    else if (wid == 4) __builtin_amdgcn_raw_ptr_buffer_load_lds(rs, (PG8_LAS void*)(ldsl + EP_B + par * 1024), 16, lane * 16, (int)(WS_BIASF + ((size_t)bias_off / 16 + (size_t)modrow_of_tile(u.pm) * BIAS_LD + u.pn * 256) * 4), 0, 0);
 }
 __device__ __forceinline__ void epi_prefetch_sync16(GAS unsigned char* ws, int bias_off, const Unit& u, int tid, PG8_LAS unsigned char* ldsl, int par) {
     if (tid < 256) *(PG8_LAS pg8::f32x4*)(ldsl + EP_S + par * 4096 + tid * 16) = *(const GAS pg8::f32x4*)(ws + WS_SSQ + ((size_t)(u.pm * 256 + tid) * 4) * 4);
@@ -348,11 +371,11 @@
 __device__ __forceinline__ float epi_row_rstd(const PG8_LAS unsigned char* ldsl, int par, int rl) { const pg8::f32x4 s = *(const PG8_LAS pg8::f32x4*)(ldsl + EP_S + par * 4096 + rl * 16); return frsq(((s[0] + s[1]) + (s[2] + s[3])) * (1.f / D) + EPS); }
 struct EpiSwiglu {
     static constexpr bool PERM = true; static constexpr int KIND = 1; struct Pre {};
-    GAS unsigned char* ws; int bias_off, nparts;
+    GAS unsigned char* ws; int bias_off, nparts; float inv_scale = 1.0f;
     __device__ __forceinline__ void prefetch_dma(const Unit& u, int wid, int lane, PG8_LAS unsigned char* ldsl, int par) const { if (nparts == 1) epi_prefetch_dma(ws, bias_off, u, wid, lane, ldsl, par); }
     __device__ __forceinline__ void prefetch_sync(const Unit& u, int tid, PG8_LAS unsigned char* ldsl, int par) const { if (nparts != 1) epi_prefetch_sync16(ws, bias_off, u, tid, ldsl, par); }
     __device__ __forceinline__ void operator()(const pg8::f32x4 (&acc)[2][2][4][2], const Unit& u, int wr, int wc, int fr, int fq, PG8_LAS unsigned char* ldsl, int par) const {
-        bf16* H = (bf16*)(GAS bf16*)(ws + WS_H);
+        unsigned char* H = (unsigned char*)(GAS unsigned char*)(ws + WS_H);
         const PG8_LAS float* bb = (const PG8_LAS float*)(ldsl + EP_B) + par * 256 + wc * 32 + 8 * fq;
         const int row0 = u.pm * 256 + wr * 64 + fr, col0 = u.pn * 128 + wc * 32 + 8 * fq;
         const pg8::f32x4 bg0 = *(const PG8_LAS pg8::f32x4*)bb, bg1 = *(const PG8_LAS pg8::f32x4*)(bb + 4), bu0 = *(const PG8_LAS pg8::f32x4*)(bb + 128), bu1 = *(const PG8_LAS pg8::f32x4*)(bb + 132);
@@ -361,8 +384,8 @@
 #pragma unroll
             for (int m = 0; m < 4; ++m) {
                 const int rl = ai * 128 + wr * 64 + m * 16 + fr;
-                const float rs = epi_row_rstd(ldsl, par, rl);
-                bf16* rowp = H + (size_t)(u.pm * 256 + rl) * DFF + col0;
+                const float rs = epi_row_rstd(ldsl, par, rl) * inv_scale;
+                unsigned char* rowp = H + (size_t)(u.pm * 256 + rl) * DFF + col0;
                 const pg8::f32x4 g0 = acc[ai][0][m][0] * rs + bg0, g1 = acc[ai][0][m][1] * rs + bg1, u0 = acc[ai][1][m][0] * rs + bu0, u1 = acc[ai][1][m][1] * rs + bu1;
                 float gg[8], uu[8], e[8], o[8];
 #pragma unroll
@@ -373,8 +396,8 @@
                 for (int j = 0; j < 8; ++j) e[j] = __builtin_amdgcn_rcpf(1.0f + e[j]);
 #pragma unroll
                 for (int j = 0; j < 8; ++j) o[j] = (gg[j] * uu[j]) * e[j];
-                pg8::u32x4 w; w.x = pg8::cvt_pk_bf16(o[0], o[1]); w.y = pg8::cvt_pk_bf16(o[2], o[3]); w.z = pg8::cvt_pk_bf16(o[4], o[5]); w.w = pg8::cvt_pk_bf16(o[6], o[7]);
-                *(pg8::u32x4*)rowp = w;
+                pg8::u32x2 w; w.x = pk4_fp8(o[0], o[1], o[2], o[3], H8_SCALE); w.y = pk4_fp8(o[4], o[5], o[6], o[7], H8_SCALE);
+                *(pg8::u32x2*)rowp = w;
             }
         (void)row0;
     }
@@ -430,9 +453,9 @@
         if (t < 256) SSQ[(size_t)(u.pm * 256 + t) * 4 + u.pn] = (part[t] + part[256 + t]) + (part[512 + t] + part[768 + t]);
     }
 };
-struct EpiResid160 {
+template <bool PREX, bool XA8 = false> struct EpiResid160T {
     static constexpr bool PERM = true; static constexpr int KIND = 4;
-    GAS unsigned char* ws; const float* gn; int gate_off, scn_off; float coef;
+    GAS unsigned char* ws; const float* gn; int gate_off, scn_off; float coef; bool xa8rt = false;
     struct Pre { pg8::u32x4 xo[2][5]; };
     __device__ __forceinline__ void prefetch_dma(const Unit&, int, int, PG8_LAS unsigned char*, int) const {}
     __device__ __forceinline__ void prefetch_sync(const Unit&, int, PG8_LAS unsigned char*, int) const {}
@@ -446,6 +469,7 @@
         }
     }
     __device__ __forceinline__ void pre_x(Pre& pre, const Unit& u, int wr, int wc, int fr, int fq) const {
+        if constexpr (!PREX) return;
         const bf16* X = (const bf16*)(const GAS bf16*)(ws + WS_X);
         const int rowbase = u.pm * 160, col0 = u.pn * 256 + wc * 32 + 8 * fq;
 #pragma unroll
@@ -470,13 +494,17 @@
             const pg8::f32x4 gvA0 = *(const PG8_LAS pg8::f32x4*)(V + cl) * coef, gvA1 = *(const PG8_LAS pg8::f32x4*)(V + cl + 4) * coef, gvB0 = *(const PG8_LAS pg8::f32x4*)(V + 768 + cl) * coef, gvB1 = *(const PG8_LAS pg8::f32x4*)(V + 768 + cl + 4) * coef;
             const pg8::f32x4 gcA0 = gn0 * (*(const PG8_LAS pg8::f32x4*)(V + 256 + cl) + 1.0f), gcA1 = gn1 * (*(const PG8_LAS pg8::f32x4*)(V + 256 + cl + 4) + 1.0f);
             const pg8::f32x4 gcB0 = gn0 * (*(const PG8_LAS pg8::f32x4*)(V + 1024 + cl) + 1.0f), gcB1 = gn1 * (*(const PG8_LAS pg8::f32x4*)(V + 1024 + cl + 4) + 1.0f);
+            pg8::u32x4 xo5[5];
+#pragma unroll
+            for (int i = 0; i < 5; ++i) { const int rl = i < 4 ? wr * 64 + i * 16 + fr : 128 + wr * 16 + fr;
+                if constexpr (PREX) xo5[i] = pre.xo[bj][i]; else xo5[i] = *(const pg8::u32x4*)(X + (size_t)(rowbase + rl) * D + co); }
 #pragma unroll
             for (int i = 0; i < 5; ++i) {
                 const int rb = i < 4 ? wr * 64 + i * 16 : 128 + wr * 16;
                 const bool hb = rowbase + rb >= bnd;
                 const pg8::f32x4 gv0 = hb ? gvB0 : gvA0, gv1 = hb ? gvB1 : gvA1, gc0 = hb ? gcB0 : gcA0, gc1 = hb ? gcB1 : gcA1;
                 const size_t off = (size_t)(rowbase + rb + fr) * D + co;
-                const pg8::u32x4 xw = pre.xo[bj][i];
+                const pg8::u32x4 xw = xo5[i];
                 const pg8::f32x4 c0 = i < 4 ? acc[0][bj][i & 3][0] : acc[1][bj][0][0], c1 = i < 4 ? acc[0][bj][i & 3][1] : acc[1][bj][0][1];
                 const pg8::f32x4 x0 = {bflo(xw.x), bfhi(xw.x), bflo(xw.y), bfhi(xw.y)}, x1 = {bflo(xw.z), bfhi(xw.z), bflo(xw.w), bfhi(xw.w)};
                 const pg8::f32x4 n0 = x0 + gv0 * c0, n1 = x1 + gv1 * c1;
@@ -484,8 +512,9 @@
                 pg8::u32x4 w; w.x = pg8::cvt_pk_bf16(n0[0], n0[1]); w.y = pg8::cvt_pk_bf16(n0[2], n0[3]); w.z = pg8::cvt_pk_bf16(n1[0], n1[1]); w.w = pg8::cvt_pk_bf16(n1[2], n1[3]);
                 *(pg8::u32x4*)(X + off) = w;
                 const pg8::f32x4 a0 = n0 * gc0, a1 = n1 * gc1;
-                pg8::u32x4 v; v.x = pg8::cvt_pk_bf16(a0[0], a0[1]); v.y = pg8::cvt_pk_bf16(a0[2], a0[3]); v.z = pg8::cvt_pk_bf16(a1[0], a1[1]); v.w = pg8::cvt_pk_bf16(a1[2], a1[3]);
-                *(pg8::u32x4*)(XA + off) = v;
+                if (XA8 || (!PREX && xa8rt)) { pg8::u32x2 v8; v8.x = pk4_fp8(a0[0], a0[1], a0[2], a0[3], XA8_SCALE); v8.y = pk4_fp8(a1[0], a1[1], a1[2], a1[3], XA8_SCALE); *(pg8::u32x2*)((unsigned char*)XA + off) = v8; }
+                else { pg8::u32x4 v; v.x = pg8::cvt_pk_bf16(a0[0], a0[1]); v.y = pg8::cvt_pk_bf16(a0[2], a0[3]); v.z = pg8::cvt_pk_bf16(a1[0], a1[1]); v.w = pg8::cvt_pk_bf16(a1[2], a1[3]);
+                    *(pg8::u32x4*)(XA + off) = v; }
             }
         }
 #pragma unroll
@@ -496,6 +525,9 @@
         if (t < 160) SSQ[(size_t)(rowbase + t) * 4 + u.pn] = (part[t] + part[160 + t]) + (part[320 + t] + part[480 + t]);
     }
 };
+typedef EpiResid160T<true> EpiResid160;
+typedef EpiResid160T<true, true> EpiResid160X8;
+typedef EpiResid160T<false> EpiResid160L;
 struct EpiStore {
     static constexpr bool PERM = true; static constexpr int KIND = 2; struct Pre {};
     GAS unsigned char* ws; unsigned o_off; int ldc; int bias_off;
@@ -538,7 +570,7 @@
 #define AIN(i) ((const float*)(const GAS float*)F.a->in[i])
 #define AOUT ((float*)(GAS float*)F.a->out)
 
-struct ConvD { const float* W; bf16* WT; const float* shift; float* bias_out; int N, ldt, k0, n0, dst; };
+struct ConvD { const float* W; bf16* WT; const float* shift; float* bias_out; int N, ldt, k0, n0, dst; float f8 = 0.f; };
 __device__ __forceinline__ void conv_load(const ConvD& d, int lane, f32x4 (&v)[8]) {
     const int n4 = (lane & 7) * 4; const bool ok4 = d.n0 + n4 < d.N;
 #pragma unroll
@@ -558,15 +590,23 @@
     const int c = lane & 7;
 #pragma unroll
     for (int j = 0; j < 4; ++j) { const int nn = (lane >> 3) + 8 * j; const float* s = scr + (8 * c) * 33 + nn;
-        v4u o; o.x = pk2(s[0 * 33], s[1 * 33]); o.y = pk2(s[2 * 33], s[3 * 33]); o.z = pk2(s[4 * 33], s[5 * 33]); o.w = pk2(s[6 * 33], s[7 * 33]);
-        *(v4u*)(d.WT + (size_t)(d.dst + nn) * d.ldt + d.k0 + 8 * c) = o; }
+        if (d.f8 != 0.f) { v2u o; o.x = pk4_fp8(s[0 * 33], s[1 * 33], s[2 * 33], s[3 * 33], d.f8); o.y = pk4_fp8(s[4 * 33], s[5 * 33], s[6 * 33], s[7 * 33], d.f8);
+            *(v2u*)((unsigned char*)d.WT + (size_t)(d.dst + nn) * d.ldt + d.k0 + 8 * c) = o; }
+        else { v4u o; o.x = pk2(s[0 * 33], s[1 * 33]); o.y = pk2(s[2 * 33], s[3 * 33]); o.z = pk2(s[4 * 33], s[5 * 33]); o.w = pk2(s[6 * 33], s[7 * 33]);
+            *(v4u*)(d.WT + (size_t)(d.dst + nn) * d.ldt + d.k0 + 8 * c) = o; } }
     if (d.bias_out) {
-        const int kh = lane >> 5, nl = lane & 31; float a0 = 0.f, a1 = 0.f, a2 = 0.f;
-#pragma unroll 8
-        for (int i = 0; i < 32; ++i) { const int kk = kh * 32 + i; const float wv = scr[kk * 33 + nl];
-            a0 += wv * scr[64 * 33 + kk]; a1 += wv * scr[64 * 33 + 64 + kk]; a2 += wv * scr[64 * 33 + 128 + kk]; }
-        a0 = sum_x32(a0); a1 = sum_x32(a1); a2 = sum_x32(a2);
-        if (lane < 32) { float* bo = d.bias_out + (size_t)(d.k0 >> 6) * BIAS_LD + d.dst + nl; bo[0] = a0; bo[BIAS_MS] = a1; bo[2 * BIAS_MS] = a2; }
+        const int kq = lane >> 3;
+        f32x4 pb[3];
+#pragma unroll
+        for (int m = 0; m < 3; ++m) { pb[m] = (f32x4){0.f, 0.f, 0.f, 0.f};
+#pragma unroll
+            for (int i = 0; i < 8; ++i) pb[m] += v[i] * scr[64 * 33 + m * 64 + 8 * i + kq]; }
+#pragma unroll
+        for (int m = 0; m < 3; ++m)
+#pragma unroll
+            for (int j = 0; j < 4; ++j) { float s = pb[m][j]; s += xlane<8>(s); s += xlane<16>(s); s = sum_x32(s); pb[m][j] = s; }
+        if (lane < 8) { float* bo = d.bias_out + (size_t)(d.k0 >> 6) * BIAS_LD + d.dst + n4;
+            *(f32x4*)bo = pb[0]; *(f32x4*)(bo + BIAS_MS) = pb[1]; *(f32x4*)(bo + 2 * BIAS_MS) = pb[2]; }
     }
     asm volatile("s_waitcnt lgkmcnt(0)" ::: "memory");
 }
@@ -576,7 +616,7 @@
 __device__ __forceinline__ ConvD conv_desc_a(const Frame& F, int l, int it) {
     int r = it; const int hi = l >> 1;
     if (r < 2 * CI_DN) { const int w = l * 2 + r / CI_DN, q = r % CI_DN, kb = q / 32, nb = q % 32;
-        return ConvD{AIN(I_WDN) + (size_t)w * DFF * 1024, WSP(bf16, WS_WD + w * SZ_WD), nullptr, nullptr, 1024, DFF, kb * 64, nb * 32, nb * 32}; } r -= 2 * CI_DN;
+        return ConvD{AIN(I_WDN) + (size_t)w * DFF * 1024, WSP(bf16, WS_WD + w * SZ_WD), nullptr, nullptr, 1024, DFF, kb * 64, nb * 32, nb * 32, WD8_SCALE}; } r -= 2 * CI_DN;
     if (r < CI_OE) { const int kb = r / 32, nb = r % 32;
         if (l & 1) return ConvD{AIN(I_WOO) + (size_t)hi * 1024 * 1024, WSP(bf16, WS_WOO + hi * SZ_WO), nullptr, nullptr, 1024, 1024, kb * 64, nb * 32, nb * 32};
         return ConvD{AIN(I_WOE) + (size_t)hi * 1024 * 1024, WSP(bf16, WS_WOE + hi * SZ_WO), nullptr, nullptr, 1024, 1024, kb * 64, nb * 32, nb * 32}; } r -= CI_OE;
@@ -590,7 +630,9 @@
     int r = it; const int hi = l >> 1; const float* MOD = WSP(float, WS_MOD) + (size_t)l * 3 * NMODV; float* BIAS = WSP(float, WS_BIAS) + (size_t)(l * 3) * 3 * BIAS_MS;
     if (r < 2 * CI_GU) { const int f = r / CI_GU, w = l * 2 + f, q = r % CI_GU, kb = q / 176, nb = q % 176, n0 = nb * 32;
         const int dst = (n0 < DFF) ? ((n0 >> 7) * 256 + (n0 & 127)) : (((n0 - DFF) >> 7) * 256 + 128 + ((n0 - DFF) & 127));
-        return ConvD{AIN(I_WGU) + (size_t)w * 1024 * 5632, WSP(bf16, WS_WGU + w * SZ_WGU), MOD + (f == 0 ? 0 : 6) * 1024 + kb * 64, BIAS + (size_t)(f == 0 ? 0 : 2) * 3 * BIAS_MS, 5632, 1024, kb * 64, n0, dst}; } r -= 2 * CI_GU;
+        ConvD cd{AIN(I_WGU) + (size_t)w * 1024 * 5632, WSP(bf16, WS_WGU + w * SZ_WGU), MOD + (f == 0 ? 0 : 6) * 1024 + kb * 64, BIAS + (size_t)(f == 0 ? 0 : 2) * 3 * BIAS_MS, 5632, 1024, kb * 64, n0, dst};
+        if (f == 1 || l >= G1F8_L) cd.f8 = WGU8_SCALE;
+        return cd; } r -= 2 * CI_GU;
     if (l & 1) { const int kb = r / 56, nb = r % 56;
         return ConvD{AIN(I_WIO) + (size_t)hi * 1024 * 1696, WSP(bf16, WS_WIO + hi * SZ_WIO), MOD + 3 * 1024 + kb * 64, BIAS + (size_t)3 * BIAS_MS, 1696, 1024, kb * 64, nb * 32, nb * 32}; }
     { const int kb = r / 88, nb = r % 88;
@@ -645,13 +687,15 @@
 __device__ __forceinline__ void background_work(const Frame& F, int l, int win, int bgi, int nbg) {
     F.relane();
     if (nbg <= 0) return;
-    if (win == 0) bias_reduce(F, l, 6, bgi, nbg);
+    if (win == 0 && l > 0) bias_reduce(F, l, 6, bgi, nbg);
+    float* scr = (float*)(F.lds + F.wave * 16384);
+    const int gw = bgi * NWAVES + F.wave, NGW = nbg * NWAVES;
+    if (win == 0 && l == 0) conv_run<true>(F, 0, CI_GU, conv_nb(0), gw, NGW, scr);
     if (l >= 3) return;
     const int ln = l + 1;
-    float* scr = (float*)(F.lds + F.wave * 16384);
-    const int gw = bgi * NWAVES + F.wave, NGW = nbg * NWAVES;
     if (win == 0) {
         for (int t = bgi; t < 144; t += nbg) mod_tile<16>(F, ln, t);
+    } else if (win == 2) {
         conv_run<false>(F, ln, 0, conv_na(ln), gw, NGW, scr);
     } else {
         conv_run<true>(F, ln, 0, conv_nb(ln), gw, NGW, scr);
@@ -678,7 +722,7 @@
     F.relane();
     float* scr = (float*)(F.lds + F.wave * 16384);
     const int gw = F.bid * NWAVES + F.wave, NGW = F.G * NWAVES;
-    conv_run<true>(F, 0, 0, conv_nb(0), gw, NGW, scr);
+    conv_run<true>(F, 0, 0, CI_GU, gw, NGW, scr);
 }
 
 __device__ __forceinline__ void norm0_phase(const Frame& F) {
@@ -820,7 +864,7 @@
         for (int ks = 0; ks < 4; ++ks) cf[ks] = ld_frag16((const unsigned char*)Cl + ((16 * w + r) * LDT + 32 * ks + 8 * q) * 2);
         bf16* dst = CBM + ((size_t)(c * 2 + g) * 128 + 16 * w + r) * 128 + 4 * q;
 #pragma unroll
-        for (int jt = 0; jt < 8; ++jt) { f32x4 a = {0.f, 0.f, 0.f, 0.f};
+        for (int jt = 0; jt < 8; ++jt) { f32x4 a = Z4();
 #pragma unroll
             for (int ks = 0; ks < 4; ++ks) a = MFMA16(ld_frag16((const unsigned char*)Bl + ((16 * jt + r) * LDT + 32 * ks + 8 * q) * 2), cf[ks], a);
             v2u o; o.x = pk2(a[0], a[1]); o.y = pk2(a[2], a[3]); *(v2u*)(dst + 16 * jt) = o; }
@@ -844,7 +888,7 @@
         const bf16* XT = XT4 + hh * 64 * LDT;
         f32x4 acc[4];
 #pragma unroll
-        for (int pt = 0; pt < 4; ++pt) acc[pt] = (f32x4){0.f, 0.f, 0.f, 0.f};
+        for (int pt = 0; pt < 4; ++pt) acc[pt] = Z4();
 #pragma unroll
         for (int ks = 0; ks < 4; ++ks) {
             const int j0 = 32 * ks + 8 * q;
@@ -904,7 +948,7 @@
     for (int it = 0; it < 8; ++it) uraw[it] = *(const v2u*)(PROJ + (size_t)(t0 + 16 * it + r) * EVEN_NP + g * 128 + 16 * w + 4 * q);
 #pragma unroll
     for (int it = 0; it < 8; ++it) {
-        f32x4 acc = {0.f, 0.f, 0.f, 0.f};
+        f32x4 acc = Z4();
 #pragma unroll
         for (int ks = 0; ks < 4; ++ks) acc = MFMA16(af[ks], ld_frag16((const unsigned char*)Wl + ((16 * it + r) * LDT + 32 * ks + 8 * q) * 2), acc);
         const int i = 16 * it + r, col = g * 128 + 16 * w + 4 * q; const float b = bs[i];
@@ -919,27 +963,37 @@
     F.relane();
     const bf16* ST = WSP(bf16, WS_ST); const float* DEC = WSP(float, WS_DEC); bf16* HIN = WSP(bf16, WS_HIN);
     const size_t gt = (size_t)F.bid * NTHR + F.tid, NT = (size_t)F.G * NTHR;
-    constexpr size_t N_SMP = (size_t)2 * 8 * 2 * 2048, N_CTX = (size_t)32 * 8 * 2 * 2048;
-    for (size_t it = gt; it < N_SMP + N_CTX; it += NT) {
-        if (it < N_SMP) {
-            const int e = (int)(it & 2047) * 4, dir = (int)(it >> 11) & 1, h = (int)(it >> 12) & 7, b = (int)(it >> 15);
-            const int c0 = 64 + 8 * b;
-            f32x4 st[8]; float dc[8];
-#pragma unroll
-            for (int k = 0; k < 8; ++k) { const int cc = dir == 0 ? c0 + k : c0 + 7 - k; st[k] = ld_bf4(ST + ((size_t)(cc * 8 + h) * 2 + dir) * 8192 + e); dc[k] = DEC[(cc * 8 + h) * 2 + dir]; }
-            f32x4 v = *(const f32x4*)(AIN(I_SSD) + ((size_t)((b * 2 + ei) * 2 + dir) * 8 + h) * 8192 + e);
-#pragma unroll
-            for (int k = 0; k < 8; ++k) { const int cc = dir == 0 ? c0 + k : c0 + 7 - k;
-                v2u o; o.x = pk2(v.x, v.y); o.y = pk2(v.z, v.w); *(v2u*)(HIN + ((size_t)(cc * 8 + h) * 2 + dir) * 8192 + e) = o;
-                v = v * dc[k] + st[k]; }
-        } else {
-            const size_t i2 = it - N_SMP;
-            const int e = (int)(i2 & 2047) * 4, dir = (int)(i2 >> 11) & 1, h = (int)(i2 >> 12) & 7, s = (int)(i2 >> 15);
+    constexpr size_t N_SMP = (size_t)2 * 8 * 2 * 2048;
+    for (size_t it = gt; it < N_SMP; it += NT) {
+        const int e = (int)(it & 2047) * 4, dir = (int)(it >> 11) & 1, h = (int)(it >> 12) & 7, b = (int)(it >> 15);
+        const int c0 = 64 + 8 * b;
+        f32x4 st[8]; float dc[8];
+#pragma unroll
+        for (int k = 0; k < 8; ++k) { const int cc = dir == 0 ? c0 + k : c0 + 7 - k; st[k] = ld_bf4(ST + ((size_t)(cc * 8 + h) * 2 + dir) * 8192 + e); dc[k] = DEC[(cc * 8 + h) * 2 + dir]; }
+        f32x4 v = *(const f32x4*)(AIN(I_SSD) + ((size_t)((b * 2 + ei) * 2 + dir) * 8 + h) * 8192 + e);
+#pragma unroll
+        for (int k = 0; k < 8; ++k) { const int cc = dir == 0 ? c0 + k : c0 + 7 - k;
+            v2u o; o.x = pk2(v.x, v.y); o.y = pk2(v.z, v.w); *(v2u*)(HIN + ((size_t)(cc * 8 + h) * 2 + dir) * 8192 + e) = o;
+            v = v * dc[k] + st[k]; }
+    }
+}
+__device__ __forceinline__ void ssd_ctx_final(const Frame& F, int ei, int bgi, int nbg) {
+    F.relane();
+    const bf16* ST = WSP(bf16, WS_ST); const float* DEC = WSP(float, WS_DEC);
+    constexpr int N_CTX = 32 * 8 * 2 * 2048;
+    const int gt = bgi * NTHR + F.tid, NT = nbg * NTHR;
+    for (int i0 = gt; i0 < N_CTX; i0 += 8 * NT) {
+        f32x4 sa[8], sb_[8]; float db[8];
+#pragma unroll
+        for (int q = 0; q < 8; ++q) { const int i2 = i0 + q * NT; if (i2 < N_CTX) {
+            const int e = (i2 & 2047) * 4, dir = (i2 >> 11) & 1, h = (i2 >> 12) & 7, s = i2 >> 15;
             const int ca = dir == 0 ? 2 * s : 2 * s + 1, cb = dir == 0 ? 2 * s + 1 : 2 * s;
-            const f32x4 sa = ld_bf4(ST + ((size_t)(ca * 8 + h) * 2 + dir) * 8192 + e), sb_ = ld_bf4(ST + ((size_t)(cb * 8 + h) * 2 + dir) * 8192 + e);
-            const float db = DEC[(cb * 8 + h) * 2 + dir];
-            *(f32x4*)(AOUT + OUT_SSD + ((size_t)((s * 2 + ei) * 2 + dir) * 8 + h) * 8192 + e) = sa * db + sb_;
-        }
+            sa[q] = ld_bf4(ST + ((size_t)(ca * 8 + h) * 2 + dir) * 8192 + e); sb_[q] = ld_bf4(ST + ((size_t)(cb * 8 + h) * 2 + dir) * 8192 + e);
+            db[q] = DEC[(cb * 8 + h) * 2 + dir]; } }
+#pragma unroll
+        for (int q = 0; q < 8; ++q) { const int i2 = i0 + q * NT; if (i2 < N_CTX) {
+            const int e = (i2 & 2047) * 4, dir = (i2 >> 11) & 1, h = (i2 >> 12) & 7, s = i2 >> 15;
+            *(f32x4*)(AOUT + OUT_SSD + ((size_t)((s * 2 + ei) * 2 + dir) * 8 + h) * 8192 + e) = sa[q] * db[q] + sb_[q]; } }
     }
 }
 
@@ -987,7 +1041,7 @@
         const bf16* XT = (const bf16*)(F.lds + S2_XT + g * TILE64);
         f32x4 yacc[4];
 #pragma unroll
-        for (int pt = 0; pt < 4; ++pt) yacc[pt] = (f32x4){0.f, 0.f, 0.f, 0.f};
+        for (int pt = 0; pt < 4; ++pt) yacc[pt] = Z4();
         const float* dt0 = dtl + h * 128; const float* cm0 = cml + h * 128; const float* dt1 = dtl + (8 + h) * 128; const float* cm1 = cml + (8 + h) * 128;
         const float ci0 = cm0[irow], ci1 = cm1[irow];
 #pragma unroll
@@ -1015,7 +1069,7 @@
             const unsigned char* Hl = F.lds + S2_H + (g * 2 + dir) * TILE64;
             const float ei_ = __expf(dir == 0 ? ci0 : ci1);
 #pragma unroll
-            for (int pt = 0; pt < 4; ++pt) { f32x4 t = {0.f, 0.f, 0.f, 0.f};
+            for (int pt = 0; pt < 4; ++pt) { f32x4 t = Z4();
 #pragma unroll
                 for (int kn = 0; kn < 4; ++kn) t = MFMA16(ld_frag16(Hl + ((16 * pt + r) * LDT + 32 * kn + 8 * q) * 2), cf[kn], t);
                 yacc[pt] += t * ei_; }
@@ -1067,10 +1121,12 @@
 __device__ __forceinline__ void even_phase2(const Frame& F, int ei) {
     if (F.G >= 256) {
         if (F.bid < 160) ssd_out_item(F, ei, F.bid >> 1, F.bid & 1);
-        else for (int it = 192 + F.bid - 160; it < 320; it += F.G - 160) gmlp_item(F, ei, it >> 2, it & 3);
+        else { for (int it = 192 + F.bid - 160; it < 320; it += F.G - 160) gmlp_item(F, ei, it >> 2, it & 3);
+               if (F.bid >= 192) ssd_ctx_final(F, ei, F.bid - 192, F.G - 192); }
         return;
     }
     for (int it = F.bid; it < 160; it += F.G) ssd_out_item(F, ei, it >> 1, it & 1);
+    ssd_ctx_final(F, ei, F.bid, F.G);
 }
 constexpr int CV_T = 43, CV_W = CV_T + 30, CV_ITEMS = 32 * 6 + 2 * 24;
 __device__ __forceinline__ void conv_item(const Frame& F, int oi, int item) {
@@ -1223,7 +1279,7 @@
     float m = -1e30f, l = 0.f;
     f32x4 oacc[4];
 #pragma unroll
-    for (int dt = 0; dt < 4; ++dt) oacc[dt] = (f32x4){0.f, 0.f, 0.f, 0.f};
+    for (int dt = 0; dt < 4; ++dt) oacc[dt] = Z4();
     __syncthreads();
     attn_store_tile(F, F.lds, P);
     AttnPre P2;
@@ -1234,7 +1290,7 @@
         _Pragma("unroll") \
         for (int st = 0; st < 8; ++st) { \
             const unsigned char* kp = buf + (16 * st + r) * AT_KROW + 16 * g; \
-            f32x4 a = {0.f, 0.f, 0.f, 0.f}; \
+            f32x4 a = Z4(); \
             a = MFMA16(ld_frag16(kp), qf[0], a); a = MFMA16(ld_frag16(kp + 64), qf[1], a); a = MFMA16(ld_frag16(kp + 128), qf[2], a); \
             sacc[st] = a; \
         } \
@@ -1326,13 +1382,26 @@
         else if (ph == N_PHASES - 1) { FRESH_F(); final_phase(F); }
         else {
             const int l = (ph - PH_L0) / PH_PER_LAYER, s = (ph - PH_L0) % PH_PER_LAYER, hi = l >> 1; const bool odd = l & 1;
-            if (s == 0 || s == 7) {
+            if (s == 0 && l < G1F8_L) {
                 FRESH_F();
-                const int f = s == 0 ? 0 : 1;
-                pg8::Gemm g{(const bf16*)(const GAS bf16*)(F.ws + WS_XA), (const bf16*)(const GAS bf16*)(F.ws + WS_WGU + (size_t)(l * 2 + f) * SZ_WGU), T, 2 * DFF, D, D, D};
+                pg8::Gemm g{(const bf16*)(const GAS bf16*)(F.ws + WS_XA), (const bf16*)(const GAS bf16*)(F.ws + WS_WGU + (size_t)(l * 2) * SZ_WGU), T, 2 * DFF, D, D, D};
                 pg8::StaticOrder S; S.init(T, 2 * DFF, F.G, F.bid);
-                EpiSwiglu E{F.ws, (int)(((l * 3) + (f == 0 ? 0 : 2)) * 3 * BIAS_MS), (l == 0 && f == 0) ? 16 : 1};
+                EpiSwiglu E{F.ws, (int)((l * 3) * 3 * BIAS_MS), l == 0 ? 16 : 1};
                 pg8::gemm_phase<EpiSwiglu, pg8::StaticOrder, true>(ldsl, F.tid, g, S, E);
+                FRESH_F();
+                { const int nfull = (40 * 22) % F.G, nbg = F.G - nfull, bgi = F.bid - nfull;
+                  if (bgi >= 0 && rep == 0) {
+#ifdef PROBE_BG
+                    for (int pb = 0; pb < PROBE_BG - 1; ++pb) { background_work(F, l, 0, bgi, nbg); FRESH_F(); }
+#endif
+                    background_work(F, l, 0, bgi, nbg); } }
+            } else if (s == 7 || s == 0) {
+                FRESH_F();
+                const int f = s == 7 ? 1 : 0;
+                pg8::Gemm g8{(const bf16*)(const GAS bf16*)(F.ws + WS_XA), (const bf16*)(const GAS bf16*)(F.ws + WS_WGU + (size_t)(l * 2 + f) * SZ_WGU), T, 2 * DFF, D / 2, D / 2, D / 2};
+                pg8::StaticOrder S; S.init(T, 2 * DFF, F.G, F.bid);
+                EpiSwiglu E8{F.ws, (int)(((l * 3) + (f ? 2 : 0)) * 3 * BIAS_MS), 1, 1.0f / (XA8_SCALE * WGU8_SCALE)};
+                pg8::gemm_phase<EpiSwiglu, pg8::StaticOrder, true, 4, true>(ldsl, F.tid, g8, S, E8);
                 FRESH_F();
                 { const int nfull = (40 * 22) % F.G, nbg = F.G - nfull, bgi = F.bid - nfull;
                   if (bgi >= 0 && rep == 0) {
@@ -1348,16 +1417,19 @@
                 const bf16* gB = mix ? (const bf16*)(const GAS bf16*)(F.ws + (odd ? WS_WOO : WS_WOE) + (size_t)hi * SZ_WO) : (const bf16*)(const GAS bf16*)(F.ws + WS_WD + (size_t)(l * 2 + f) * SZ_WD);
                 const int gK = mix ? D : DFF;
                 const int gate_off = l * 3 * NMODV + (mix ? 5 : (f == 0 ? 2 : 8)) * 1024;
-                const float coef = rep ? 0.f : (mix ? 1.0f : 0.5f);
+                const float coef = rep ? 0.f : (mix ? 1.0f : 0.5f / (H8_SCALE * WD8_SCALE));
                 const int nl = (s == 8) ? l + 1 : l, ni = mix ? 2 : (f == 0 ? 1 : 0), sci = mix ? 7 : (f == 0 ? 4 : 1);
                 const float* gn = AIN(I_GNORM) + (size_t)((lastg ? 0 : nl) * 3 + ni) * D;
                 const int scn_off = (lastg ? 0 : nl) * 3 * NMODV + sci * 1024;
-                pg8::Gemm g{gA, gB, T, D, gK, gK, gK};
-                EpiResid160 E{F.ws, gn, gate_off, scn_off, coef};
+                const int gK2 = mix ? gK : gK / 2;
+                pg8::Gemm g{gA, gB, T, D, gK2, gK2, gK2};
                 pg8::StaticOrder S; S.init(T, D, F.G, F.bid, 160);
-                pg8::gemm_phase<EpiResid160, pg8::StaticOrder, true, 1>(ldsl, F.tid, g, S, E);
+                if (mix) { EpiResid160X8 EX{F.ws, gn, gate_off, scn_off, coef}; pg8::gemm_phase<EpiResid160X8, pg8::StaticOrder, true, 1, false>(ldsl, F.tid, g, S, EX); }
+                else { EpiResid160L EL{F.ws, gn, gate_off, scn_off, coef, s == 8 && l + 1 >= G1F8_L && l < 3};
+                       pg8::gemm_phase<EpiResid160L, pg8::StaticOrder, true, 1, true>(ldsl, F.tid, g, S, EL); }
                 FRESH_F();
                 if (s == 8 && l < 3 && rep == 0) bias_reduce(F, l + 1, 1, F.bid, F.G);
+                if (s == 1 && l == 0 && rep == 0) bias_reduce(F, 0, 6, F.bid, F.G);
             } else if (s == 2 || (s == 4 && odd)) {
                 const int ng = s == 2 ? 1 : 3;
                 for (int gi = 0; gi < ng; ++gi) {
@@ -1371,11 +1443,16 @@
                     const int gN = kind == 0 ? (odd ? ODD_NP : EVEN_NP) : (kind == 1 ? 768 : (kind == 2 ? 512 : TP));
                     const int gK = kind == 0 ? D : (kind == 1 ? 384 : 256);
                     const int ldc = kind == 3 ? TP : gN;
-                    const int off = kind == 2 ? 136 : (kind == 3 ? 52 : 0);
+                    const int off = kind == 2 ? 136 : (kind == 3 ? 84 : 0);
                     pg8::Gemm g{(const bf16*)(const GAS bf16*)(F.ws + offA), (const bf16*)(const GAS bf16*)(F.ws + offB), gM, gN, gK, gK, gK};
                     EpiStore E{F.ws, (unsigned)offO, ldc, inproj ? (int)((l * 3 + 1) * 3 * BIAS_MS) : -1};
                     pg8::StaticOrder S; S.init(gM, gN, F.G, (F.bid + off) % F.G);
                     pg8::gemm_phase<EpiStore, pg8::StaticOrder, true>(ldsl, F.tid, g, S, E);
+                }
+                if (s == 2) {
+                    FRESH_F();
+                    const int nfull = (40 * ((odd ? ODD_NP : EVEN_NP) / 256)) % F.G, bgi = F.bid - nfull;
+                    if (nfull != 0 && bgi >= 0 && rep == 0) background_work(F, l, 2, bgi, F.G - nfull);
                 }
             } else if (s == 3) { if (!odd) { FRESH_F(); even_phase1(F, hi); } else { FRESH_F(); odd_phase1(F, hi); } }
             else if (s == 4) { FRESH_F(); ssd_scan_phase(F, hi); }
```

Result: faster. 1.933 ms (-19.0%).
